# Kernel optimization log

Hardware: AMD Instinct MI355X
Metric: run time of the kernel (lower is better)

## Reference

```python
"""Two layers of a hybrid decoder trunk (Hymba-style parallel head groups: S5 diagonal state-space group + chunked gMLP spatial-gating group, squared-ReLU MLP, Gemma-3n-style per-layer input embeddings), run for a prompt group and a sample group that share all weights.

Inputs:
  x_prompt      (BATCH, SEQ, D_MODEL)              new sequences, positions 0..SEQ-1
  x_sample      (DEC_BATCH, DEC_SEQ, D_MODEL)      new tokens at positions PAST_LEN..PAST_LEN+DEC_SEQ-1
  state_ssm_re  (DEPTH, DEC_BATCH, SSM_GROUPS, SSM_STATE)  real part of S5 state after PAST_LEN tokens
  state_ssm_im  (DEPTH, DEC_BATCH, SSM_GROUPS, SSM_STATE)  imaginary part
  p_prompt      (DEPTH, BATCH, SEQ, PLE_DIM)       per-layer input embeddings, prompt group
  p_sample      (DEPTH, DEC_BATCH, DEC_SEQ, PLE_DIM) per-layer input embeddings, sample group
  followed by the weights (leading DEPTH axis where per-layer).

Returns the tuple
  (y_prompt      (BATCH, SEQ, D_MODEL),
   y_sample      (DEC_BATCH, DEC_SEQ, D_MODEL),
   ssm_re_prompt (DEPTH, BATCH, SSM_GROUPS, SSM_STATE)    final S5 state of the prompt sequences (real),
   ssm_im_prompt (DEPTH, BATCH, SSM_GROUPS, SSM_STATE)    (imaginary),
   ssm_re_sample (DEPTH, DEC_BATCH, SSM_GROUPS, SSM_STATE) updated S5 state of the sample sequences (real),
   ssm_im_sample (DEPTH, DEC_BATCH, SSM_GROUPS, SSM_STATE) (imaginary),
   v_sample      (DEPTH, DEC_BATCH, DEC_SEQ, GMLP_WIDTH)   normalised gMLP v rows of the new, still open chunk)
"""
import math
import jax, jax.numpy as jnp
from jax import lax

D_MODEL = 1024
BATCH = 8
SEQ = 2048
DEPTH = 2
DEC_BATCH = 128
DEC_SEQ = 4

MIX_WIDTH = D_MODEL
SSM_WIDTH = MIX_WIDTH // 2
GMLP_WIDTH = MIX_WIDTH - SSM_WIDTH
SSM_GROUP = 16
SSM_GROUPS = SSM_WIDTH // SSM_GROUP
SSM_STATE = 64
CHUNK = 128
GMLP_HEADS = 4
GMLP_HEAD_DIM = GMLP_WIDTH // GMLP_HEADS
PLE_DIM = 256
D_FF = 4 * D_MODEL
IN_WIDTH = SSM_WIDTH + 2 * GMLP_WIDTH
EPS = 1e-6
DT_MIN = 1e-3
DT_MAX = 1e-1
LAM_RE_MAX = -1e-4


def rmsnorm(x, g):
    xf = x.astype(jnp.float32)
    r = lax.rsqrt(jnp.mean(xf * xf, axis=-1, keepdims=True) + EPS)
    return (xf * r * g.astype(jnp.float32)).astype(x.dtype)


def layernorm(x, g, b):
    xf = x.astype(jnp.float32)
    mu = jnp.mean(xf, axis=-1, keepdims=True)
    xc = xf - mu
    r = lax.rsqrt(jnp.mean(xc * xc, axis=-1, keepdims=True) + EPS)
    return (xc * r * g.astype(jnp.float32) + b.astype(jnp.float32)).astype(x.dtype)


def _combine(e1, e2):
    a1r, a1i, b1r, b1i = e1
    a2r, a2i, b2r, b2i = e2
    return (a2r * a1r - a2i * a1i,
            a2r * a1i + a2i * a1r,
            a2r * b1r - a2i * b1i + b2r,
            a2r * b1i + a2i * b1r + b2i)


def s5_scan(u, h0_re, h0_im, lam_re, lam_im, log_dt, b_re, b_im, c_re, c_im, d_skip):
    """S5 diagonal SSM. u: (N, L, SSM_WIDTH); h0: (N, G, P). Returns y (N, L, SSM_WIDTH) and final state."""
    f32 = jnp.float32
    lr = jnp.minimum(lam_re.astype(f32), LAM_RE_MAX)
    li = lam_im.astype(f32)
    dt = jnp.exp(log_dt.astype(f32))[:, None]
    mag = jnp.exp(lr * dt)
    abr = mag * jnp.cos(li * dt)
    abi = mag * jnp.sin(li * dt)
    den = lr * lr + li * li
    nr = abr - 1.0
    ni = abi
    qr = (nr * lr + ni * li) / den
    qi = (ni * lr - nr * li) / den
    br = b_re.astype(f32)
    bi = b_im.astype(f32)
    bbr = qr[..., None] * br - qi[..., None] * bi
    bbi = qr[..., None] * bi + qi[..., None] * br
    n, seq_len, _ = u.shape
    ug = u.astype(f32).reshape(n, seq_len, SSM_GROUPS, SSM_GROUP)
    bur = jnp.einsum('nlgh,gph->nlgp', ug, bbr)
    bui = jnp.einsum('nlgh,gph->nlgp', ug, bbi)
    ar = jnp.broadcast_to(abr, bur.shape)
    ai = jnp.broadcast_to(abi, bur.shape)
    acr, aci, hr, hi = lax.associative_scan(_combine, (ar, ai, bur, bui), axis=1)
    h0r = h0_re.astype(f32)[:, None]
    h0i = h0_im.astype(f32)[:, None]
    hr = hr + acr * h0r - aci * h0i
    hi = hi + acr * h0i + aci * h0r
    y = (jnp.einsum('nlgp,ghp->nlgh', hr, c_re.astype(f32))
         - jnp.einsum('nlgp,ghp->nlgh', hi, c_im.astype(f32)))
    y = y.reshape(n, seq_len, SSM_WIDTH) + d_skip.astype(f32) * u.astype(f32)
    return y.astype(u.dtype), hr[:, -1], hi[:, -1]


def chunk_mix(v, w_s, b_s):
    """Causal gMLP spatial projection within 128-position chunks. v: (N, L, GMLP_WIDTH); chunks start at position 0 of v."""
    n, seq_len, _ = v.shape
    pad = (-seq_len) % CHUNK
    vp = jnp.pad(v, ((0, 0), (0, pad), (0, 0)))
    nc = (seq_len + pad) // CHUNK
    vr = vp.reshape(n, nc, CHUNK, GMLP_HEADS, GMLP_HEAD_DIM)
    mask = jnp.tril(jnp.ones((CHUNK, CHUNK), dtype=bool))
    w = jnp.where(mask[None], w_s, jnp.zeros_like(w_s))
    out = jnp.einsum('hts,ncshd->ncthd', w, vr) + b_s.T[None, None, :, :, None]
    return out.reshape(n, nc * CHUNK, GMLP_WIDTH)[:, :seq_len]


def block(h, p_i, h0r, h0i, w, i):
    a = rmsnorm(h, w['g_mix'][i])
    z = a @ w['w_in'][i]
    u_s = z[..., :SSM_WIDTH]
    zg = jax.nn.gelu(z[..., SSM_WIDTH:])
    u_g = zg[..., :GMLP_WIDTH]
    v_g = zg[..., GMLP_WIDTH:]
    y_s, hr, hi = s5_scan(u_s, h0r, h0i, w['lam_re'][i], w['lam_im'][i], w['log_dt'][i],
                          w['b_re'][i], w['b_im'][i], w['c_re'][i], w['c_im'][i], w['d_skip'][i])
    y_s = jax.nn.gelu(y_s)
    y_s = y_s * jax.nn.sigmoid(y_s @ w['w_glu'][i] + w['b_glu'][i])
    v_n = layernorm(v_g, w['g_v'][i], w['b_v'][i])
    y_g = u_g * chunk_mix(v_n, w['w_s'][i], w['b_s'][i])
    y = jnp.concatenate([rmsnorm(y_s, w['g_out_s'][i]), rmsnorm(y_g, w['g_out_g'][i])], axis=-1)
    h = h + y @ w['w_out'][i]
    f = rmsnorm(h, w['g_ffn'][i])
    h = h + jnp.square(jax.nn.relu(f @ w['w_up'][i])) @ w['w_down'][i]
    gate = jax.nn.sigmoid(rmsnorm(h, w['g_ple'][i]) @ w['w_ple_gate'][i])
    h = h + gate * (p_i @ w['w_ple'][i])
    return h, hr, hi, v_n


def setup_inputs(seed: int = 0) -> dict:
    key = jax.random.key(seed)
    ks = iter(jax.random.split(key, 40))
    f32 = jnp.float32

    def nrm(shape, scale):
        return jax.random.normal(next(ks), shape, f32) * scale

    n_idx = jnp.arange(SSM_STATE, dtype=f32)
    inp = {}
    inp['x_prompt'] = nrm((BATCH, SEQ, D_MODEL), 1.0)
    inp['x_sample'] = nrm((DEC_BATCH, DEC_SEQ, D_MODEL), 1.0)
    inp['state_ssm_re'] = nrm((DEPTH, DEC_BATCH, SSM_GROUPS, SSM_STATE), 0.3)
    inp['state_ssm_im'] = nrm((DEPTH, DEC_BATCH, SSM_GROUPS, SSM_STATE), 0.3)
    inp['p_prompt'] = nrm((DEPTH, BATCH, SEQ, PLE_DIM), 1.0)
    inp['p_sample'] = nrm((DEPTH, DEC_BATCH, DEC_SEQ, PLE_DIM), 1.0)
    inp['g_mix'] = 1.0 + nrm((DEPTH, D_MODEL), 0.02)
    inp['w_in'] = nrm((DEPTH, D_MODEL, IN_WIDTH), D_MODEL ** -0.5)
    inp['lam_re'] = -0.5 + nrm((DEPTH, SSM_GROUPS, SSM_STATE), 0.01)
    inp['lam_im'] = math.pi * n_idx + nrm((DEPTH, SSM_GROUPS, SSM_STATE), 0.01)
    inp['log_dt'] = jax.random.uniform(next(ks), (DEPTH, SSM_GROUPS), f32,
                                       math.log(DT_MIN), math.log(DT_MAX))
    inp['b_re'] = nrm((DEPTH, SSM_GROUPS, SSM_STATE, SSM_GROUP), (2.0 * SSM_GROUP) ** -0.5)
    inp['b_im'] = nrm((DEPTH, SSM_GROUPS, SSM_STATE, SSM_GROUP), (2.0 * SSM_GROUP) ** -0.5)
    inp['c_re'] = nrm((DEPTH, SSM_GROUPS, SSM_GROUP, SSM_STATE), (2.0 * SSM_STATE) ** -0.5)
    inp['c_im'] = nrm((DEPTH, SSM_GROUPS, SSM_GROUP, SSM_STATE), (2.0 * SSM_STATE) ** -0.5)
    inp['d_skip'] = nrm((DEPTH, SSM_WIDTH), 1.0)
    inp['w_glu'] = nrm((DEPTH, SSM_WIDTH, SSM_WIDTH), SSM_WIDTH ** -0.5)
    inp['b_glu'] = nrm((DEPTH, SSM_WIDTH), 0.02)
    inp['g_v'] = 1.0 + nrm((DEPTH, GMLP_WIDTH), 0.02)
    inp['b_v'] = nrm((DEPTH, GMLP_WIDTH), 0.02)
    inp['w_s'] = nrm((DEPTH, GMLP_HEADS, CHUNK, CHUNK), 0.5 * CHUNK ** -0.5)
    inp['b_s'] = 1.0 + nrm((DEPTH, GMLP_HEADS, CHUNK), 0.1)
    inp['g_out_s'] = 1.0 + nrm((DEPTH, SSM_WIDTH), 0.02)
    inp['g_out_g'] = 1.0 + nrm((DEPTH, GMLP_WIDTH), 0.02)
    inp['w_out'] = nrm((DEPTH, MIX_WIDTH, D_MODEL), MIX_WIDTH ** -0.5)
    inp['g_ffn'] = 1.0 + nrm((DEPTH, D_MODEL), 0.02)
    inp['w_up'] = nrm((DEPTH, D_MODEL, D_FF), D_MODEL ** -0.5)
    inp['w_down'] = nrm((DEPTH, D_FF, D_MODEL), D_FF ** -0.5)
    inp['g_ple'] = 1.0 + nrm((DEPTH, D_MODEL), 0.02)
    inp['w_ple_gate'] = nrm((DEPTH, D_MODEL, D_MODEL), D_MODEL ** -0.5)
    inp['w_ple'] = nrm((DEPTH, PLE_DIM, D_MODEL), PLE_DIM ** -0.5)
    inp['g_final'] = 1.0 + nrm((D_MODEL,), 0.02)
    return inp


def reference(x_prompt, x_sample, state_ssm_re, state_ssm_im, p_prompt, p_sample,
              g_mix, w_in, lam_re, lam_im, log_dt, b_re, b_im, c_re, c_im, d_skip,
              w_glu, b_glu, g_v, b_v, w_s, b_s, g_out_s, g_out_g, w_out,
              g_ffn, w_up, w_down, g_ple, w_ple_gate, w_ple, g_final):
    w = dict(g_mix=g_mix, w_in=w_in, lam_re=lam_re, lam_im=lam_im, log_dt=log_dt,
             b_re=b_re, b_im=b_im, c_re=c_re, c_im=c_im, d_skip=d_skip,
             w_glu=w_glu, b_glu=b_glu, g_v=g_v, b_v=b_v, w_s=w_s, b_s=b_s,
             g_out_s=g_out_s, g_out_g=g_out_g, w_out=w_out, g_ffn=g_ffn,
             w_up=w_up, w_down=w_down, g_ple=g_ple, w_ple_gate=w_ple_gate, w_ple=w_ple)
    h_p = x_prompt
    zeros_state = jnp.zeros((BATCH, SSM_GROUPS, SSM_STATE), jnp.float32)
    re_p, im_p = [], []
    for i in range(DEPTH):
        h_p, hr, hi, _ = block(h_p, p_prompt[i], zeros_state, zeros_state, w, i)
        re_p.append(hr)
        im_p.append(hi)
    y_prompt = rmsnorm(h_p, g_final)
    h_s = x_sample
    re_s, im_s, v_s = [], [], []
    for i in range(DEPTH):
        h_s, hr, hi, v_n = block(h_s, p_sample[i], state_ssm_re[i], state_ssm_im[i], w, i)
        re_s.append(hr)
        im_s.append(hi)
        v_s.append(v_n)
    y_sample = rmsnorm(h_s, g_final)
    ssm_re_prompt = jnp.stack(re_p)
    ssm_im_prompt = jnp.stack(im_p)
    ssm_re_sample = jnp.stack(re_s)
    ssm_im_sample = jnp.stack(im_s)
    v_sample = jnp.stack(v_s)
    return (y_prompt, y_sample, ssm_re_prompt, ssm_im_prompt, ssm_re_sample, ssm_im_sample, v_sample)
```

## Files before the change

kernel.hip:

```cpp
#include <hip/hip_runtime.h>
#include <cstdio>
#include <cstdint>

namespace pg8 {
#define PG8_LAS __attribute__((address_space(3)))
typedef unsigned short bf16_t;
typedef short bf16x8 __attribute__((ext_vector_type(8)));
typedef float f32x4 __attribute__((ext_vector_type(4)));
typedef unsigned u32x4 __attribute__((ext_vector_type(4)));
constexpr int BM = 256, BK = 64, HALF = 128, HTB = HALF * BK * 2  , STAGE_BYTES = 8 * HTB, NXCD = 8, WGM = 8;
constexpr int XR_OFF = STAGE_BYTES + 9216;

__host__ __device__ __forceinline__ int lds_byte(int r, int c) { const int st = (r >> 4) * 2 + (c >> 5), rr = r & 15, cc = c & 31, ob = rr * 64 + cc * 2; return st * 1024 + (ob ^ (((ob >> 9) & 1) << 5)); }
__host__ __device__ __forceinline__ void stage_rc(int b, int& R, int& C) { const int st = b / 1024, sb = b % 1024, swz = sb ^ (((sb >> 9) & 1) << 5); R = (st >> 1) * 16 + swz / 64; C = (st & 1) * 32 + (swz % 64) / 2; }
__host__ __device__ __forceinline__ int perm32(int rho) { const int n = rho >> 4, i = rho & 15; return 8 * (i >> 2) + 4 * n + (i & 3); }

struct Unit { int pm, pn, ui; };
struct Gemm { const bf16_t* A; const bf16_t* Bt; int M, N, K; int lda = 0; int kblk = 0; int t0 = 0; const bf16_t* Ax = nullptr; int ldax = 0; };

struct StaticOrder {
    int nM, nN, nwg, G, c;
    __host__ __device__ __forceinline__ void init(int M, int N, int G_, int c_) { nM = M / BM; nN = N / BM; nwg = nM * nN; G = G_; c = c_; }
    __host__ __device__ __forceinline__ bool next(int i, Unit& u) const {
        const long L = (long)i * G + c; if (L >= nwg) return false;
        int wgid = (int)L; { const int q = nwg / NXCD, r = nwg % NXCD, xcd = wgid % NXCD, off = wgid / NXCD; wgid = (xcd < r ? xcd * (q + 1) : r * (q + 1) + (xcd - r) * q) + off; }
        const int nig = WGM * nN, gid = wgid / nig, fm = gid * WGM, gsz = (nM - fm) < WGM ? (nM - fm) : WGM;
        u.pm = fm + ((wgid % nig) % gsz); u.pn = (wgid % nig) / gsz; u.ui = i; return true;
    }
    __device__ __forceinline__ void a_ready(const Unit&) const {}
    __device__ __forceinline__ void done(const Unit&) const {}
};


#ifndef WT_STORES
#define WT_STORES 0
#endif
__device__ __forceinline__ unsigned cvt_pk_bf16(float lo, float hi) { unsigned r; asm volatile("v_cvt_pk_bf16_f32 %0, %1, %2" : "=v"(r) : "v"(lo), "v"(hi)); return r; }
typedef float f32x2 __attribute__((ext_vector_type(2)));

typedef unsigned u32x2 __attribute__((ext_vector_type(2)));
__device__ __forceinline__ void store16_wt(void* p, u32x4 v) {
#if WT_STORES
    asm volatile("global_store_dwordx4 %0, %1, off sc1\n\ts_nop 1" :: "v"(p), "v"(v) : "memory");
#else
    *(u32x4*)p = v;
#endif
}
constexpr float NORM_EPS = 1e-6f;
constexpr float LOG2E = 1.4426950408889634f;
__device__ __forceinline__ float bf_lo(unsigned w) { return __uint_as_float(w << 16); }
__device__ __forceinline__ float bf_hi(unsigned w) { return __uint_as_float(w & 0xffff0000u); }
__device__ __forceinline__ float sigmoid_f(float x) { return __builtin_amdgcn_rcpf(1.0f + __builtin_amdgcn_exp2f(-LOG2E * x)); }
__device__ __forceinline__ float gelu_tanh(float x) { const float u = 1.5957691216057308f * (x + 0.044715f * x * x * x); return x * sigmoid_f(u); }
__device__ __forceinline__ float rinv16(const float* ssq, int row, float inv_n) {
    const f32x4* p = (const f32x4*)(ssq + (size_t)row * 16);
    const f32x4 a = p[0], b = p[1], c = p[2], d = p[3];
    const float s = ((a[0] + a[1]) + (a[2] + a[3])) + ((b[0] + b[1]) + (b[2] + b[3])) + ((c[0] + c[1]) + (c[2] + c[3])) + ((d[0] + d[1]) + (d[2] + d[3]));
    return __builtin_amdgcn_rsqf(s * inv_n + NORM_EPS);
}

struct RtPre { f32x4 a, b, c, d; };
__device__ __forceinline__ RtPre rtpre_load(const float* ssq, int row) { const f32x4* p = (const f32x4*)(ssq + (size_t)row * 16); RtPre r; r.a = p[0]; r.b = p[1]; r.c = p[2]; r.d = p[3]; return r; }
__device__ __forceinline__ float rtpre_rinv(const RtPre& p, float inv_n) {
    const float s = ((p.a[0] + p.a[1]) + (p.a[2] + p.a[3])) + ((p.b[0] + p.b[1]) + (p.b[2] + p.b[3])) + ((p.c[0] + p.c[1]) + (p.c[2] + p.c[3])) + ((p.d[0] + p.d[1]) + (p.d[2] + p.d[3]));
    return __builtin_amdgcn_rsqf(s * inv_n + NORM_EPS); }
template <class Sched> __device__ __forceinline__ void rtab_hook(const Sched& S, const Unit& u0, const RtPre& pre, const float* ssq, PG8_LAS float* rt) {
    int t_ = threadIdx.x; asm volatile("" : "+v"(t_));
    if (t_ < 256) { const float r0 = rtpre_rinv(pre, 1.0f / 1024.0f); Unit u_;
        for (int i_ = 0; i_ < 8 && S.next(i_, u_); ++i_) { float r = r0; if (u_.pm != u0.pm) r = rinv16(ssq, u_.pm * 256 + t_, 1.0f / 1024.0f); rt[i_ * 256 + t_] = r; } }
}
template <int MODE> struct EpiAct {
    static constexpr bool PERM = true, AFTER_DRAIN = false, MIDSCALE = false, PREHOOK = (MODE == 0 || MODE == 1);
    bf16_t* O; int ldo; size_t seg_stride; int us_rows; const float* ssq; float* st; const bf16_t* aux; const float* bias; const PG8_LAS float* rtab;
    bf16_t* Ox = nullptr; int ldox = 0; int xrow0 = 0; RtPre pre = {};
    template <class Sched> __device__ __forceinline__ void prehook(const Sched& S, const Unit& u0) const { rtab_hook(S, u0, pre, ssq, (PG8_LAS float*)rtab); }
    __device__ __forceinline__ void xrows(const f32x4 (&ax)[2], const Unit& u, int wr, int wc, int fr, int fq) const {
        static_assert(MODE == 1 || MODE == 3, "extra rows: w_up and plain epilogues only");
        int upm = u.pm, upn = u.pn; asm volatile("" : "+s"(upm), "+s"(upn));
        const int xr = (upm >> 1) * 16 + fr, c0 = upn * BM + wr * HALF + wc * 32 + 8 * fq;
        f32x4 v0 = ax[0], v1 = ax[1];
        if (MODE == 1) { const float r = rinv16(ssq, xrow0 + xr, 1.0f / 1024.0f);
#pragma unroll
            for (int j = 0; j < 4; ++j) { const float a = fmaxf(v0[j] * r, 0.f), b = fmaxf(v1[j] * r, 0.f); v0[j] = a * a; v1[j] = b * b; } }
        u32x4 w; w.x = cvt_pk_bf16(v0[0], v0[1]); w.y = cvt_pk_bf16(v0[2], v0[3]); w.z = cvt_pk_bf16(v1[0], v1[1]); w.w = cvt_pk_bf16(v1[2], v1[3]);
        store16_wt(Ox + (size_t)xr * ldox + c0, w);
    }
    __device__ __forceinline__ void operator()(const f32x4 (&acc)[2][2][4][2], const Unit& u, int wr, int wc, int fr, int fq) const {
        int upm = u.pm, upn = u.pn; asm volatile("" : "+s"(upm), "+s"(upn));
        const int row0 = upm * BM + wr * 64 + fr;
        int seg = 0; bf16_t* base = O; int colt = upn * BM;
        if (MODE == 0) { seg = upn >> 1; base = O + (size_t)seg * seg_stride; colt = (upn & 1) * BM; }
        if (MODE == 1) { base = O + ((size_t)(upm * us_rows + upn) << 16) - (size_t)(upm * BM) * ldo; colt = 0; }
        const int col0 = colt + wc * 32 + 8 * fq;
        f32x4 bv[2][2];
#pragma unroll
        for (int bj = 0; bj < 2; ++bj)
#pragma unroll
            for (int n = 0; n < 2; ++n) bv[bj][n] = (MODE == 2) ? *(const f32x4*)(bias + col0 + bj * HALF + 4 * n) : (f32x4){0.f, 0.f, 0.f, 0.f};
        float rr[2][4];
#pragma unroll
        for (int ai = 0; ai < 2; ++ai)
#pragma unroll
            for (int m = 0; m < 4; ++m) { rr[ai][m] = 1.f; if (MODE == 0 || MODE == 1) rr[ai][m] = (u.ui < 8) ? rtab[u.ui * 256 + wr * 64 + fr + ai * HALF + m * 16] : rinv16(ssq, row0 + ai * HALF + m * 16, 1.0f / 1024.0f); }
        u32x4 yq[2][2];
        if (MODE == 2) {
#pragma unroll
            for (int bj = 0; bj < 2; ++bj) yq[0][bj] = *(const u32x4*)(aux + (size_t)row0 * 512 + col0 + bj * HALF); }
#pragma unroll
        for (int ai = 0; ai < 2; ++ai)
#pragma unroll
            for (int m = 0; m < 4; ++m) {
                const int row = row0 + ai * HALF + m * 16;
                const float r = rr[ai][m];
                float s1 = 0.f, s2 = 0.f;
                if (MODE == 2) { if (ai * 4 + m < 7) { const int gn = ai * 4 + m + 1, rown = row0 + (gn >> 2) * HALF + (gn & 3) * 16;
#pragma unroll
                    for (int bj = 0; bj < 2; ++bj) yq[gn & 1][bj] = *(const u32x4*)(aux + (size_t)rown * 512 + col0 + bj * HALF); } }
#pragma unroll
                for (int bj = 0; bj < 2; ++bj) {
                    f32x4 v0 = acc[ai][bj][m][0] * r, v1 = acc[ai][bj][m][1] * r;
                    if (MODE == 0) { if (seg != 0) {
#pragma unroll
                        for (int j = 0; j < 4; ++j) { v0[j] = gelu_tanh(v0[j]); v1[j] = gelu_tanh(v1[j]); } }
                        if (seg == 2) {
#pragma unroll
                            for (int j = 0; j < 4; ++j) { s1 += v0[j] + v1[j]; s2 += v0[j] * v0[j] + v1[j] * v1[j]; } } }
                    if (MODE == 1) {
#pragma unroll
                        for (int j = 0; j < 4; ++j) { const float a = fmaxf(v0[j], 0.f), b = fmaxf(v1[j], 0.f); v0[j] = a * a; v1[j] = b * b; } }
                    if (MODE == 2) {
                        const u32x4 yv = yq[(ai * 4 + m) & 1][bj];
                        const f32x4 b0 = bv[bj][0], b1 = bv[bj][1];
                        v0[0] = bf_lo(yv.x) * sigmoid_f(v0[0] + b0[0]); v0[1] = bf_hi(yv.x) * sigmoid_f(v0[1] + b0[1]);
                        v0[2] = bf_lo(yv.y) * sigmoid_f(v0[2] + b0[2]); v0[3] = bf_hi(yv.y) * sigmoid_f(v0[3] + b0[3]);
                        v1[0] = bf_lo(yv.z) * sigmoid_f(v1[0] + b1[0]); v1[1] = bf_hi(yv.z) * sigmoid_f(v1[1] + b1[1]);
                        v1[2] = bf_lo(yv.w) * sigmoid_f(v1[2] + b1[2]); v1[3] = bf_hi(yv.w) * sigmoid_f(v1[3] + b1[3]);
#pragma unroll
                        for (int j = 0; j < 4; ++j) s2 += v0[j] * v0[j] + v1[j] * v1[j];
                    }
                    u32x4 w; w.x = cvt_pk_bf16(v0[0], v0[1]); w.y = cvt_pk_bf16(v0[2], v0[3]); w.z = cvt_pk_bf16(v1[0], v1[1]); w.w = cvt_pk_bf16(v1[2], v1[3]);
                    if (MODE == 0 && seg == 0) { const int c = col0 + bj * HALF;
                        store16_wt(base + ((size_t)(c >> 4) * us_rows + row) * 16 + (c & 8), w); }
                    else store16_wt(base + (size_t)row * ldo + col0 + bj * HALF, w);
                }
                if (MODE == 0) { if (seg == 2) {
                    s1 += __shfl_xor(s1, 16); s1 += __shfl_xor(s1, 32); s2 += __shfl_xor(s2, 16); s2 += __shfl_xor(s2, 32);
                    if (fq == 0) { f32x2 o; o.x = s1; o.y = s2; *(f32x2*)(st + (size_t)row * 16 + ((upn & 1) * 4 + wc) * 2) = o; } } }
                if (MODE == 2) { s2 += __shfl_xor(s2, 16); s2 += __shfl_xor(s2, 32); if (fq == 0) st[(size_t)row * 8 + upn * 4 + wc] = s2; }
                asm volatile("" ::: "memory");
            }
    }
};

template <bool GATED, bool MID = false> struct EpiRes {
    static constexpr bool PREHOOK = GATED || MID;
    static constexpr bool PERM = true, AFTER_DRAIN = false, MIDSCALE = MID;
    __device__ __forceinline__ void midscale(f32x4 (&acc)[2][2][4][2], const Unit& u, int wr, int fr) const {
#pragma unroll
        for (int ai = 0; ai < 2; ++ai)
#pragma unroll
            for (int m = 0; m < 4; ++m) { const float s = rtab[u.ui * 512 + 256 + wr * 64 + fr + ai * HALF + m * 16];
#pragma unroll
                for (int bj = 0; bj < 2; ++bj)
#pragma unroll
                    for (int n = 0; n < 2; ++n) acc[ai][bj][m][n] = acc[ai][bj][m][n] * s; }
    }
    const bf16_t* hin; bf16_t* hb; float* ssq_out; const float* ssq_in; const bf16_t* pl; int dry; const PG8_LAS float* rtab; RtPre pre = {}; const float* gs = nullptr; const float* gq = nullptr; int gq_stride = 0;
    template <class Sched> __device__ __forceinline__ void prehook(const Sched& S, const Unit& u0) const {
        if constexpr (!MID) rtab_hook(S, u0, pre, ssq_in, (PG8_LAS float*)rtab);
        else { int t_ = threadIdx.x; asm volatile("" : "+v"(t_)); PG8_LAS float* rt = (PG8_LAS float*)rtab;
            if (t_ < 256) { Unit u_;
                for (int i_ = 0; i_ < 4 && S.next(i_, u_); ++i_) { f32x4 a = pre.a, b = pre.b; float q0 = pre.c[0], q1 = pre.c[1];
                    if (u_.pm != u0.pm) { const size_t row = (size_t)u_.pm * 256 + t_; a = *(const f32x4*)(gs + row * 8); b = *(const f32x4*)(gs + row * 8 + 4); q0 = gq[row]; q1 = gq[gq_stride + row]; }
                    const float rs = __builtin_amdgcn_rsqf((((a[0] + a[1]) + (a[2] + a[3])) + ((b[0] + b[1]) + (b[2] + b[3]))) * (1.0f / 512.0f) + NORM_EPS), rg = __builtin_amdgcn_rsqf((q0 + q1) * (1.0f / 512.0f) + NORM_EPS);
                    rt[i_ * 512 + t_] = rg; rt[i_ * 512 + 256 + t_] = rs * __builtin_amdgcn_rcpf(rg); } } }
    }
    __device__ __forceinline__ void operator()(const f32x4 (&acc)[2][2][4][2], const Unit& u, int wr, int wc, int fr, int fq) const {
        int upm = u.pm, upn = u.pn; asm volatile("" : "+s"(upm), "+s"(upn));
        const int row0 = upm * BM + wr * 64 + fr, col0 = upn * BM + wc * 32 + 8 * fq;
        constexpr int NPF = 2;
#pragma unroll
        for (int ai = 0; ai < 2; ++ai)
#pragma unroll
            for (int mp = 0; mp < 4 / NPF; ++mp) {
                u32x4 hv[NPF][2]; u32x4 pv[NPF][2];
#pragma unroll
                for (int mm = 0; mm < NPF; ++mm) { const int row = row0 + ai * HALF + (NPF * mp + mm) * 16;
#pragma unroll
                    for (int bj = 0; bj < 2; ++bj) { const size_t off = (size_t)row * 1024 + col0 + bj * HALF; hv[mm][bj] = *(const u32x4*)(hin + off); if (GATED) pv[mm][bj] = *(const u32x4*)(pl + off); } }
#pragma unroll
                for (int mm = 0; mm < NPF; ++mm) { const int m = NPF * mp + mm, row = row0 + ai * HALF + m * 16;
                    float r = 1.f; if (GATED) r = (u.ui < 8) ? rtab[u.ui * 256 + wr * 64 + fr + ai * HALF + m * 16] : rinv16(ssq_in, row, 1.0f / 1024.0f);
                    if (MID) r = rtab[u.ui * 512 + wr * 64 + fr + ai * HALF + m * 16];
                    float sq = 0.f;
#pragma unroll
                    for (int bj = 0; bj < 2; ++bj) { const size_t off = (size_t)row * 1024 + col0 + bj * HALF;
                        f32x4 a0 = acc[ai][bj][m][0], a1 = acc[ai][bj][m][1]; const u32x4 hq = hv[mm][bj];
                        f32x4 x0 = (f32x4){bf_lo(hq.x), bf_hi(hq.x), bf_lo(hq.y), bf_hi(hq.y)}, x1 = (f32x4){bf_lo(hq.z), bf_hi(hq.z), bf_lo(hq.w), bf_hi(hq.w)};
                        if (MID) { a0 = a0 * r; a1 = a1 * r; }
                        if (GATED) { const u32x4 p4 = pv[mm][bj];
                            a0[0] = sigmoid_f(a0[0] * r) * bf_lo(p4.x); a0[1] = sigmoid_f(a0[1] * r) * bf_hi(p4.x); a0[2] = sigmoid_f(a0[2] * r) * bf_lo(p4.y); a0[3] = sigmoid_f(a0[3] * r) * bf_hi(p4.y);
                            a1[0] = sigmoid_f(a1[0] * r) * bf_lo(p4.z); a1[1] = sigmoid_f(a1[1] * r) * bf_hi(p4.z); a1[2] = sigmoid_f(a1[2] * r) * bf_lo(p4.w); a1[3] = sigmoid_f(a1[3] * r) * bf_hi(p4.w); }
                        x0 = x0 + a0; x1 = x1 + a1;
                        u32x4 w; w.x = cvt_pk_bf16(x0[0], x0[1]); w.y = cvt_pk_bf16(x0[2], x0[3]); w.z = cvt_pk_bf16(x1[0], x1[1]); w.w = cvt_pk_bf16(x1[2], x1[3]);
                        if (!dry) *(u32x4*)(hb + off) = w; else asm volatile("" :: "v"(w.x), "v"(w.y), "v"(w.z), "v"(w.w));
                        sq += ((x0[0] * x0[0] + x0[1] * x0[1]) + (x0[2] * x0[2] + x0[3] * x0[3])) + ((x1[0] * x1[0] + x1[1] * x1[1]) + (x1[2] * x1[2] + x1[3] * x1[3])); }
                    sq += __shfl_xor(sq, 16); sq += __shfl_xor(sq, 32);
                    if (fq == 0 && !dry) ssq_out[(size_t)row * 16 + upn * 4 + wc] = sq; }
                asm volatile("" ::: "memory");
            }
    }
};
struct RevOrder : StaticOrder {
    int nr, rot;
    __device__ __forceinline__ void init_rev(int M, int N, int G_, int c_) { init(M, N, G_, c_); nr = (c < nwg) ? (nwg - c + G - 1) / G : 0; rot = (c >> 3) & 3; if (rot >= nr) rot = 0; }
    __device__ __forceinline__ bool next(int i, Unit& u) const { if (i >= nr) return false; int j = nr - 1 - i + rot; if (j >= nr) j -= nr; const bool ok = StaticOrder::next(j, u); u.ui = i; return ok; }
};
struct PanelOrder {
    int nM, c;
    __device__ __forceinline__ bool next(int i, Unit& u) const { if (c >= nM || i >= 2) return false; u.pm = c; u.pn = i; u.ui = i; return true; }
    __device__ __forceinline__ void a_ready(const Unit&) const {}
    __device__ __forceinline__ void done(const Unit&) const {}
};

template <class Epi, class Sched, bool ALIGN_EPI = false, bool SP2 = false, bool DRAIN = true, bool XR = false>
__device__ __forceinline__ void gemm_phase(PG8_LAS unsigned char* lds, const Gemm g, const Sched& S, const Epi& E) {
    int tid_ = threadIdx.x; asm volatile("" : "+v"(tid_));
    const int tid = tid_, wid = __builtin_amdgcn_readfirstlane(tid >> 6), lane = tid & 63, wr = wid >> 2, wc = wid & 3, fr = lane & 15, fq = lane >> 4;
    const int K = g.K, nt = K / BK, lda = g.lda ? g.lda : K;
    unsigned voffA[2], voffB[2];
#pragma unroll
    for (int i = 0; i < 2; ++i) { int R, C; stage_rc(tid * 16 + i * 8192, R, C); const int Rb = Epi::PERM ? ((R & ~31) + perm32(R & 31)) : R;
        voffA[i] = (unsigned)(R * lda + C) * 2u; voffB[i] = (unsigned)(Rb * K + C) * 2u; }
    const size_t kstep = (size_t)(BK * 2);
    const size_t hstep = (size_t)HALF * K * 2;
    const size_t hstepA = (size_t)HALF * lda * 2;
    const int t0 = g.t0, ntm = nt - 1;
    const size_t kblkA = g.kblk ? (size_t)g.kblk : 4 * kstep;
    const size_t tstep = 2 * hstep;
    const unsigned ldsw = (unsigned)wid * 1024u;
    const int aoff = lds_byte(wr * 64 + fr, fq * 8), boff = lds_byte(wc * 32 + fr, fq * 8);
    static_assert(!XR || SP2, "extra rows: SP2 body only");
    unsigned voffX = 0; const int aoffx = lds_byte(fr, fq * 8);
    if constexpr (XR) { int R, C; stage_rc(wid * 256 + (lane & 15) * 16, R, C); voffX = (unsigned)(R * g.ldax + C) * 2u; }
    const size_t xstep = (size_t)16 * (XR ? g.ldax : 0) * 2;
#define PG8_KOA(x) ((size_t)((((x) + t0) & ntm) >> 2) * kblkA + (size_t)((((x) + t0) & ntm) & 3) * kstep)
#define PG8_KOB(x) ((size_t)(((x) + t0) & ntm) * kstep)
#define PG8_KOX(x) ((size_t)(((x) + t0) & ntm) * kstep)
#define PG8_STAGEX(b, gbase) do { if constexpr (XR) { if (lane < 16) __builtin_amdgcn_global_load_lds((const unsigned*)((const char*)(gbase) + voffX), (PG8_LAS unsigned*)(lds + XR_OFF + (b) * 2048 + wid * 256), 16, 0, 0); } } while (0)
#define PG8_LDX(b) do { if constexpr (XR) { _Pragma("unroll") for (int k = 0; k < 2; ++k) Ax_[k] = *(const PG8_LAS bf16x8*)(lds + XR_OFF + (b) * 2048 + aoffx + k * 1024); } } while (0)
#define PG8_MMAX_(Bt) do { _Pragma("unroll") for (int n = 0; n < 2; ++n) _Pragma("unroll") for (int k = 0; k < 2; ++k) accx[n] = __builtin_amdgcn_mfma_f32_16x16x32_bf16(Bt[n][k], Ax_[k], accx[n], 0, 0, 0); } while (0)
#define PG8_MMAX() do { if constexpr (XR) { if (hasx) { if (wr == 0) PG8_MMAX_(B0); else PG8_MMAX_(B1); } } } while (0)
#define PG8_WAIT_LOOP() do { if constexpr (XR) PG8_WAIT_V(9); else PG8_WAIT_V(8); } while (0)
#define PG8_SA(b, h) (((b) * 2 + (h)) * HTB)
#define PG8_SB(b, h) ((4 + (b) * 2 + (h)) * HTB)
#define PG8_STAGE(bufoff, gbase, voff) do { _Pragma("unroll") for (int _i = 0; _i < 2; ++_i) \
        __builtin_amdgcn_global_load_lds((const unsigned*)((const char*)(gbase) + (voff)[_i]), (PG8_LAS unsigned*)(lds + (bufoff) + ldsw + _i * 8192), 16, 0, 0); } while (0)
#define PG8_LDA(dst, b, h) do { _Pragma("unroll") for (int m = 0; m < 4; ++m) _Pragma("unroll") for (int k = 0; k < 2; ++k) dst[m][k] = *(const PG8_LAS bf16x8*)(lds + PG8_SA(b, h) + aoff + m * 2048 + k * 1024); } while (0)
#define PG8_LDB(dst, b, h) do { _Pragma("unroll") for (int n = 0; n < 2; ++n) _Pragma("unroll") for (int k = 0; k < 2; ++k) dst[n][k] = *(const PG8_LAS bf16x8*)(lds + PG8_SB(b, h) + boff + n * 2048 + k * 1024); } while (0)
#define PG8_MMA(ai, bj, At, Bt) do { __builtin_amdgcn_s_setprio(1); _Pragma("unroll") for (int m = 0; m < 4; ++m) _Pragma("unroll") for (int n = 0; n < 2; ++n) _Pragma("unroll") for (int k = 0; k < 2; ++k) \
        acc[ai][bj][m][n] = __builtin_amdgcn_mfma_f32_16x16x32_bf16(Bt[n][k], At[m][k], acc[ai][bj][m][n], 0, 0, 0); __builtin_amdgcn_s_setprio(0); } while (0)
#define PG8_WAIT_V(n) asm volatile("s_waitcnt vmcnt(" #n ")" ::: "memory")
#define PG8_WAIT_L(n) asm volatile("s_waitcnt lgkmcnt(" #n ")" ::: "memory")
#define PG8_BAR __builtin_amdgcn_s_barrier()
#define PG8_SCHED __builtin_amdgcn_sched_barrier(0)
    Unit cur, nxt; int ui = 0;
    if (!S.next(0, cur)) return;
    f32x4 acc[2][2][4][2];
#pragma unroll
    for (int a = 0; a < 2; ++a)
#pragma unroll
        for (int b = 0; b < 2; ++b)
#pragma unroll
            for (int m = 0; m < 4; ++m)
#pragma unroll
                for (int n = 0; n < 2; ++n) acc[a][b][m][n] = (f32x4){0.f, 0.f, 0.f, 0.f};
    bf16x8 At[4][2], B0[2][2], B1[2][2];
    f32x4 accx[2] = {(f32x4){0.f, 0.f, 0.f, 0.f}, (f32x4){0.f, 0.f, 0.f, 0.f}}; bf16x8 Ax_[2]; const int xnh = (g.N / BM) >> 1; bool hasx = XR && (((cur.pm & 1) == 0) == (cur.pn < xnh));
    const char* cX = XR ? (const char*)g.Ax + (size_t)(cur.pm >> 1) * xstep : nullptr;
    const char* cA = (const char*)g.A + (size_t)cur.pm * tstep; const char* cB = (const char*)g.Bt + (size_t)cur.pn * tstep;
    const size_t kx0 = PG8_KOX(0);
    const size_t ka0 = PG8_KOA(0), kb0 = PG8_KOB(0);
    S.a_ready(cur);
    if constexpr (SP2) {
        PG8_STAGE(PG8_SB(0, 0), cB + kb0, voffB); PG8_STAGE(PG8_SB(0, 1), cB + kb0 + hstep, voffB); PG8_STAGE(PG8_SA(0, 0), cA + ka0, voffA); PG8_STAGEX(0, cX + kx0); PG8_STAGE(PG8_SA(0, 1), cA + ka0 + hstepA, voffA);
        PG8_STAGE(PG8_SB(1, 0), cB + kb0 + kstep, voffB); PG8_STAGE(PG8_SA(1, 0), cA + ka0 + kstep, voffA); PG8_STAGE(PG8_SB(1, 1), cB + kb0 + hstep + kstep, voffB); PG8_STAGEX(1, cX + kx0 + kstep);
        if constexpr (Epi::PREHOOK) E.prehook(S, cur);
        if (wr == 1) PG8_BAR;
        if constexpr (XR) PG8_WAIT_V(9); else PG8_WAIT_V(8);
        PG8_BAR;
        if constexpr (XR) PG8_WAIT_V(7); else PG8_WAIT_V(6);
        PG8_BAR;
    } else {
        PG8_STAGE(PG8_SB(0, 0), cB + kb0, voffB); PG8_STAGE(PG8_SA(0, 0), cA + ka0, voffA); PG8_STAGE(PG8_SB(0, 1), cB + kb0 + hstep, voffB); PG8_STAGE(PG8_SA(0, 1), cA + ka0 + hstepA, voffA);
        if (wr == 1) PG8_BAR;
        PG8_WAIT_V(4); PG8_BAR;
        PG8_STAGE(PG8_SB(1, 0), cB + kb0 + kstep, voffB); PG8_STAGE(PG8_SA(1, 0), cA + ka0 + kstep, voffA); PG8_STAGE(PG8_SB(1, 1), cB + kb0 + hstep + kstep, voffB);
        PG8_WAIT_V(6); PG8_BAR;
    }
    for (;;) {
        const bool has_next = S.next(ui + 1, nxt);
        const char* nA = has_next ? (const char*)g.A + (size_t)nxt.pm * tstep : cA; const char* nB = has_next ? (const char*)g.Bt + (size_t)nxt.pn * tstep : cB;
        const char* nX = (XR && has_next) ? (const char*)g.Ax + (size_t)(nxt.pm >> 1) * xstep : cX;
        for (int t = 0; t < nt; t += 2) {
            if constexpr (Epi::MIDSCALE) { if (t == (nt >> 1)) E.midscale(acc, cur, wr, fr); }
            const bool last = (t == nt - 2);
            const char* a1 = cA + PG8_KOA(t) + kstep;
            const char* a2 = last ? nA + ka0 : cA + PG8_KOA(t + 2); const char* b2 = last ? nB + kb0 : cB + PG8_KOB(t + 2);
            const char* x2 = XR ? (last ? nX + kx0 : cX + PG8_KOX(t + 2)) : nullptr; const char* x3 = XR ? x2 + kstep : nullptr;
            const char* a3 = a2 + kstep; const char* b3 = b2 + kstep;
            if (last && has_next) S.a_ready(nxt);
            if constexpr (SP2) {
            PG8_LDB(B0, 0, 0); PG8_LDB(B1, 0, 1); PG8_SCHED; PG8_LDA(At, 0, 0); PG8_LDX(0); PG8_STAGE(PG8_SA(1, 1), a1 + hstepA, voffA);
            PG8_WAIT_LOOP(); PG8_WAIT_L(0); PG8_BAR; PG8_MMA(0, 0, At, B0); PG8_MMA(0, 1, At, B1); PG8_MMAX(); PG8_BAR; PG8_SCHED;
            PG8_LDA(At, 0, 1); PG8_STAGE(PG8_SB(0, 0), b2, voffB); PG8_STAGE(PG8_SB(0, 1), b2 + hstep, voffB); PG8_STAGE(PG8_SA(0, 0), a2, voffA); PG8_STAGEX(0, x2);
            PG8_WAIT_LOOP(); PG8_WAIT_L(0); PG8_BAR; PG8_MMA(1, 0, At, B0); PG8_MMA(1, 1, At, B1); PG8_BAR; PG8_SCHED;
            PG8_LDB(B0, 1, 0); PG8_LDB(B1, 1, 1); PG8_SCHED; PG8_LDA(At, 1, 0); PG8_LDX(1); PG8_STAGE(PG8_SA(0, 1), a2 + hstepA, voffA);
            PG8_WAIT_LOOP(); PG8_WAIT_L(0); PG8_BAR; PG8_MMA(0, 0, At, B0); PG8_MMA(0, 1, At, B1); PG8_MMAX(); PG8_BAR; PG8_SCHED;
            PG8_LDA(At, 1, 1); PG8_STAGE(PG8_SB(1, 0), b3, voffB); PG8_STAGE(PG8_SB(1, 1), b3 + hstep, voffB); PG8_STAGE(PG8_SA(1, 0), a3, voffA); PG8_STAGEX(1, x3);
            PG8_WAIT_LOOP(); PG8_WAIT_L(0); PG8_BAR; PG8_MMA(1, 0, At, B0); PG8_MMA(1, 1, At, B1); PG8_BAR; PG8_SCHED;
            } else {
            PG8_LDB(B0, 0, 0); PG8_SCHED; PG8_LDA(At, 0, 0); PG8_STAGE(PG8_SA(1, 1), a1 + hstepA, voffA);
            PG8_WAIT_L(8); PG8_BAR; PG8_WAIT_L(0); PG8_MMA(0, 0, At, B0); PG8_BAR; PG8_SCHED;
            PG8_LDB(B1, 0, 1); PG8_STAGE(PG8_SB(0, 0), b2, voffB);
            PG8_BAR; PG8_WAIT_L(0); PG8_MMA(0, 1, At, B1); PG8_BAR;
            PG8_LDA(At, 0, 1); PG8_STAGE(PG8_SA(0, 0), a2, voffA);
            PG8_BAR; PG8_WAIT_L(0); PG8_MMA(1, 0, At, B0); PG8_BAR; PG8_SCHED;
            PG8_STAGE(PG8_SB(0, 1), b2 + hstep, voffB);
            PG8_WAIT_V(6); PG8_BAR; PG8_MMA(1, 1, At, B1); PG8_BAR;
            PG8_LDB(B0, 1, 0); PG8_SCHED; PG8_LDA(At, 1, 0); PG8_STAGE(PG8_SA(0, 1), a2 + hstepA, voffA);
            PG8_WAIT_L(8); PG8_BAR; PG8_WAIT_L(0); PG8_MMA(0, 0, At, B0); PG8_BAR; PG8_SCHED;
            PG8_LDB(B1, 1, 1); PG8_STAGE(PG8_SB(1, 0), b3, voffB);
            PG8_BAR; PG8_WAIT_L(0); PG8_MMA(0, 1, At, B1); PG8_BAR;
            PG8_LDA(At, 1, 1); PG8_STAGE(PG8_SA(1, 0), a3, voffA);
            PG8_BAR; PG8_WAIT_L(0); PG8_MMA(1, 0, At, B0); PG8_BAR; PG8_SCHED;
            PG8_STAGE(PG8_SB(1, 1), b3 + hstep, voffB);
            PG8_WAIT_V(6); PG8_BAR; PG8_MMA(1, 1, At, B1); PG8_BAR;
            }
        }
        if constexpr (ALIGN_EPI) { if (wr == 0) PG8_BAR; }
        if constexpr (!Epi::AFTER_DRAIN) { E(acc, cur, wr, wc, fr, fq); if constexpr (XR) { if (hasx) E.xrows(accx, cur, wr, wc, fr, fq); } S.done(cur); }
        if (!has_next) break;
#pragma unroll
        for (int a = 0; a < 2; ++a)
#pragma unroll
            for (int b = 0; b < 2; ++b)
#pragma unroll
                for (int m = 0; m < 4; ++m)
#pragma unroll
                    for (int n = 0; n < 2; ++n) acc[a][b][m][n] = (f32x4){0.f, 0.f, 0.f, 0.f};
        cur = nxt; cA = nA; cB = nB; ++ui;
        if constexpr (XR) { cX = nX; hasx = (((cur.pm & 1) == 0) == (cur.pn < xnh)); accx[0] = (f32x4){0.f, 0.f, 0.f, 0.f}; accx[1] = (f32x4){0.f, 0.f, 0.f, 0.f}; }
        if constexpr (ALIGN_EPI) { if (wr == 1) PG8_BAR; }
    }
    if constexpr (DRAIN) PG8_WAIT_V(0);
    if constexpr (!ALIGN_EPI) { if (wr == 0) PG8_BAR; }
    if constexpr (DRAIN) PG8_BAR;
    if constexpr (Epi::AFTER_DRAIN) { E.fused(acc, cur, wr, wc, fr, fq, lds, wid, lane); S.done(cur); }
#undef PG8_KOA
#undef PG8_KOX
#undef PG8_STAGEX
#undef PG8_LDX
#undef PG8_MMAX_
#undef PG8_MMAX
#undef PG8_WAIT_LOOP
#undef PG8_KOB
#undef PG8_SA
#undef PG8_SB
#undef PG8_STAGE
#undef PG8_LDA
#undef PG8_LDB
#undef PG8_MMA
#undef PG8_WAIT_V
#undef PG8_WAIT_L
#undef PG8_BAR
#undef PG8_SCHED
}
}

#ifndef PHMASK
#define PHMASK 0x1ff
#endif
#define PHON(k) (((PHMASK) >> (k)) & 1)
#ifndef PG8_SP2
#define PG8_SP2 true
#endif
#ifndef PG8_ALIGN
#define PG8_ALIGN true
#endif

constexpr int NWAVES = 8;
constexpr int NPH = 16;
#ifndef MK_N_LAUNCHES
#define MK_N_LAUNCHES 1
#endif
constexpr int N_LAUNCHES = MK_N_LAUNCHES;

constexpr int DM = 1024, NBATCH = 8, SEQ = 2048, DEPTH = 2, DECB = 128, DECS = 4;
constexpr int MP = NBATCH * SEQ, MS = DECB * DECS, M = MP + MS;
constexpr int SSMW = 512, GMW = 512, NG = 32, GC = 16, NP = 64, CHUNK = 128, NH = 4, HDIM = 128, PLE = 256, FF = 4096, INW = 1536;
enum In { I_XP = 0, I_XS, I_STRE, I_STIM, I_PP, I_PS, I_GMIX, I_WIN, I_LRE, I_LIM, I_LDT, I_BRE, I_BIM, I_CRE, I_CIM, I_DSK, I_WGLU, I_BGLU, I_GV, I_BV, I_WS, I_BS,
          I_GOS, I_GOG, I_WOUT, I_GFFN, I_WUP, I_WDN, I_GPLE, I_WPG, I_WPLE, I_GFIN, N_IN };
constexpr size_t O_Y = 0, O_REP = (size_t)M * DM, O_IMP = O_REP + 32768, O_RES = O_IMP + 32768, O_IMS = O_RES + 524288, O_VS = O_IMS + 524288, O_END = O_VS + 524288;

constexpr size_t MiB = 1u << 20, KiB = 1u << 10;
constexpr size_t WS_CTL = 0, CTL_ZERO_BYTES = 1 * MiB;
constexpr size_t WS_W = 1 * MiB, W_LAYER = 24 * MiB;
constexpr size_t WO_IN = 0, WO_GLU = 3 * MiB, WO_OUT = 3 * MiB + 512 * KiB, WO_UP = 5 * MiB + 512 * KiB, WO_DN = 13 * MiB + 512 * KiB, WO_PG = 21 * MiB + 512 * KiB, WO_PLE = 23 * MiB + 512 * KiB;
constexpr size_t WS_HB = 49 * MiB;
constexpr size_t WS_PL = 82 * MiB;
constexpr size_t WS_SSQ0 = 115 * MiB, WS_SSQ1 = WS_SSQ0 + 1088 * KiB;
constexpr size_t WS_VST = WS_SSQ1 + 1088 * KiB;
constexpr size_t WS_GS = WS_VST + 1088 * KiB;
constexpr size_t WS_TB = WS_GS + 512 * KiB;
constexpr size_t WS_WSM = WS_TB + 576 * KiB;
constexpr size_t WS_LPOW = WS_WSM + 256 * KiB;
constexpr size_t WS_GQ = WS_LPOW + 1088 * KiB;
constexpr size_t WS_WSUM = WS_GQ + 128 * KiB;
constexpr size_t WS_OVL = 122 * MiB;
constexpr size_t OV_US = 0, OV_UG = 16 * MiB + 512 * KiB, OV_VG = 33 * MiB, OV_YS = 49 * MiB + 512 * KiB, OV_YCAT = 66 * MiB, OV_PB = 99 * MiB;
constexpr size_t OV_FT = 108 * MiB, OV_WT = 109 * MiB, OV_GT = 113 * MiB;
constexpr size_t WS_END = WS_OVL + 132 * MiB;
static_assert(WS_WSUM + 4 * KiB <= WS_OVL && OV_GT + 4 * MiB <= 132 * MiB && WS_END <= 256 * MiB && OV_PB + (size_t)M * PLE * 2 <= 132 * MiB && (size_t)M * FF * 2 <= 132 * MiB, "d_ws map");
constexpr int S5T = 32, S5NC = SEQ / S5T;
constexpr int TB_LAYER = 4096 + 2 * 32768;
constexpr int CW_BAR = 4096;

constexpr int RING_BYTES = 131072, LDSCTL_OFF = RING_BYTES, MISC_OFF = LDSCTL_OFF + 320, RT_OFF = LDSCTL_OFF + 1024, LDS_BYTES = 147456;
static_assert(RT_OFF + 8192 <= LDS_BYTES, "LDS map");
static_assert(pg8::XR_OFF == RT_OFF + 8192 && pg8::XR_OFF + 4096 <= LDS_BYTES && pg8::STAGE_BYTES == RING_BYTES, "LDS map: extra-row strip slots");

#define GAS __attribute__((address_space(1)))
#define LAS __attribute__((address_space(3)))
typedef unsigned short bf16;
typedef unsigned v4u __attribute__((ext_vector_type(4)));
typedef unsigned v2u __attribute__((ext_vector_type(2)));
typedef float f32x4 __attribute__((ext_vector_type(4)));
typedef float f32x2 __attribute__((ext_vector_type(2)));
typedef short bf16x8 __attribute__((ext_vector_type(8)));
typedef GAS unsigned gu32;
#define RLX_AGENT __ATOMIC_RELAXED, __HIP_MEMORY_SCOPE_AGENT
#define LDS_WAIT() asm volatile("s_waitcnt lgkmcnt(0)" ::: "memory")
#define VM_WAIT() asm volatile("s_waitcnt vmcnt(0)" ::: "memory")
__device__ __forceinline__ unsigned f2bf(float f) { unsigned u = __builtin_bit_cast(unsigned, f); return (u + 0x7fffu + ((u >> 16) & 1u)) >> 16; }
__device__ __forceinline__ unsigned pk2(float lo, float hi) { unsigned r; asm("v_cvt_pk_bf16_f32 %0, %1, %2" : "=v"(r) : "v"(lo), "v"(hi)); return r; }
__device__ __forceinline__ float bflo(unsigned w) { return __uint_as_float(w << 16); }
__device__ __forceinline__ float bfhi(unsigned w) { return __uint_as_float(w & 0xffff0000u); }
__device__ __forceinline__ float bf1(bf16 h) { return __uint_as_float((unsigned)h << 16); }
using pg8::sigmoid_f; using pg8::gelu_tanh; using pg8::rinv16; using pg8::NORM_EPS;

#define XB_TMO      128
#define XB_XCNT(j)  (256  + 64 * (j))
#define XB_XSUB(j)  (1280 + 64 * (j))
#define XB_XGEN(j)  (2304 + 64 * (j))
#define XB_TOP      3328
#define XB_TOPGEN   3392
#define XCD_BAR_WORDS 3456
#define XB_SPIN_CAP (1u << 18)

__device__ __forceinline__ unsigned xb_ld(unsigned* p)              { return __hip_atomic_load(p, __ATOMIC_RELAXED, __HIP_MEMORY_SCOPE_AGENT); }
__device__ __forceinline__ unsigned xb_add(unsigned* p, unsigned v) { return __hip_atomic_fetch_add(p, v, __ATOMIC_RELAXED, __HIP_MEMORY_SCOPE_AGENT); }
__device__ __forceinline__ unsigned xb_xcc_id() { return (unsigned)__builtin_amdgcn_s_getreg((3 << 11) | 20) & 0xFu; }
#define XB_SPIN(cond, bar) do { unsigned _sp = 0; while (cond) { __builtin_amdgcn_s_sleep(1); \
    if ((++_sp & 255u) == 0u) { if (xb_ld(&(bar)[XB_TMO])) break; if (_sp > XB_SPIN_CAP) { atomicAdd(&(bar)[XB_TMO], 1u); break; } } } } while (0)

struct XcdBarrier {
    unsigned* bar; unsigned x;
    volatile LAS unsigned* st;
};

__device__ __forceinline__ XcdBarrier xcd_barrier_post(unsigned* bar, volatile LAS unsigned* st) {
    XcdBarrier b; b.bar = bar; b.x = xb_xcc_id(); b.st = st;
    if (threadIdx.x == 0) (void)xb_add(&bar[XB_XCNT(b.x)], 1u);
    return b;
}
__device__ __forceinline__ void xcd_barrier_complete(unsigned* bar, unsigned x, unsigned& nloc, unsigned& nx) {
    const unsigned G = gridDim.x * gridDim.y * gridDim.z;
    unsigned sum, cnt, mine, sp = 0u;
    for (;;) {
        sum = 0u; cnt = 0u; mine = 0u;
#pragma unroll
        for (unsigned j = 0; j < 16; ++j) { const unsigned c = xb_ld(&bar[XB_XCNT(j)]); sum += c; cnt += (c > 0u) ? 1u : 0u; mine = (j == x) ? c : mine; }
        if (sum == G) break;
        __builtin_amdgcn_s_sleep(1);
        if ((++sp & 255u) == 0u) { if (xb_ld(&bar[XB_TMO])) break; if (sp > XB_SPIN_CAP) { atomicAdd(&bar[XB_TMO], 1u); break; } }
    }
    nloc = mine > 0u ? mine : 1u; nx = cnt > 0u ? cnt : 1u;
}

__device__ __forceinline__ void xcd_barrier(const XcdBarrier& b) {
    asm volatile("s_waitcnt vmcnt(0)" ::: "memory");
    __syncthreads();
    if (threadIdx.x == 0) {
        unsigned* bar = b.bar;
        __builtin_amdgcn_s_waitcnt(0);
        unsigned nloc = b.st[0], nx = b.st[1];
        if (nloc == 0u) { xcd_barrier_complete(bar, b.x, nloc, nx); b.st[0] = nloc; b.st[1] = nx; }
        const unsigned old = xb_add(&bar[XB_XSUB(b.x)], 1u);
        const unsigned gen = old / nloc;
        if (old + 1u == (gen + 1u) * nloc) {
            __builtin_amdgcn_fence(__ATOMIC_RELEASE, "agent");
            asm volatile("s_waitcnt vmcnt(0)" ::: "memory");
            const unsigned og = xb_add(&bar[XB_TOP], 1u);
            const unsigned tg = og / nx;
            if (og + 1u == (tg + 1u) * nx) xb_add(&bar[XB_TOPGEN], 1u);
            else XB_SPIN(xb_ld(&bar[XB_TOPGEN]) == tg, bar);
            __builtin_amdgcn_fence(__ATOMIC_ACQUIRE, "agent");
            xb_add(&bar[XB_XGEN(b.x)], 1u);
            asm volatile("s_waitcnt vmcnt(0)" ::: "memory");
        } else {
            XB_SPIN(xb_ld(&bar[XB_XGEN(b.x)]) == gen, bar);
            __builtin_amdgcn_fence(__ATOMIC_ACQUIRE, "agent");
            asm volatile("s_waitcnt vmcnt(0)" ::: "memory");
        }
    }
    __syncthreads();
}


__device__ __forceinline__ int opq(int x) { asm volatile("" : "+s"(x)); return x; }
__device__ __forceinline__ float wave_sum(float v) {
#pragma unroll
    for (int o = 1; o < 64; o <<= 1) v += __shfl_xor(v, o);
    return v;
}
__device__ __forceinline__ void dsincos(double x, double& s, double& c) {
    const double k = __builtin_rint(x * 0.63661977236758134308);
    double r = __builtin_fma(-k, 1.57079632679489655800e+00, x);
    r = __builtin_fma(-k, 6.12323399573676603587e-17, r);
    const int q = (int)k & 3;
    const double z = r * r;
    double sp = -1.0 / 1307674368000.0; sp = sp * z + 1.0 / 6227020800.0; sp = sp * z - 1.0 / 39916800.0; sp = sp * z + 1.0 / 362880.0; sp = sp * z - 1.0 / 5040.0; sp = sp * z + 1.0 / 120.0; sp = sp * z - 1.0 / 6.0; sp = sp * z + 1.0; sp = sp * r;
    double cp = -1.0 / 87178291200.0; cp = cp * z + 1.0 / 479001600.0; cp = cp * z - 1.0 / 3628800.0; cp = cp * z + 1.0 / 40320.0; cp = cp * z - 1.0 / 720.0; cp = cp * z + 1.0 / 24.0; cp = cp * z - 0.5; cp = cp * z + 1.0;
    s = (q == 0) ? sp : (q == 1) ? cp : (q == 2) ? -sp : -cp;
    c = (q == 0) ? cp : (q == 1) ? -sp : (q == 2) ? -cp : sp;
}
__device__ __forceinline__ double dexp(double x) {
    const double k = __builtin_rint(x * 1.44269504088896338700e+00);
    double r = __builtin_fma(-k, 6.93147180369123816490e-01, x);
    r = __builtin_fma(-k, 1.90821492927058770002e-10, r);
    double p = 1.0 / 6227020800.0;
    p = p * r + 1.0 / 479001600.0; p = p * r + 1.0 / 39916800.0; p = p * r + 1.0 / 3628800.0; p = p * r + 1.0 / 362880.0; p = p * r + 1.0 / 40320.0; p = p * r + 1.0 / 5040.0;
    p = p * r + 1.0 / 720.0; p = p * r + 1.0 / 120.0; p = p * r + 1.0 / 24.0; p = p * r + 1.0 / 6.0; p = p * r + 0.5; p = p * r + 1.0; p = p * r + 1.0;
    const long long bits = ((long long)((int)k + 1023)) << 52;
    return p * __builtin_bit_cast(double, bits);
}

struct TItem { const float* W; bf16* WT; const float* gs; int K, N, k0, n0; };
__device__ __forceinline__ void p0_t_load(const TItem& t, int lane, f32x4 (&v)[8]) {
#pragma unroll
    for (int i = 0; i < 8; ++i) v[i] = *(const f32x4*)(t.W + (size_t)(t.k0 + 8 * i + (lane >> 3)) * t.N + t.n0 + 4 * (lane & 7));
}
__device__ __forceinline__ void p0_t_finish(const TItem& t, int lane, const f32x4 (&v)[8], LAS float* scr) {
#pragma unroll
    for (int i = 0; i < 8; ++i) { const int kk = 8 * i + (lane >> 3); f32x4 x = v[i]; if (t.gs) x = x * t.gs[t.k0 + kk]; LAS float* d = scr + kk * 33 + 4 * (lane & 7); d[0] = x[0]; d[1] = x[1]; d[2] = x[2]; d[3] = x[3]; }
    LDS_WAIT(); asm volatile("" ::: "memory");
    const int c = lane & 7;
#pragma unroll
    for (int j = 0; j < 4; ++j) { const int n = (lane >> 3) + 8 * j; const LAS float* s = scr + (8 * c) * 33 + n;
        v4u o; o.x = pk2(s[0 * 33], s[1 * 33]); o.y = pk2(s[2 * 33], s[3 * 33]); o.z = pk2(s[4 * 33], s[5 * 33]); o.w = pk2(s[6 * 33], s[7 * 33]);
        *(GAS v4u*)(t.WT + (size_t)(t.n0 + n) * t.K + t.k0 + 8 * c) = o; }
    LDS_WAIT(); asm volatile("" ::: "memory");
}
struct Args { const float* in[N_IN]; float* out; unsigned char* ws; int ph_lo, ph_hi, li, pad; };

constexpr int P0_I_IN = 16 * 48, P0_I_GLU = 8 * 16, P0_I_OUT = 16 * 32, P0_I_UP = 16 * 128, P0_I_DN = 64 * 32, P0_I_PG = 16 * 32, P0_I_PLE = 4 * 32, P0_I_LAYER = P0_I_IN + P0_I_GLU + P0_I_OUT + P0_I_UP + P0_I_DN + P0_I_PG + P0_I_PLE;
__device__ __forceinline__ void p0_convert(const Args& args, LAS unsigned char* lds, int lane, int wave, int gw, int NGW, int it_lo, int it_hi) {
    unsigned char* ws = args.ws;
    LAS float* scr = (LAS float*)(lds + wave * 16384);
    constexpr int I_IN = P0_I_IN, I_GLU = P0_I_GLU, I_OUT = P0_I_OUT, I_UP = P0_I_UP, I_DN = P0_I_DN, I_PG = P0_I_PG, I_LAYER = P0_I_LAYER;
    auto item = [&](int it, TItem& t) {
        const int L = it / I_LAYER; int r = it % I_LAYER; unsigned char* wl = ws + WS_W + (size_t)L * W_LAYER; int nblk;
        if (r < I_IN) { t.W = args.in[I_WIN] + (size_t)L * DM * INW; t.K = DM; t.N = INW; t.WT = (bf16*)(wl + WO_IN); t.gs = args.in[I_GMIX] + L * DM; }
        else if ((r -= I_IN) < I_GLU) { t.W = args.in[I_WGLU] + (size_t)L * SSMW * SSMW; t.K = SSMW; t.N = SSMW; t.WT = (bf16*)(wl + WO_GLU); t.gs = nullptr; }
        else if ((r -= I_GLU) < I_OUT) { t.W = args.in[I_WOUT] + (size_t)L * DM * DM; t.K = DM; t.N = DM; t.WT = (bf16*)(wl + WO_OUT); t.gs = (r / 32 < 8) ? args.in[I_GOS] + L * SSMW : args.in[I_GOG] + L * GMW - SSMW; }
        else if ((r -= I_OUT) < I_UP) { t.W = args.in[I_WUP] + (size_t)L * DM * FF; t.K = DM; t.N = FF; t.WT = (bf16*)(wl + WO_UP); t.gs = args.in[I_GFFN] + L * DM; }
        else if ((r -= I_UP) < I_DN) { t.W = args.in[I_WDN] + (size_t)L * FF * DM; t.K = FF; t.N = DM; t.WT = (bf16*)(wl + WO_DN); t.gs = nullptr; }
        else if ((r -= I_DN) < I_PG) { t.W = args.in[I_WPG] + (size_t)L * DM * DM; t.K = DM; t.N = DM; t.WT = (bf16*)(wl + WO_PG); t.gs = args.in[I_GPLE] + L * DM; }
        else { r -= I_PG; t.W = args.in[I_WPLE] + (size_t)L * PLE * DM; t.K = PLE; t.N = DM; t.WT = (bf16*)(wl + WO_PLE); t.gs = nullptr; }
        nblk = t.N / 32; t.k0 = 64 * (r / nblk); t.n0 = 32 * (r % nblk);
    };
    for (int it = it_lo + gw; it < it_hi; it += 2 * NGW) {
        TItem ta, tb2; f32x4 va[8], vb[8]; const bool two = it + NGW < it_hi;
        item(it, ta); p0_t_load(ta, lane, va);
        if (two) { item(it + NGW, tb2); p0_t_load(tb2, lane, vb); }
        p0_t_finish(ta, lane, va, scr);
        if (two) p0_t_finish(tb2, lane, vb, scr);
    }
}
__device__ __forceinline__ void p0_prologue(const Args& args, LAS unsigned char* lds, int tid, int lane, int wave, int bx, int G) {
    unsigned char* ws = args.ws;
    const int gw = bx * NWAVES + wave, NGW = G * NWAVES;
    const int gt = bx * (NWAVES * 64) + tid, NGT = G * NWAVES * 64;
    p0_convert(args, lds, lane, wave, gw, NGW, 0, P0_I_IN);
    {
        bf16* hb = (bf16*)(ws + WS_HB); float* ssq = (float*)(ws + WS_SSQ0);
        for (int m0 = gw; m0 < M; m0 += 3 * NGW) {
            f32x4 v[3][4];
#pragma unroll
            for (int q = 0; q < 3; ++q) { const int m = m0 + q * NGW; if (m < M) { const float* src = (m < MP) ? args.in[I_XP] + (size_t)m * DM : args.in[I_XS] + (size_t)(m - MP) * DM;
                const GAS f32x4* xr = (const GAS f32x4*)src + 2 * lane;
#pragma unroll
                for (int j = 0; j < 2; ++j) { v[q][2 * j] = xr[128 * j]; v[q][2 * j + 1] = xr[128 * j + 1]; } } }
#pragma unroll
            for (int q = 0; q < 3; ++q) { const int m = m0 + q * NGW; if (m < M) { GAS v4u* br = (GAS v4u*)(hb + (size_t)m * DM) + lane; float s = 0.f;
#pragma unroll
                for (int j = 0; j < 2; ++j) { const f32x4 x = v[q][2 * j], y = v[q][2 * j + 1]; v4u o; o.x = pk2(x[0], x[1]); o.y = pk2(x[2], x[3]); o.z = pk2(y[0], y[1]); o.w = pk2(y[2], y[3]); br[64 * j] = o;
                    s += ((x[0] * x[0] + x[1] * x[1]) + (x[2] * x[2] + x[3] * x[3])) + ((y[0] * y[0] + y[1] * y[1]) + (y[2] * y[2] + y[3] * y[3])); }
                s = wave_sum(s);
                if (lane < 16) ssq[(size_t)m * 16 + lane] = (lane == 0) ? s : 0.f; } }
        }
    }
    if (gt < DEPTH * NG * NP) {
        const int L = gt >> 11, gp = gt & 2047, g = gp >> 6;
        float* tb = (float*)(ws + WS_TB) + (size_t)L * TB_LAYER;
        double lr = (double)args.in[I_LRE][L * 2048 + gp]; lr = lr < -1e-4 ? lr : -1e-4;
        const double li = (double)args.in[I_LIM][L * 2048 + gp];
        const double dt = dexp((double)args.in[I_LDT][L * NG + g]);
        const double mag = dexp(lr * dt); double sn, cs; dsincos(li * dt, sn, cs);
        const double abr = mag * cs, abi = mag * sn, den = lr * lr + li * li, nr = abr - 1.0, ni = abi;
        const double qr = (nr * lr + ni * li) / den, qi = (ni * lr - nr * li) / den;
        tb[gp] = (float)abr; tb[2048 + gp] = (float)abi;
        const float* bre = args.in[I_BRE] + ((size_t)L * 2048 + gp) * GC; const float* bim = args.in[I_BIM] + ((size_t)L * 2048 + gp) * GC;
#pragma unroll
        for (int h = 0; h < GC; ++h) { const double br = (double)bre[h], bi = (double)bim[h];
            tb[4096 + gp * GC + h] = (float)(qr * br - qi * bi); tb[4096 + 32768 + gp * GC + h] = (float)(qr * bi + qi * br); }
    }
    for (int e = gt; e < DEPTH * NG * NP * (S5T + 1); e += NGT) {
        const int d = e % (S5T + 1), lgp = e / (S5T + 1), p = lgp & 63, lg = lgp >> 6;
        double lr = (double)args.in[I_LRE][lgp]; lr = lr < -1e-4 ? lr : -1e-4; const double li = (double)args.in[I_LIM][lgp];
        const double dt = dexp((double)args.in[I_LDT][lg]);
        const double md = dexp(lr * dt * (double)d); double sd, cd; dsincos(li * dt * (double)d, sd, cd);
        float* lp = (float*)(ws + WS_LPOW) + (((size_t)lg * (S5T + 1) + d) * NP + p) * 2; lp[0] = (float)(md * cd); lp[1] = (float)(md * sd);
    }
    {
        bf16* wsm = (bf16*)(ws + WS_WSM); const float* w_s = args.in[I_WS];
        for (int e = gt; e < DEPTH * NH * CHUNK * CHUNK; e += NGT) { const int s = e & 127, t = (e >> 7) & 127; wsm[e] = (s <= t) ? (bf16)f2bf(w_s[e]) : (bf16)0; }
        float* wsum = (float*)(ws + WS_WSUM);
        for (int e = gw; e < DEPTH * NH * CHUNK; e += NGW) { const int t = e & 127;
            const float a0 = (lane <= t) ? bf1((bf16)f2bf(w_s[(size_t)e * CHUNK + lane])) : 0.f, a1 = (lane + 64 <= t) ? bf1((bf16)f2bf(w_s[(size_t)e * CHUNK + 64 + lane])) : 0.f;
            const float a = wave_sum(a0 + a1); if (lane == 0) wsum[e] = a; }
    }
}

__device__ __forceinline__ void s5_sample_wave(int lane, int b, int g, const float* tb, const float* cre, const float* cim, const float* dsk,
                                               const bf16* US, bf16* YS, const float* st_re, const float* st_im, float* out_re, float* out_im) {
    const int p = lane, gp = g * 64 + p;
    const float ar = tb[gp], ai = tb[2048 + gp];
    float bbr[16], bbi[16], cr[16], ci[16];
#pragma unroll
    for (int q = 0; q < 4; ++q) { const f32x4 a = *(const f32x4*)(tb + 4096 + gp * 16 + 4 * q), c = *(const f32x4*)(tb + 4096 + 32768 + gp * 16 + 4 * q);
#pragma unroll
        for (int j = 0; j < 4; ++j) { bbr[4 * q + j] = a[j]; bbi[4 * q + j] = c[j]; } }
#pragma unroll
    for (int h = 0; h < 16; ++h) { cr[h] = cre[(size_t)(g * 16 + h) * 64 + p]; ci[h] = cim[(size_t)(g * 16 + h) * 64 + p]; }
    float hr = st_re[(size_t)(b * NG + g) * NP + p], hi = st_im[(size_t)(b * NG + g) * NP + p];
    const int ho = ((lane >> 5) & 1) * 8 + ((lane >> 4) & 1) * 4 + ((lane >> 3) & 1) * 2 + ((lane >> 2) & 1);
    const bf16* up0 = US + ((size_t)g * M + MP + (size_t)b * DECS) * 16;
    v4u qa[DECS], qb[DECS]; float uho[DECS];
#pragma unroll
    for (int j = 0; j < DECS; ++j) { qa[j] = *(const v4u*)(up0 + 16 * j); qb[j] = *(const v4u*)(up0 + 16 * j + 8); uho[j] = bf1(up0[16 * j + ho]); }
    const float dkh = dsk[g * 16 + ho];
#pragma unroll
    for (int j = 0; j < DECS; ++j) {
        const size_t row = (size_t)MP + b * DECS + j;
        const v4u q0 = qa[j], q1 = qb[j];
        float u[16];
        u[0] = bflo(q0.x); u[1] = bfhi(q0.x); u[2] = bflo(q0.y); u[3] = bfhi(q0.y); u[4] = bflo(q0.z); u[5] = bfhi(q0.z); u[6] = bflo(q0.w); u[7] = bfhi(q0.w);
        u[8] = bflo(q1.x); u[9] = bfhi(q1.x); u[10] = bflo(q1.y); u[11] = bfhi(q1.y); u[12] = bflo(q1.z); u[13] = bfhi(q1.z); u[14] = bflo(q1.w); u[15] = bfhi(q1.w);
        float br = 0.f, bi = 0.f;
#pragma unroll
        for (int h = 0; h < 16; ++h) { br += bbr[h] * u[h]; bi += bbi[h] * u[h]; }
        const float nr = ar * hr - ai * hi + br, ni = ar * hi + ai * hr + bi; hr = nr; hi = ni;
        float v8[8], v4[4], v2[2], v1;
#pragma unroll
        for (int h = 0; h < 8; ++h) { const float lo = cr[h] * hr - ci[h] * hi, hi8 = cr[h + 8] * hr - ci[h + 8] * hi; const bool up5 = (lane & 32) != 0;
            const float keep = up5 ? hi8 : lo, send = up5 ? lo : hi8; v8[h] = keep + __shfl_xor(send, 32); }
#pragma unroll
        for (int h = 0; h < 4; ++h) { const bool b = (lane & 16) != 0; const float keep = b ? v8[h + 4] : v8[h], send = b ? v8[h] : v8[h + 4]; v4[h] = keep + __shfl_xor(send, 16); }
#pragma unroll
        for (int h = 0; h < 2; ++h) { const bool b = (lane & 8) != 0; const float keep = b ? v4[h + 2] : v4[h], send = b ? v4[h] : v4[h + 2]; v2[h] = keep + __shfl_xor(send, 8); }
        { const bool b = (lane & 4) != 0; const float keep = b ? v2[1] : v2[0], send = b ? v2[0] : v2[1]; v1 = keep + __shfl_xor(send, 4); }
        v1 += __shfl_xor(v1, 2); v1 += __shfl_xor(v1, 1);
        const float yv = v1 + dkh * uho[j];
        if ((lane & 3) == 0) YS[row * SSMW + g * 16 + ho] = (bf16)f2bf(gelu_tanh(yv));
    }
    out_re[(size_t)(b * NG + g) * NP + p] = hr; out_im[(size_t)(b * NG + g) * NP + p] = hi;
}

__device__ __forceinline__ void s5_build_tables(int vt, int NV, const float* tb, const float* lpow, const float* cre, const float* cim, bf16* FT, bf16* WT, bf16* GT) {
    const float* bbr = tb + 4096; const float* bbi = tb + 4096 + 32768;
    const float* abr = tb; const float* abi = tb + 2048;
    for (int e = vt; e < NG * GC * GC * 8; e += NV) {
        const int p8 = e & 7, hi = (e >> 3) & 15, ho = (e >> 7) & 15, g = e >> 11;
        float kd[S5T];
#pragma unroll
        for (int d = 0; d < S5T; ++d) kd[d] = 0.f;
        float ca[8], cb[8], ba[8], bb[8], la[8], lb[8];
#pragma unroll
        for (int q = 0; q < 8; ++q) { const int p = 8 * p8 + q; ca[q] = cre[(size_t)(g * GC + ho) * NP + p]; cb[q] = cim[(size_t)(g * GC + ho) * NP + p];
            ba[q] = bbr[(size_t)(g * NP + p) * GC + hi]; bb[q] = bbi[(size_t)(g * NP + p) * GC + hi]; la[q] = abr[g * NP + p]; lb[q] = abi[g * NP + p]; }
#pragma unroll
        for (int q = 0; q < 8; ++q) { const float lr = la[q], li = lb[q]; float zr = ca[q] * ba[q] - cb[q] * bb[q], zi = ca[q] * bb[q] + cb[q] * ba[q];
#pragma unroll
            for (int d = 0; d < S5T; ++d) { kd[d] += zr; const float nr = zr * lr - zi * li, ni = zr * li + zi * lr; zr = nr; zi = ni; } }
        bf16* fg = FT + (size_t)g * S5T * 512;
#pragma unroll
        for (int d = 0; d < S5T; ++d) { float v = kd[d]; v += __shfl_xor(v, 1); v += __shfl_xor(v, 2); v += __shfl_xor(v, 4);
            if (p8 == (d & 7)) { const bf16 w = (bf16)f2bf(v);
                fg[(size_t)d * 512 + (ho + 16 * (hi >> 3)) * 8 + (hi & 7)] = w;
                if (d + 1 < S5T) fg[(size_t)(d + 1) * 512 + (ho + 16 * (2 + (hi >> 3))) * 8 + (hi & 7)] = w;
                if (d == 0) fg[(ho + 16 * (2 + (hi >> 3))) * 8 + (hi & 7)] = (bf16)0; } }
    }
    for (int e0 = vt; e0 < NG * 8 * 16 * 64; e0 += 4 * NV) {
        f32x2 lq[4]; f32x4 br[4][2], bi[4][2];
#pragma unroll
        for (int u = 0; u < 4; ++u) { const int e = e0 + u * NV; if (e < NG * 8 * 16 * 64) { const int lane = e & 63, ks = (e >> 6) & 15, nb = (e >> 10) & 7, g = e >> 13, fr = lane & 15, fq = lane >> 4;
            const int p = (16 * nb + fr) >> 1, s = 2 * ks + (fq >> 1);
            lq[u] = *(const f32x2*)(lpow + (((size_t)g * (S5T + 1) + (S5T - 1 - s)) * NP + p) * 2);
            const f32x4* b0 = (const f32x4*)(bbr + (size_t)(g * NP + p) * GC + 8 * (fq & 1)); const f32x4* b1 = (const f32x4*)(bbi + (size_t)(g * NP + p) * GC + 8 * (fq & 1));
            br[u][0] = b0[0]; br[u][1] = b0[1]; bi[u][0] = b1[0]; bi[u][1] = b1[1]; } }
#pragma unroll
        for (int u = 0; u < 4; ++u) { const int e = e0 + u * NV; if (e < NG * 8 * 16 * 64) { const bool im = (e & 1) != 0;
            const float lr = lq[u].x, li = lq[u].y; float z[8];
#pragma unroll
            for (int j = 0; j < 8; ++j) { const float b_r = br[u][j >> 2][j & 3], b_i = bi[u][j >> 2][j & 3]; z[j] = im ? (lr * b_i + li * b_r) : (lr * b_r - li * b_i); }
            v4u o; o.x = pk2(z[0], z[1]); o.y = pk2(z[2], z[3]); o.z = pk2(z[4], z[5]); o.w = pk2(z[6], z[7]);
            *(v4u*)(WT + (size_t)e * 8) = o; } }
    }
    for (int e0 = vt; e0 < NG * S5T * 4 * 64; e0 += 4 * NV) {
        f32x4 lp[4][2], cr[4], ci[4];
#pragma unroll
        for (int u = 0; u < 4; ++u) { const int e = e0 + u * NV; if (e < NG * S5T * 4 * 64) { const int lane = e & 63, kk = (e >> 6) & 3, tau = (e >> 8) & 31, g = e >> 13, fr = lane & 15, fq = lane >> 4;
            const int p0 = 16 * kk + 4 * fq;
            const f32x4* l4 = (const f32x4*)(lpow + (((size_t)g * (S5T + 1) + (tau + 1)) * NP + p0) * 2); lp[u][0] = l4[0]; lp[u][1] = l4[1];
            cr[u] = *(const f32x4*)(cre + (size_t)(g * GC + fr) * NP + p0); ci[u] = *(const f32x4*)(cim + (size_t)(g * GC + fr) * NP + p0); } }
#pragma unroll
        for (int u = 0; u < 4; ++u) { const int e = e0 + u * NV; if (e < NG * S5T * 4 * 64) { float z[8];
#pragma unroll
            for (int q = 0; q < 4; ++q) { const float lr = lp[u][q >> 1][2 * (q & 1)], li = lp[u][q >> 1][2 * (q & 1) + 1], a = cr[u][q], b = ci[u][q]; z[2 * q] = a * lr - b * li; z[2 * q + 1] = -(a * li + b * lr); }
            v4u o; o.x = pk2(z[0], z[1]); o.y = pk2(z[2], z[3]); o.z = pk2(z[4], z[5]); o.w = pk2(z[6], z[7]);
            *(v4u*)(GT + (size_t)e * 8) = o; } }
    }
}
__device__ __forceinline__ void s5_prompt_item_mfma(LAS unsigned char* lds, int tid0, int lane0, int wave, int n, int g, const bf16* USg, const bf16* FTg, const bf16* WTg, const bf16* GTg,
                                                    const float* ltp, const float* dsk, bf16* YS, float* out_re, float* out_im) {
    constexpr int U_OFF = 0, R2_OFF = 64 * 1056, HP_OFF = R2_OFF + 64 * 132 * 4;
#define S5_LAUNDER() int tid_ = tid0, lane_ = lane0; asm volatile("" : "+v"(tid_), "+v"(lane_)); const int tid = tid_, lane = lane_, fr = lane & 15, fq = lane >> 4; (void)tid; (void)fr; (void)fq
    { S5_LAUNDER(); const bf16* usrc = USg + ((size_t)g * M + (size_t)n * SEQ) * 16;
#pragma unroll
      for (int it = 0; it < 8; ++it) { const int q = tid + 512 * it, token = q >> 1, half = q & 1; const v4u v = *(const v4u*)(usrc + (size_t)token * 16 + 8 * half);
          *(LAS v4u*)(lds + U_OFF + (token >> 5) * 1056 + (token & 31) * 32 + 16 * half) = v; } }
    bf16x8 wa[16];
    { S5_LAUNDER();
#pragma unroll
    for (int ks = 0; ks < 16; ++ks) wa[ks] = *(const bf16x8*)(WTg + ((size_t)(wave * 16 + ks) * 64 + lane) * 8);
    }
    __syncthreads();
    {   S5_LAUNDER();
        f32x4 accS[4];
#pragma unroll
        for (int cb = 0; cb < 4; ++cb) accS[cb] = (f32x4){0.f, 0.f, 0.f, 0.f};
#pragma unroll
        for (int ks = 0; ks < 16; ++ks) {
#pragma unroll
            for (int cb = 0; cb < 4; ++cb) { const bf16x8 b = *(const LAS bf16x8*)(lds + U_OFF + (16 * cb + fr) * 1056 + (2 * ks + (fq >> 1)) * 32 + 16 * (fq & 1));
                accS[cb] = __builtin_amdgcn_mfma_f32_16x16x32_bf16(wa[ks], b, accS[cb], 0, 0, 0); }
            if (ks & 1) asm volatile("" ::: "memory"); }
#pragma unroll
        for (int cb = 0; cb < 4; ++cb) *(LAS f32x4*)(lds + R2_OFF + ((16 * cb + fr) * 132 + 16 * wave + 4 * fq) * 4) = accS[cb];
    }
    __syncthreads();
    { S5_LAUNDER(); if (tid < 64) {
        const int p = tid; const float lr = ltp[2 * p], li = ltp[2 * p + 1]; float hr = 0.f, hi = 0.f;
#pragma unroll 8
        for (int c = 0; c < S5NC; ++c) { *(LAS unsigned*)(lds + HP_OFF + c * 272 + 4 * p) = pk2(hr, hi);
            const f32x2 sv = *(const LAS f32x2*)(lds + R2_OFF + (c * 132 + 2 * p) * 4);
            const float nr = lr * hr - li * hi + sv.x, ni = lr * hi + li * hr + sv.y; hr = nr; hi = ni; }
        out_re[p] = hr; out_im[p] = hi;
    } }
    __syncthreads();
    S5_LAUNDER();
#pragma unroll
    for (int it = 0; it < 4; ++it) { const int q = tid + 512 * it; *(LAS v4u*)(lds + R2_OFF + q * 16) = *(const v4u*)(FTg + (size_t)q * 8); }
    const int tau0 = wave, tau1 = 15 - wave, tau2 = 16 + wave, tau3 = 31 - wave;
    bf16x8 ga[4][4];
#pragma unroll
    for (int kk = 0; kk < 4; ++kk) { ga[0][kk] = *(const bf16x8*)(GTg + ((size_t)(tau0 * 4 + kk) * 64 + lane) * 8); ga[1][kk] = *(const bf16x8*)(GTg + ((size_t)(tau1 * 4 + kk) * 64 + lane) * 8);
                                     ga[2][kk] = *(const bf16x8*)(GTg + ((size_t)(tau2 * 4 + kk) * 64 + lane) * 8); ga[3][kk] = *(const bf16x8*)(GTg + ((size_t)(tau3 * 4 + kk) * 64 + lane) * 8); }
    const f32x4 dk = *(const f32x4*)(dsk + 4 * fq);
    __syncthreads();
#pragma unroll
    for (int j = 0; j < 4; ++j) {
        const int tau = (j == 0) ? tau0 : (j == 1) ? tau1 : (j == 2) ? tau2 : tau3;
        f32x4 acc[4];
#pragma unroll
        for (int cb = 0; cb < 4; ++cb) acc[cb] = (f32x4){0.f, 0.f, 0.f, 0.f};
#pragma unroll 1
        for (int ks = 0; ks <= (tau >> 1); ++ks) { const bf16x8 fa = *(const LAS bf16x8*)(lds + R2_OFF + ((tau - 2 * ks) * 64 + lane) * 16);
#pragma unroll
            for (int cb = 0; cb < 4; ++cb) { const bf16x8 ub = *(const LAS bf16x8*)(lds + U_OFF + (16 * cb + fr) * 1056 + (2 * ks + (fq >> 1)) * 32 + 16 * (fq & 1));
                acc[cb] = __builtin_amdgcn_mfma_f32_16x16x32_bf16(fa, ub, acc[cb], 0, 0, 0); } }
#pragma unroll
        for (int kk = 0; kk < 4; ++kk)
#pragma unroll
            for (int cb = 0; cb < 4; ++cb) { const bf16x8 hb = *(const LAS bf16x8*)(lds + HP_OFF + (16 * cb + fr) * 272 + 64 * kk + 16 * fq);
                acc[cb] = __builtin_amdgcn_mfma_f32_16x16x32_bf16(ga[j][kk], hb, acc[cb], 0, 0, 0); }
#pragma unroll
        for (int cb = 0; cb < 4; ++cb) { const int tok = (16 * cb + fr) * S5T + tau;
            const v2u uu = *(const LAS v2u*)(lds + U_OFF + (16 * cb + fr) * 1056 + tau * 32 + 8 * fq);
            const float y0 = gelu_tanh(acc[cb][0] + dk[0] * bflo(uu.x)), y1 = gelu_tanh(acc[cb][1] + dk[1] * bfhi(uu.x)), y2 = gelu_tanh(acc[cb][2] + dk[2] * bflo(uu.y)), y3 = gelu_tanh(acc[cb][3] + dk[3] * bfhi(uu.y));
            v2u o; o.x = pk2(y0, y1); o.y = pk2(y2, y3);
            *(v2u*)(YS + ((size_t)n * SEQ + tok) * SSMW + g * 16 + 4 * fq) = o; }
    }
    __syncthreads();
#undef S5_LAUNDER
}
__device__ __forceinline__ void gmlp_prompt_item(LAS unsigned char* lds, int tid, int lane, int wave, size_t row0, const bf16* VG, const bf16* UG, const float* VST,
                                                 const bf16* wsm, const float* wsums, const float* g_v, const float* b_v, const float* b_s, bf16* YCAT, float* GQ, int h0) {
    LAS bf16* vT = (LAS bf16*)lds;
    LAS float* mu = (LAS float*)(lds + 128 * 136 * 2);
    LAS float* rs = mu + 128;
    LAS float* red = rs + 128;
    const int fr = lane & 15, fq = lane >> 4;
    if (tid < 128) { const f32x4* q = (const f32x4*)(VST + (row0 + tid) * 16); const f32x4 a = q[0], b = q[1], c = q[2], d = q[3];
        const float s1 = (a[0] + a[2]) + (b[0] + b[2]) + (c[0] + c[2]) + (d[0] + d[2]), s2 = (a[1] + a[3]) + (b[1] + b[3]) + (c[1] + c[3]) + (d[1] + d[3]);
        const float m = s1 * (1.0f / 512.0f); float var = s2 * (1.0f / 512.0f) - m * m; var = var > 0.f ? var : 0.f;
        mu[tid] = m; rs[tid] = __builtin_amdgcn_rsqf(var + NORM_EPS); }
    __syncthreads();
    float sq[8];
#pragma unroll
    for (int i = 0; i < 8; ++i) sq[i] = 0.f;
    v4u vq[4]; v2u uqn[8]; float biasn[8];
#pragma unroll
    for (int it = 0; it < 4; ++it) { const int piece = tid + 512 * it; vq[it] = *(const v4u*)(VG + (row0 + (piece & 127)) * GMW + h0 * 128 + 8 * (piece >> 7)); }
#pragma unroll
    for (int tb = 0; tb < 8; ++tb) { uqn[tb] = *(const v2u*)(UG + (row0 + 16 * tb + fr) * GMW + h0 * 128 + 16 * wave + 4 * fq); biasn[tb] = b_s[h0 * 128 + 16 * tb + fr]; }
#pragma unroll 1
    for (int h = h0; h < h0 + 2; ++h) {
#pragma unroll
        for (int it = 0; it < 4; ++it) { const int piece = tid + 512 * it, s = piece & 127, c0 = 8 * (piece >> 7);
            const v4u q = vq[it];
            const float m = mu[s], r = rs[s];
            LAS bf16* d = vT + c0 * 136 + s;
            const unsigned p0 = pk2((bflo(q.x) - m) * r, (bfhi(q.x) - m) * r), p1 = pk2((bflo(q.y) - m) * r, (bfhi(q.y) - m) * r), p2 = pk2((bflo(q.z) - m) * r, (bfhi(q.z) - m) * r), p3 = pk2((bflo(q.w) - m) * r, (bfhi(q.w) - m) * r);
            d[0 * 136] = (bf16)p0; d[1 * 136] = (bf16)(p0 >> 16); d[2 * 136] = (bf16)p1; d[3 * 136] = (bf16)(p1 >> 16);
            d[4 * 136] = (bf16)p2; d[5 * 136] = (bf16)(p2 >> 16); d[6 * 136] = (bf16)p3; d[7 * 136] = (bf16)(p3 >> 16); }
        v2u uq[8]; float bias[8];
#pragma unroll
        for (int tb = 0; tb < 8; ++tb) { uq[tb] = uqn[tb]; bias[tb] = biasn[tb]; }
        if (h == h0) {
#pragma unroll
            for (int it = 0; it < 4; ++it) { const int piece = tid + 512 * it; vq[it] = *(const v4u*)(VG + (row0 + (piece & 127)) * GMW + (h + 1) * 128 + 8 * (piece >> 7)); }
#pragma unroll
            for (int tb = 0; tb < 8; ++tb) { uqn[tb] = *(const v2u*)(UG + (row0 + 16 * tb + fr) * GMW + (h + 1) * 128 + 16 * wave + 4 * fq); biasn[tb] = b_s[(h + 1) * 128 + 16 * tb + fr]; } }
        __syncthreads();
        bf16x8 a[4];
#pragma unroll
        for (int ks = 0; ks < 4; ++ks) a[ks] = *(const LAS bf16x8*)(vT + (16 * wave + fr) * 136 + 32 * ks + 8 * fq);
        const f32x4 gc = *(const f32x4*)(g_v + h * 128 + 16 * wave + 4 * fq), bc = *(const f32x4*)(b_v + h * 128 + 16 * wave + 4 * fq);
#pragma unroll
        for (int tb = 0; tb < 8; ++tb) {
            f32x4 acc = (f32x4){0.f, 0.f, 0.f, 0.f};
#pragma unroll
            for (int ks = 0; ks <= (tb >> 1); ++ks) { const bf16x8 b = *(const bf16x8*)(wsm + (size_t)(h * 128 + 16 * tb + fr) * 128 + 32 * ks + 8 * fq);
                acc = __builtin_amdgcn_mfma_f32_16x16x32_bf16(a[ks], b, acc, 0, 0, 0); }
            const int t = 16 * tb + fr;
            const float wsum = wsums[h * 128 + t];
            f32x4 y; y[0] = bflo(uq[tb].x) * (gc[0] * acc[0] + bc[0] * wsum + bias[tb]); y[1] = bfhi(uq[tb].x) * (gc[1] * acc[1] + bc[1] * wsum + bias[tb]);
            y[2] = bflo(uq[tb].y) * (gc[2] * acc[2] + bc[2] * wsum + bias[tb]); y[3] = bfhi(uq[tb].y) * (gc[3] * acc[3] + bc[3] * wsum + bias[tb]);
            sq[tb] += (y[0] * y[0] + y[1] * y[1]) + (y[2] * y[2] + y[3] * y[3]);
            v2u o; o.x = pk2(y[0], y[1]); o.y = pk2(y[2], y[3]);
            *(v2u*)(YCAT + (row0 + t) * DM + 512 + h * 128 + 16 * wave + 4 * fq) = o;
        }
        __syncthreads();
    }
#pragma unroll
    for (int tb = 0; tb < 8; ++tb) { float s = sq[tb]; s += __shfl_xor(s, 16); s += __shfl_xor(s, 32); if (fq == 0) red[wave * 128 + 16 * tb + fr] = s; }
    __syncthreads();
    if (tid < 128) { float tot = 0.f;
#pragma unroll
        for (int w = 0; w < 8; ++w) tot += red[w * 128 + tid];
        GQ[row0 + tid] = tot; }
    __syncthreads();
}
__device__ __forceinline__ void gmlp_sample_item(LAS unsigned char* lds, int tid, int lane, int wave, int b, const bf16* VG, const bf16* UG,
                                                 const float* w_s, const float* g_v, const float* b_v, const float* b_s, bf16* YCAT, float* vs_out) {
    LAS float* red = (LAS float*)lds;
    const int c = tid, h = c >> 7;
    const size_t row0 = (size_t)MP + b * DECS;
    float vv[4], vn[4], y[4];
    const float gv = g_v[c], bv = b_v[c];
#pragma unroll
    for (int j = 0; j < 4; ++j) { vv[j] = bf1(VG[(row0 + j) * GMW + c]); const float s1 = wave_sum(vv[j]), s2 = wave_sum(vv[j] * vv[j]); if (lane == 0) { red[wave * 8 + 2 * j] = s1; red[wave * 8 + 2 * j + 1] = s2; } }
    __syncthreads();
#pragma unroll
    for (int j = 0; j < 4; ++j) { float s1 = 0.f, s2 = 0.f;
#pragma unroll
        for (int w = 0; w < 8; ++w) { s1 += red[w * 8 + 2 * j]; s2 += red[w * 8 + 2 * j + 1]; }
        const float m = s1 * (1.0f / 512.0f); float var = s2 * (1.0f / 512.0f) - m * m; var = var > 0.f ? var : 0.f;
        vn[j] = (vv[j] - m) * __builtin_amdgcn_rsqf(var + NORM_EPS) * gv + bv;
        vs_out[((size_t)b * DECS + j) * GMW + c] = vn[j]; }
    __syncthreads();
#pragma unroll
    for (int t = 0; t < 4; ++t) { float mix = b_s[h * CHUNK + t];
#pragma unroll
        for (int s = 0; s <= t; ++s) mix += w_s[((size_t)h * CHUNK + t) * CHUNK + s] * vn[s];
        y[t] = bf1(UG[(row0 + t) * GMW + c]) * mix; }
#pragma unroll
    for (int t = 0; t < 4; ++t) { const float s = wave_sum(y[t] * y[t]); if (lane == 0) red[wave * 4 + t] = s; }
    __syncthreads();
#pragma unroll
    for (int t = 0; t < 4; ++t) { float tot = 0.f;
#pragma unroll
        for (int w = 0; w < 8; ++w) tot += red[w * 4 + t];
        YCAT[(row0 + t) * DM + 512 + c] = (bf16)f2bf(y[t] * __builtin_amdgcn_rsqf(tot * (1.0f / 512.0f) + NORM_EPS)); }
    __syncthreads();
}

template <int TN, int WK, int WN, int K, int U, int MB = 2, bool PREBAR = false, class F>
__device__ __forceinline__ void small_gemm_tile(LAS unsigned char* lds, int tid, const bf16* A, int lda, const bf16* Bt, int row0, int col0, const F& f) {
    static_assert(WK * WN == 8 && TN % (16 * WN) == 0 && (K / WK) % (32 * U) == 0, "wave split");
    constexpr int NBW = TN / (16 * WN), P = TN + 4, KPER = K / WK;
    const int lane = tid & 63, wave = __builtin_amdgcn_readfirstlane(tid >> 6), wk = wave / WN, wn = wave % WN, fr = lane & 15, fq = lane >> 4;
    const int k0 = wk * KPER;
    f32x4 acc[MB][NBW];
#pragma unroll
    for (int m = 0; m < MB; ++m)
#pragma unroll
        for (int n = 0; n < NBW; ++n) acc[m][n] = (f32x4){0.f, 0.f, 0.f, 0.f};
    const bf16* ap = A + (size_t)(row0 + fr) * lda + k0 + 8 * fq;
    const bf16* bp = Bt + (size_t)(col0 + wn * (TN / WN) + fr) * K + k0 + 8 * fq;
    bf16x8 a0[2][U], a1[2][U], b[2][U][NBW];
#define SGT_LOAD(S_, KS_) do { _Pragma("unroll") for (int u = 0; u < U; ++u) { a0[S_][u] = *(const bf16x8*)(ap + (KS_) + 32 * u); if (MB == 2) a1[S_][u] = *(const bf16x8*)(ap + (size_t)16 * lda + (KS_) + 32 * u); \
        _Pragma("unroll") for (int n = 0; n < NBW; ++n) b[S_][u][n] = *(const bf16x8*)(bp + (size_t)n * 16 * K + (KS_) + 32 * u); } } while (0)
#define SGT_MMA(S_) do { _Pragma("unroll") for (int u = 0; u < U; ++u) _Pragma("unroll") for (int n = 0; n < NBW; ++n) { acc[0][n] = __builtin_amdgcn_mfma_f32_16x16x32_bf16(b[S_][u][n], a0[S_][u], acc[0][n], 0, 0, 0); \
        if (MB == 2) acc[MB - 1][n] = __builtin_amdgcn_mfma_f32_16x16x32_bf16(b[S_][u][n], a1[S_][u], acc[MB - 1][n], 0, 0, 0); } } while (0)
    constexpr bool ONEPASS = 16 * MB * (TN / 4) <= NWAVES * 64;
    typename F::Pre pre{};
    if constexpr (ONEPASS) { if (tid < 16 * MB * (TN / 4)) pre = f.prefetch(tid / (TN / 4), 4 * (tid % (TN / 4))); }
    SGT_LOAD(0, 0);
#pragma unroll 1
    for (int ks = 0; ks < KPER; ks += 64 * U) {
        if (ks + 32 * U < KPER) SGT_LOAD(1, ks + 32 * U);
        SGT_MMA(0);
        if (ks + 64 * U < KPER) SGT_LOAD(0, ks + 64 * U);
        if (ks + 32 * U < KPER) SGT_MMA(1);
    }
#undef SGT_LOAD
#undef SGT_MMA
    if constexpr (PREBAR) { asm volatile("s_waitcnt vmcnt(0)" ::: "memory"); __syncthreads(); }
    LAS float* red = (LAS float*)lds;
#pragma unroll
    for (int m = 0; m < MB; ++m)
#pragma unroll
        for (int n = 0; n < NBW; ++n) *(LAS f32x4*)(red + (size_t)((wk * 16 * MB + 16 * m + fr) * P + wn * (TN / WN) + 16 * n + 4 * fq)) = acc[m][n];
    __syncthreads();
#pragma unroll 1
    for (int e = tid; e < 16 * MB * (TN / 4); e += NWAVES * 64) { const int row = e / (TN / 4), c4 = 4 * (e % (TN / 4));
        f32x4 v = *(const LAS f32x4*)(red + (size_t)(row * P + c4));
#pragma unroll
        for (int w = 1; w < WK; ++w) v = v + *(const LAS f32x4*)(red + (size_t)((w * 16 * MB + row) * P + c4));
        if constexpr (ONEPASS) f(row, c4, v, pre); else f(row, c4, v, f.prefetch(row, c4)); }
    __syncthreads();
}
struct SF_In { int grow0, gcol0; const float* ssq; bf16* US; size_t seg_stride;
    struct Pre {}; __device__ __forceinline__ Pre prefetch(int, int) const { return Pre{}; }
    __device__ __forceinline__ void operator()(int row, int col, f32x4 v, const Pre&) const { const int gr = grow0 + row, gc = gcol0 + col, seg = gc >> 9, c = gc & 511;
        const float r = rinv16(ssq, gr, 1.0f / 1024.0f); v = v * r;
        if (seg != 0) { v[0] = gelu_tanh(v[0]); v[1] = gelu_tanh(v[1]); v[2] = gelu_tanh(v[2]); v[3] = gelu_tanh(v[3]); }
        v2u o; o.x = pk2(v[0], v[1]); o.y = pk2(v[2], v[3]);
        if (seg == 0) *(v2u*)(US + ((size_t)(c >> 4) * M + gr) * 16 + (c & 15)) = o;
        else *(v2u*)(US + (size_t)seg * seg_stride + (size_t)gr * 512 + c) = o; } };
struct SF_Plain { int grow0, gcol0; bf16* O; int ldo;
    struct Pre {}; __device__ __forceinline__ Pre prefetch(int, int) const { return Pre{}; }
    __device__ __forceinline__ void operator()(int row, int col, f32x4 v, const Pre&) const { v2u o; o.x = pk2(v[0], v[1]); o.y = pk2(v[2], v[3]); *(v2u*)(O + (size_t)(grow0 + row) * ldo + gcol0 + col) = o; } };
struct SF_Up { int grow0, gcol0; const float* ssq; bf16* HID;
    struct Pre {}; __device__ __forceinline__ Pre prefetch(int, int) const { return Pre{}; }
    __device__ __forceinline__ void operator()(int row, int col, f32x4 v, const Pre&) const { const int gr = grow0 + row; const float r = rinv16(ssq, gr, 1.0f / 1024.0f);
#pragma unroll
        for (int j = 0; j < 4; ++j) { const float a = fmaxf(v[j] * r, 0.f); v[j] = a * a; }
        v2u o; o.x = pk2(v[0], v[1]); o.y = pk2(v[2], v[3]); *(v2u*)(HID + (size_t)gr * FF + gcol0 + col) = o; } };
template <bool GATED, bool WT = false> struct SF_Res { int grow0, gcol0; const bf16* hin; bf16* hb; float* ssq_out; const float* ssq_in; const bf16* pl;
    struct Pre { v2u hq, pv; f32x4 s0, s1, s2, s3; };
    __device__ __forceinline__ Pre prefetch(int row, int col) const { Pre p{}; const int gr = grow0 + row; const size_t off = (size_t)gr * DM + gcol0 + col;
        p.hq = *(const v2u*)(hin + off);
        if (GATED) { p.pv = *(const v2u*)(pl + off); const f32x4* q = (const f32x4*)(ssq_in + (size_t)gr * 16); p.s0 = q[0]; p.s1 = q[1]; p.s2 = q[2]; p.s3 = q[3]; }
        return p; }
    __device__ __forceinline__ void operator()(int row, int col, f32x4 a, const Pre& p) const { const int gr = grow0 + row; const size_t off = (size_t)gr * DM + gcol0 + col;
        const v2u hq = p.hq; f32x4 hv = (f32x4){bflo(hq.x), bfhi(hq.x), bflo(hq.y), bfhi(hq.y)};
        if (GATED) { const float ss = ((p.s0[0] + p.s0[1]) + (p.s0[2] + p.s0[3])) + ((p.s1[0] + p.s1[1]) + (p.s1[2] + p.s1[3])) + ((p.s2[0] + p.s2[1]) + (p.s2[2] + p.s2[3])) + ((p.s3[0] + p.s3[1]) + (p.s3[2] + p.s3[3]));
            const float r = __builtin_amdgcn_rsqf(ss * (1.0f / 1024.0f) + NORM_EPS); const v2u pv = p.pv;
            a[0] = sigmoid_f(a[0] * r) * bflo(pv.x); a[1] = sigmoid_f(a[1] * r) * bfhi(pv.x); a[2] = sigmoid_f(a[2] * r) * bflo(pv.y); a[3] = sigmoid_f(a[3] * r) * bfhi(pv.y); }
        hv = hv + a; v2u o; o.x = pk2(hv[0], hv[1]); o.y = pk2(hv[2], hv[3]);
        if (WT) __hip_atomic_store((unsigned long long*)(hb + off), (unsigned long long)o.x | ((unsigned long long)o.y << 32), __ATOMIC_RELAXED, __HIP_MEMORY_SCOPE_AGENT); else *(v2u*)(hb + off) = o;
        float sq = (hv[0] * hv[0] + hv[1] * hv[1]) + (hv[2] * hv[2] + hv[3] * hv[3]);
        sq += __shfl_xor(sq, 1); sq += __shfl_xor(sq, 2); sq += __shfl_xor(sq, 4); sq += __shfl_xor(sq, 8);
        if ((col >> 2) == 0) { if (WT) __hip_atomic_store(&ssq_out[(size_t)gr * 16 + (gcol0 >> 6)], sq, __ATOMIC_RELAXED, __HIP_MEMORY_SCOPE_AGENT); else ssq_out[(size_t)gr * 16 + (gcol0 >> 6)] = sq; } } };
struct SF_Glu { LAS float* red; int grow0; const bf16* YS; const float* bias;
    struct Pre {}; __device__ __forceinline__ Pre prefetch(int, int) const { return Pre{}; }
    __device__ __forceinline__ void operator()(int row, int col, f32x4 v, const Pre&) const { const v2u yq = *(const v2u*)(YS + (size_t)(grow0 + row) * SSMW + col); const f32x4 b = *(const f32x4*)(bias + col);
        v[0] = bflo(yq.x) * sigmoid_f(v[0] + b[0]); v[1] = bfhi(yq.x) * sigmoid_f(v[1] + b[1]); v[2] = bflo(yq.y) * sigmoid_f(v[2] + b[2]); v[3] = bfhi(yq.y) * sigmoid_f(v[3] + b[3]);
        *(LAS f32x4*)(red + (size_t)(row * 516 + col)) = v; } };
#define SAMPLE_TILES_64(Aptr, lda_, Bptr, K_, U_, FUNCTOR_INIT) do { for (int t_ = bx; t_ < 256; t_ += G) { const int grow0 = MP + 32 * (t_ >> 4), gcol0 = 64 * (t_ & 15); \
        auto f_ = FUNCTOR_INIT; small_gemm_tile<64, 8, 1, K_, U_>(lds, tid, (Aptr), (lda_), (Bptr), grow0, gcol0, f_); } } while (0)
#define SAMPLE_TILES_64_PB(Aptr, lda_, Bptr, K_, U_, FUNCTOR_INIT) do { static_assert(true, ""); for (int t_ = bx; t_ < 256; t_ += G) { const int grow0 = MP + 32 * (t_ >> 4), gcol0 = 64 * (t_ & 15); \
        auto f_ = FUNCTOR_INIT; small_gemm_tile<64, 8, 1, K_, U_, 2, true>(lds, tid, (Aptr), (lda_), (Bptr), grow0, gcol0, f_); } \
        if (bx >= 256) { VM_WAIT(); __syncthreads(); }     } while (0)
#define FILL_RTAB(SCHED, SSQP) do { int t_ = threadIdx.x; asm volatile("" : "+v"(t_)); pg8::Unit u_; int ppm_ = -1; float pr_ = 0.f; \
        for (int i_ = 0; i_ < 8 && (SCHED).next(i_, u_); ++i_) { if (u_.pm != ppm_) { if (t_ < 256) pr_ = rinv16((SSQP), u_.pm * 256 + t_, 1.0f / 1024.0f); ppm_ = u_.pm; }     \
            if (t_ < 256) ((LAS float*)(lds + RT_OFF))[i_ * 256 + t_] = pr_; } \
        __syncthreads(); } while (0)

__device__ __forceinline__ void final_norm_rows(float* y, const bf16* hz, const float* ssq, const float* gf, int m_lo, int m_hi, int widx, int nw, int lane) {
    for (int m0 = m_lo + widx; m0 < m_hi; m0 += 3 * nw) {
        f32x4 sp[3][4]; v4u hq[3][2];
#pragma unroll
        for (int q = 0; q < 3; ++q) { const int m = m0 + q * nw; if (m < m_hi) { const f32x4* p = (const f32x4*)(ssq + (size_t)m * 16); sp[q][0] = p[0]; sp[q][1] = p[1]; sp[q][2] = p[2]; sp[q][3] = p[3];
            const GAS v4u* hr = (const GAS v4u*)(hz + (size_t)m * DM) + lane; hq[q][0] = hr[0]; hq[q][1] = hr[64]; } }
#pragma unroll
        for (int q = 0; q < 3; ++q) { const int m = m0 + q * nw; if (m < m_hi) { float s = 0.f;
#pragma unroll
            for (int j = 0; j < 4; ++j) s += (sp[q][j][0] + sp[q][j][1]) + (sp[q][j][2] + sp[q][j][3]);
            const float r = __builtin_amdgcn_rsqf(s * (1.0f / 1024.0f) + NORM_EPS);
            GAS f32x4* yr = (GAS f32x4*)(y + (size_t)m * DM); const GAS f32x4* gr = (const GAS f32x4*)gf;
#pragma unroll
            for (int j = 0; j < 2; ++j) { const v4u w = hq[q][j]; const int c = 2 * (lane + 64 * j);
                const f32x4 g0 = gr[c], g1 = gr[c + 1];
                yr[c] = (f32x4){bflo(w.x) * r * g0[0], bfhi(w.x) * r * g0[1], bflo(w.y) * r * g0[2], bfhi(w.y) * r * g0[3]};
                yr[c + 1] = (f32x4){bflo(w.z) * r * g1[0], bfhi(w.z) * r * g1[1], bflo(w.w) * r * g1[2], bfhi(w.w) * r * g1[3]}; } } }
    }
}
constexpr int CW_FIN = 16384, CW_FINS = CW_FIN + 64 * 64;
static_assert((CW_FINS + 16 * 64) * 4 <= (int)CTL_ZERO_BYTES, "control words");
namespace pg8 {
struct EpiFin {
    static constexpr bool PERM = true, AFTER_DRAIN = false, MIDSCALE = false, PREHOOK = true;
    const bf16_t* hin; float* ssq_out; const float* ssq_in; const bf16_t* pl; const PG8_LAS float* rtab; PG8_LAS float* rt2; float* y; const float* gfin; unsigned* cnt; unsigned* bar; unsigned nteam; PG8_LAS unsigned char* ring; RtPre pre = {};
    template <class Sched> __device__ __forceinline__ void prehook(const Sched& S, const Unit& u0) const { rtab_hook(S, u0, pre, ssq_in, (PG8_LAS float*)rtab); }
    __device__ __forceinline__ void operator()(const f32x4 (&acc_)[2][2][4][2], const Unit& u, int wr, int wc, int fr, int fq) const {
        f32x4 (&acc)[2][2][4][2] = const_cast<f32x4 (&)[2][2][4][2]>(acc_);
        int upm = u.pm, upn = u.pn; asm volatile("" : "+s"(upm), "+s"(upn));
        const int row0 = upm * BM + wr * 64 + fr, col0 = upn * BM + wc * 32 + 8 * fq;
        constexpr int NPF = 2;
#pragma unroll
        for (int ai = 0; ai < 2; ++ai)
#pragma unroll
            for (int mp = 0; mp < 4 / NPF; ++mp) {
                u32x4 hv[NPF][2]; u32x4 pv[NPF][2];
#pragma unroll
                for (int mm = 0; mm < NPF; ++mm) { const int row = row0 + ai * HALF + (NPF * mp + mm) * 16;
#pragma unroll
                    for (int bj = 0; bj < 2; ++bj) { const size_t off = (size_t)row * 1024 + col0 + bj * HALF; hv[mm][bj] = *(const u32x4*)(hin + off); pv[mm][bj] = *(const u32x4*)(pl + off); } }
#pragma unroll
                for (int mm = 0; mm < NPF; ++mm) { const int m = NPF * mp + mm, row = row0 + ai * HALF + m * 16;
                    const float r = (u.ui < 8) ? rtab[u.ui * 256 + wr * 64 + fr + ai * HALF + m * 16] : rinv16(ssq_in, row, 1.0f / 1024.0f);
                    float sq = 0.f;
#pragma unroll
                    for (int bj = 0; bj < 2; ++bj) {
                        f32x4 a0 = acc[ai][bj][m][0], a1 = acc[ai][bj][m][1]; const u32x4 hq = hv[mm][bj], p4 = pv[mm][bj];
                        f32x4 x0 = (f32x4){bf_lo(hq.x), bf_hi(hq.x), bf_lo(hq.y), bf_hi(hq.y)}, x1 = (f32x4){bf_lo(hq.z), bf_hi(hq.z), bf_lo(hq.w), bf_hi(hq.w)};
                        a0[0] = sigmoid_f(a0[0] * r) * bf_lo(p4.x); a0[1] = sigmoid_f(a0[1] * r) * bf_hi(p4.x); a0[2] = sigmoid_f(a0[2] * r) * bf_lo(p4.y); a0[3] = sigmoid_f(a0[3] * r) * bf_hi(p4.y);
                        a1[0] = sigmoid_f(a1[0] * r) * bf_lo(p4.z); a1[1] = sigmoid_f(a1[1] * r) * bf_hi(p4.z); a1[2] = sigmoid_f(a1[2] * r) * bf_lo(p4.w); a1[3] = sigmoid_f(a1[3] * r) * bf_hi(p4.w);
                        x0 = x0 + a0; x1 = x1 + a1;
                        acc[ai][bj][m][0] = x0; acc[ai][bj][m][1] = x1;
                        sq += ((x0[0] * x0[0] + x0[1] * x0[1]) + (x0[2] * x0[2] + x0[3] * x0[3])) + ((x1[0] * x1[0] + x1[1] * x1[1]) + (x1[2] * x1[2] + x1[3] * x1[3])); }
                    sq += __shfl_xor(sq, 16); sq += __shfl_xor(sq, 32);
                    if (fq == 0) __hip_atomic_store(&ssq_out[(size_t)row * 16 + upn * 4 + wc], sq, __ATOMIC_RELAXED, __HIP_MEMORY_SCOPE_AGENT); }
                asm volatile("" ::: "memory");
            }
        asm volatile("s_waitcnt vmcnt(0)" ::: "memory");
        __syncthreads();
        if (threadIdx.x == 0) {
            (void)xb_add(&cnt[upm * 64], 1u);
            XB_SPIN(xb_ld(&cnt[upm * 64]) < nteam, bar);
            __builtin_amdgcn_fence(__ATOMIC_ACQUIRE, "agent");
            asm volatile("s_waitcnt vmcnt(0)" ::: "memory");
        }
        __syncthreads();
        { int t_ = threadIdx.x; asm volatile("" : "+v"(t_)); if (t_ < 256) rt2[t_] = rinv16(ssq_out, upm * BM + t_, 1.0f / 1024.0f); }
        __syncthreads();
        f32x4 gq[2][2];
#pragma unroll
        for (int bj = 0; bj < 2; ++bj) { gq[bj][0] = *(const f32x4*)(gfin + col0 + bj * HALF); gq[bj][1] = *(const f32x4*)(gfin + col0 + bj * HALF + 4); }
        PG8_LAS float* stg = (PG8_LAS float*)ring; const int wave = wr * 4 + wc, lane = fr + 16 * fq;
#pragma unroll
        for (int ai = 0; ai < 2; ++ai) {
#pragma unroll
            for (int m = 0; m < 4; ++m) { const int rl = wr * 64 + m * 16 + fr; const float r = rt2[rl + ai * HALF];
#pragma unroll
                for (int bj = 0; bj < 2; ++bj)
#pragma unroll
                    for (int n = 0; n < 2; ++n) { const int c16 = (bj * 32 + wc * 8 + 2 * fq + n) ^ fr;
                        *(PG8_LAS f32x4*)(stg + rl * 256 + c16 * 4) = acc[ai][bj][m][n] * r * gq[bj][n]; } }
            __syncthreads();
#pragma unroll 4
            for (int rr = 0; rr < 16; ++rr) { const int rl = wave * 16 + rr; const f32x4 v = *(const PG8_LAS f32x4*)(stg + rl * 256 + lane * 4);
                *(f32x4*)(y + (size_t)(upm * BM + ai * HALF + rl) * 1024 + upn * BM + 4 * (lane ^ (rl & 15))) = v; }
            __syncthreads();
        }
    }
};
}
__global__ void __launch_bounds__(NWAVES * 64, 2) hymba_fwd(Args args) {
    extern __shared__ __attribute__((aligned(16))) unsigned char lds_raw[];
    LAS unsigned char* lds = (LAS unsigned char*)lds_raw;
    volatile LAS unsigned* MISC = (volatile LAS unsigned*)(lds + MISC_OFF);
    const int tid = threadIdx.x, lane = tid & 63, wave = __builtin_amdgcn_readfirstlane(tid >> 6);
    const int G = gridDim.x, bx = blockIdx.x;
    const bool FUSED_FINAL = (N_LAUNCHES == 1) && G == (MP / 256) * (DM / 256);
    unsigned char* ws = args.ws;
    gu32* ctl = (gu32*)(ws + WS_CTL);
    for (int u = tid; u < (LDS_BYTES - LDSCTL_OFF) / 4; u += NWAVES * 64) ((LAS unsigned*)(lds + LDSCTL_OFF))[u] = 0u;
    __syncthreads();
    XcdBarrier bar; bar.bar = (unsigned*)(ctl + CW_BAR); bar.x = 0; bar.st = nullptr;
    if (N_LAUNCHES == 1) bar = xcd_barrier_post((unsigned*)(ctl + CW_BAR), MISC + 8);
#define GRID_BAR() do { if (N_LAUNCHES == 1) xcd_barrier(bar); } while (0)
    const int lo = args.ph_lo, hi = args.ph_hi;
#define IN(k) (lo <= (k) && (k) < hi)
#define BOTH(k) (IN(k) && IN((k) + 1))

#define PHASE_PTRS() unsigned char* ws = args.ws; float* out_ = args.out; asm volatile("" : "+s"(ws), "+s"(out_)); \
    float* hres = out_ + O_Y; bf16* HB = (bf16*)(ws + WS_HB); bf16* PL = (bf16*)(ws + WS_PL); \
    float* VST = (float*)(ws + WS_VST); float* GS = (float*)(ws + WS_GS); \
    bf16* US = (bf16*)(ws + WS_OVL + OV_US); bf16* UG = (bf16*)(ws + WS_OVL + OV_UG); bf16* VG = (bf16*)(ws + WS_OVL + OV_VG); bf16* YS = (bf16*)(ws + WS_OVL + OV_YS); \
    bf16* YCAT = (bf16*)(ws + WS_OVL + OV_YCAT); bf16* PB = (bf16*)((unsigned char*)out_ + 36 * MiB);     bf16* HID = (bf16*)(ws + WS_OVL); \
    bf16* HBY = (bf16*)out_; bf16* HBZ = (bf16*)(ws + WS_OVL); const bf16* HIN = (L == 0) ? HB : HBY; bf16* HOUT7 = (L == DEPTH - 1) ? HBZ : HBY; \
    const unsigned char* wl = ws + WS_W + (size_t)L * W_LAYER; \
    float* SA = (float*)(ws + ((L & 1) ? WS_SSQ1 : WS_SSQ0)); float* SB = (float*)(ws + ((L & 1) ? WS_SSQ0 : WS_SSQ1)); \
    const float* tb = (const float*)(ws + WS_TB) + (size_t)L * TB_LAYER; \
    (void)hres; (void)HB; (void)PL; (void)VST; (void)GS; (void)US; (void)UG; (void)VG; (void)YS; (void)YCAT; (void)PB; (void)HID; (void)HBY; (void)HBZ; (void)HIN; (void)HOUT7; (void)wl; (void)SA; (void)SB; (void)tb

    if (PHON(0) && IN(0)) { p0_prologue(args, lds, tid, lane, wave, bx, G); if (BOTH(0)) GRID_BAR(); }

#pragma unroll 1
    for (int L = 0; L < DEPTH; ++L) {
        const int pb = 1 + 7 * L;
        if (PHON(1) && IN(pb + 0)) {
            PHASE_PTRS();
            const bool conv_first = ((bx >> 3) & 1) != 0;
#pragma unroll 1
            for (int s_ = 0; s_ < 2; ++s_) {
                if (L == 0 && (s_ == 0) == conv_first) { int tid = threadIdx.x; asm volatile("" : "+v"(tid)); const int lane = tid & 63, wave = __builtin_amdgcn_readfirstlane(tid >> 6);
                    __syncthreads(); p0_convert(args, lds, lane, wave, bx * NWAVES + wave, G * NWAVES, P0_I_IN, P0_I_LAYER); __syncthreads(); }
                if (s_ != 0) continue;
            pg8::Gemm g{HIN, (const bf16*)(wl + WO_IN), MP, INW, opq(DM), 0, 0, (bx & 7) * 2}; pg8::StaticOrder S; S.init(MP, INW, G, bx);
            pg8::EpiAct<0> E{US, SSMW, (OV_UG - OV_US) / 2, M, SA, VST, nullptr, nullptr, (const LAS float*)(lds + RT_OFF)};
            { int t_ = threadIdx.x; asm volatile("" : "+v"(t_)); pg8::Unit u0_; if (S.next(0, u0_) && t_ < 256) E.pre = pg8::rtpre_load(SA, u0_.pm * 256 + t_); }
            pg8::gemm_phase<pg8::EpiAct<0>, pg8::StaticOrder, PG8_ALIGN, PG8_SP2>(lds, g, S, E);
            { int tid = threadIdx.x; asm volatile("" : "+v"(tid));
              for (int t_ = bx; t_ < 256; t_ += G) { const int grow0 = MP + 32 * (t_ >> 4), gcol0 = 96 * (t_ & 15);
                  SF_In f_{grow0, gcol0, SA, US, (OV_UG - OV_US) / 2}; small_gemm_tile<96, 8, 1, DM, 4>(lds, tid, HIN, DM, (const bf16*)(wl + WO_IN), grow0, gcol0, f_); } }
            { int tid = threadIdx.x; asm volatile("" : "+v"(tid));
              const int half = G / 2;
              if (bx >= half) s5_build_tables((bx - half) * (NWAVES * 64) + tid, (G - half) * NWAVES * 64, tb, (const float*)(ws + WS_LPOW) + (size_t)L * NG * (S5T + 1) * NP * 2,
                                              args.in[I_CRE] + (size_t)L * NG * GC * NP, args.in[I_CIM] + (size_t)L * NG * GC * NP,
                                              (bf16*)(ws + WS_OVL + OV_FT), (bf16*)(ws + WS_OVL + OV_WT), (bf16*)(ws + WS_OVL + OV_GT)); }
            { int tid = threadIdx.x; asm volatile("" : "+v"(tid));
              const int e0 = bx * (NWAVES * 64) + tid, NE = G * NWAVES * 64;
              const float* __restrict__ pp = args.in[I_PP] + (size_t)L * MP * PLE; bf16* __restrict__ pbo = PB;
#pragma unroll 4
              for (int e = e0; e < MP * (PLE / 8); e += NE) { const f32x4 a = *(const f32x4*)(pp + (size_t)e * 8), c = *(const f32x4*)(pp + (size_t)e * 8 + 4);
                  v4u o; o.x = pk2(a[0], a[1]); o.y = pk2(a[2], a[3]); o.z = pk2(c[0], c[1]); o.w = pk2(c[2], c[3]); *(v4u*)(pbo + (size_t)e * 8) = o; }
              const float* psm = args.in[I_PS] + (size_t)L * MS * PLE;
              for (int e = e0; e < MS * (PLE / 8); e += NE) { const f32x4 a = *(const f32x4*)(psm + (size_t)e * 8), c = *(const f32x4*)(psm + (size_t)e * 8 + 4);
                  v4u o; o.x = pk2(a[0], a[1]); o.y = pk2(a[2], a[3]); o.z = pk2(c[0], c[1]); o.w = pk2(c[2], c[3]); *(v4u*)(PB + (size_t)MP * PLE + (size_t)e * 8) = o; }
            }
            }
            if (BOTH(pb + 0)) GRID_BAR();
        }
        if (PHON(2) && IN(pb + 1)) {
            PHASE_PTRS();
            const bool conv_first = ((bx >> 3) & 1) != 0;
#pragma unroll 1
            for (int s_ = 0; s_ < 2; ++s_) {
                if (L == 0 && (s_ == 0) == conv_first) { int tid = threadIdx.x; asm volatile("" : "+v"(tid)); const int lane = tid & 63, wave = __builtin_amdgcn_readfirstlane(tid >> 6);
                    __syncthreads(); p0_convert(args, lds, lane, wave, bx * NWAVES + wave, G * NWAVES, P0_I_LAYER, DEPTH * P0_I_LAYER); __syncthreads(); }
                if (s_ != 0) continue;
            int tid = threadIdx.x; asm volatile("" : "+v"(tid)); const int lane = tid & 63, wave = __builtin_amdgcn_readfirstlane(tid >> 6);
            const float* cre = args.in[I_CRE] + (size_t)L * NG * GC * NP; const float* cim = args.in[I_CIM] + (size_t)L * NG * GC * NP; const float* dsk = args.in[I_DSK] + L * SSMW;
            for (int it = bx; it < NBATCH * NG; it += G) { const int n = it >> 5, g = it & 31;
                s5_prompt_item_mfma(lds, tid, lane, wave, n, g, US, (const bf16*)(ws + WS_OVL + OV_FT) + (size_t)g * S5T * 512, (const bf16*)(ws + WS_OVL + OV_WT) + (size_t)g * 8 * 16 * 512,
                                    (const bf16*)(ws + WS_OVL + OV_GT) + (size_t)g * S5T * 4 * 512, (const float*)(ws + WS_LPOW) + (((size_t)L * NG + g) * (S5T + 1) + S5T) * NP * 2, dsk + g * 16,
                                    YS, args.out + O_REP + ((size_t)(L * NBATCH + n) * NG + g) * NP, args.out + O_IMP + ((size_t)(L * NBATCH + n) * NG + g) * NP);
            }
            for (int it = bx * NWAVES + wave; it < DECB * NG; it += G * NWAVES) { const int g = it & 31, b = it >> 5;
                s5_sample_wave(lane, b, g, tb, cre, cim, dsk, US, YS, args.in[I_STRE] + (size_t)L * DECB * NG * NP, args.in[I_STIM] + (size_t)L * DECB * NG * NP,
                               args.out + O_RES + (size_t)L * DECB * NG * NP, args.out + O_IMS + (size_t)L * DECB * NG * NP); }
            __syncthreads();
            for (int it = bx; it < 2 * (MP / CHUNK); it += G)
                gmlp_prompt_item(lds, tid, lane, wave, (size_t)(it >> 1) * CHUNK, VG, UG, VST, (const bf16*)(ws + WS_WSM) + (size_t)L * NH * CHUNK * CHUNK, (const float*)(ws + WS_WSUM) + (size_t)L * NH * CHUNK,
                                 args.in[I_GV] + L * GMW, args.in[I_BV] + L * GMW, args.in[I_BS] + L * NH * CHUNK, YCAT, (float*)(ws + WS_GQ) + (size_t)(it & 1) * MP, (it & 1) * 2);
            }
            if (BOTH(pb + 1)) GRID_BAR();
        }
        if (PHON(3) && IN(pb + 2)) {
            PHASE_PTRS();
            int tid = threadIdx.x; asm volatile("" : "+v"(tid)); const int lane = tid & 63, wave = __builtin_amdgcn_readfirstlane(tid >> 6);
            constexpr int NGLU = (MP / 256) * (SSMW / 256);
            const bool split = G >= NGLU + 128;
            if (!split || bx < NGLU) {
                pg8::Gemm g{YS, (const bf16*)(wl + WO_GLU), MP, SSMW, opq(SSMW)}; pg8::StaticOrder S; S.init(MP, SSMW, split ? NGLU : G, bx);
                pg8::EpiAct<2> E{YCAT, DM, 0, 0, nullptr, GS, YS, args.in[I_BGLU] + L * SSMW, nullptr};
                pg8::gemm_phase<pg8::EpiAct<2>, pg8::StaticOrder, PG8_ALIGN, PG8_SP2>(lds, g, S, E);
            }
            {
                const bf16* wsm = (const bf16*)(ws + WS_WSM) + (size_t)L * NH * CHUNK * CHUNK;
                const float* g_v = args.in[I_GV] + L * GMW; const float* b_v = args.in[I_BV] + L * GMW; const float* b_s = args.in[I_BS] + L * NH * CHUNK;
                if (!split || bx >= NGLU) for (int k_ = 0; k_ < (split ? 2 : (DECB + 32 + G - 1) / G); ++k_) { const int bz = bx - NGLU;
                    int it; if (split) { it = (bz >= 96) ? (k_ == 0 ? 128 + DECB + (bz - 96) : -1) : (k_ == 0 ? 128 + bz : (bz < 32 ? 128 + 96 + bz : -1)); } else it = 128 + bx + k_ * G;
                    if (it < 0 || it >= 128 + DECB + 32) continue;
                    if (it < 128 + DECB) gmlp_sample_item(lds, tid, lane, wave, it - 128, VG, UG, args.in[I_WS] + (size_t)L * NH * CHUNK * CHUNK, g_v, b_v, b_s, YCAT, args.out + O_VS + (size_t)L * DECB * DECS * GMW);
                    else {
                        const int grow0 = MP + 16 * (it - 128 - DECB); LAS float* red = (LAS float*)lds;
                        SF_Glu f_{red, grow0, YS, args.in[I_BGLU] + L * SSMW}; small_gemm_tile<512, 1, 8, SSMW, 2, 1>(lds, tid, YS, SSMW, (const bf16*)(wl + WO_GLU), grow0, 0, f_);
                        for (int r4 = 0; r4 < 2; ++r4) { const int row = wave * 2 + r4; const LAS f32x4* rp = (const LAS f32x4*)(red + (size_t)row * 516) + lane; const f32x4 a = rp[0], b2 = rp[64];
                            float sq = ((a[0] * a[0] + a[1] * a[1]) + (a[2] * a[2] + a[3] * a[3])) + ((b2[0] * b2[0] + b2[1] * b2[1]) + (b2[2] * b2[2] + b2[3] * b2[3]));
                            const float r = __builtin_amdgcn_rsqf(wave_sum(sq) * (1.0f / 512.0f) + NORM_EPS);
                            v2u o0, o1; o0.x = pk2(a[0] * r, a[1] * r); o0.y = pk2(a[2] * r, a[3] * r); o1.x = pk2(b2[0] * r, b2[1] * r); o1.y = pk2(b2[2] * r, b2[3] * r);
                            v2u* yp = (v2u*)(YCAT + (size_t)(grow0 + row) * DM) + lane; yp[0] = o0; yp[64] = o1; }
                        __syncthreads();
                    }
                }
            }
            if (BOTH(pb + 2)) GRID_BAR();
        }
        if (PHON(4) && IN(pb + 3)) {
            PHASE_PTRS();
            pg8::Gemm g{YCAT, (const bf16*)(wl + WO_OUT), MP, DM, opq(DM)}; pg8::StaticOrder S; S.init(MP, DM, G, bx);
            pg8::EpiRes<false, true> E{HIN, HB, SB, nullptr, nullptr, 0, (const LAS float*)(lds + RT_OFF), {}, GS, (const float*)(ws + WS_GQ), MP};
            { int t_ = threadIdx.x; asm volatile("" : "+v"(t_)); pg8::Unit u0_; if (S.next(0, u0_) && t_ < 256) { const size_t row = (size_t)u0_.pm * 256 + t_; const float* GQp = (const float*)(ws + WS_GQ);
                E.pre.a = *(const f32x4*)(GS + row * 8); E.pre.b = *(const f32x4*)(GS + row * 8 + 4); E.pre.c = (f32x4){GQp[row], GQp[MP + row], 0.f, 0.f}; } }
            const bool tile_first = ((bx >> 3) & 1) != 0;
#pragma unroll 1
            for (int s_ = 0; s_ < 2; ++s_) {
                if ((s_ == 0) != tile_first) pg8::gemm_phase<pg8::EpiRes<false, true>, pg8::StaticOrder, PG8_ALIGN, PG8_SP2, false>(lds, g, S, E);
                else { int tid = threadIdx.x; asm volatile("" : "+v"(tid)); SAMPLE_TILES_64_PB(YCAT, DM, (const bf16*)(wl + WO_OUT), DM, 4, (SF_Res<false>{grow0, gcol0, HIN, HB, SB, nullptr, nullptr})); }
            }
            if (BOTH(pb + 3)) GRID_BAR();
        }
        if (PHON(5) && IN(pb + 4)) {
            PHASE_PTRS();
            const bool ple_first = ((bx >> 3) & 1) != 0;
#pragma unroll 1
            for (int s_ = 0; s_ < 3; ++s_) {
                if (s_ == 1) {
                    pg8::Gemm g{HB, (const bf16*)(wl + WO_UP), MP, FF, opq(DM), 0, 0, (bx & 7) * 2, HB + (size_t)MP * DM, DM}; pg8::RevOrder S; S.init_rev(MP, FF, G, bx);
                    pg8::EpiAct<1> E{HID, 256, 0, FF / 256, SB, nullptr, nullptr, nullptr, (const LAS float*)(lds + RT_OFF), HID + (size_t)MP * FF, FF, MP};
                    { int t_ = threadIdx.x; asm volatile("" : "+v"(t_)); pg8::Unit u0_; if (S.next(0, u0_) && t_ < 256) E.pre = pg8::rtpre_load(SB, u0_.pm * 256 + t_); }
                    pg8::gemm_phase<pg8::EpiAct<1>, pg8::RevOrder, PG8_ALIGN, PG8_SP2, true, true>(lds, g, S, E);
                } else {
                    if ((s_ == 0) == ple_first) {
                        pg8::Gemm g{PB, (const bf16*)(wl + WO_PLE), MP, DM, opq(PLE), 0, 0, 0, PB + (size_t)MP * PLE, PLE}; pg8::StaticOrder S; S.init(MP, DM, G, bx);
                        pg8::EpiAct<3> E{PL, DM, 0, 0, nullptr, nullptr, nullptr, nullptr, nullptr, PL + (size_t)MP * DM, DM, MP};
                        pg8::gemm_phase<pg8::EpiAct<3>, pg8::StaticOrder, PG8_ALIGN, PG8_SP2, true, true>(lds, g, S, E);
                    }
                }
            }
            if (BOTH(pb + 4)) GRID_BAR();
        }
        if (PHON(6) && IN(pb + 5)) {
            PHASE_PTRS();
            pg8::Gemm g{HID, (const bf16*)(wl + WO_DN), MP, DM, opq(FF), 256, 131072, (bx & 7) * 8}; pg8::StaticOrder S; S.init(MP, DM, G, bx);
            pg8::EpiRes<false> E{HB, HB, SA, nullptr, nullptr, 0, nullptr};
            const bool tile_first = ((bx >> 3) & 1) != 0;
#pragma unroll 1
            for (int s_ = 0; s_ < 2; ++s_) {
                if ((s_ == 0) != tile_first) pg8::gemm_phase<pg8::EpiRes<false>, pg8::StaticOrder, PG8_ALIGN, PG8_SP2, false>(lds, g, S, E);
                else { int tid = threadIdx.x; asm volatile("" : "+v"(tid)); SAMPLE_TILES_64_PB(HID, FF, (const bf16*)(wl + WO_DN), FF, 2, (SF_Res<false>{grow0, gcol0, HB, HB, SA, nullptr, nullptr})); }
            }
            if (BOTH(pb + 5)) GRID_BAR();
        }
        if (PHON(7) && IN(pb + 6)) {
            PHASE_PTRS();
            pg8::Gemm g{HB, (const bf16*)(wl + WO_PG), MP, DM, opq(DM), 0, 0, (bx & 7) * 2}; pg8::StaticOrder S; S.init(MP, DM, G, bx);
            const bool tile_first = ((bx >> 3) & 1) != 0;
            const bool fin = FUSED_FINAL && L == DEPTH - 1;
            if (!fin) {
                pg8::EpiRes<true> E{HB, HOUT7, SB, SA, PL, 0, (const LAS float*)(lds + RT_OFF)};
                { int t_ = threadIdx.x; asm volatile("" : "+v"(t_)); pg8::Unit u0_; if (S.next(0, u0_) && t_ < 256) E.pre = pg8::rtpre_load(SA, u0_.pm * 256 + t_); }
#pragma unroll 1
                for (int s_ = 0; s_ < 2; ++s_) {
                    if ((s_ == 0) != tile_first) pg8::gemm_phase<pg8::EpiRes<true>, pg8::StaticOrder, PG8_ALIGN, PG8_SP2, false>(lds, g, S, E);
                    else { int tid = threadIdx.x; asm volatile("" : "+v"(tid)); SAMPLE_TILES_64_PB(HB, DM, (const bf16*)(wl + WO_PG), DM, 4, (SF_Res<true>{grow0, gcol0, HB, HOUT7, SB, SA, PL})); }
                }
            } else {
                unsigned* ctlw = (unsigned*)(ws + WS_CTL);
                pg8::EpiFin E{HB, SB, SA, PL, (const LAS float*)(lds + RT_OFF), (LAS float*)(lds + RT_OFF) + 1024, out_ + O_Y, args.in[I_GFIN], ctlw + CW_FIN, ctlw + CW_BAR, (unsigned)(DM / 256), lds};
                { int t_ = threadIdx.x; asm volatile("" : "+v"(t_)); pg8::Unit u0_; if (S.next(0, u0_) && t_ < 256) E.pre = pg8::rtpre_load(SA, u0_.pm * 256 + t_); }
#pragma unroll 1
                for (int s_ = 0; s_ < 2; ++s_) {
                    if ((s_ == 0) != tile_first) pg8::gemm_phase<pg8::EpiFin, pg8::StaticOrder, PG8_ALIGN, PG8_SP2, false>(lds, g, S, E);
                    else { int tid = threadIdx.x; asm volatile("" : "+v"(tid)); const int lane = tid & 63, wave = __builtin_amdgcn_readfirstlane(tid >> 6);
                        SAMPLE_TILES_64_PB(HB, DM, (const bf16*)(wl + WO_PG), DM, 4, (SF_Res<true, true>{grow0, gcol0, HB, HOUT7, SB, SA, PL}));
                        for (int t_ = bx; t_ < 256; t_ += G) { const int rb = t_ >> 4;
                            asm volatile("s_waitcnt vmcnt(0)" ::: "memory");
                            __syncthreads();
                            if (tid == 0) {
                                const unsigned old = xb_add(ctlw + CW_FINS + rb * 64, 1u);
                                if (old == 15u) { __builtin_amdgcn_fence(__ATOMIC_ACQUIRE, "agent"); asm volatile("s_waitcnt vmcnt(0)" ::: "memory"); }
                                MISC[16] = (old == 15u) ? 1u : 0u; }
                            __syncthreads();
                            if (MISC[16] != 0u) final_norm_rows(out_ + O_Y, HOUT7, SB, args.in[I_GFIN], MP + 32 * rb, MP + 32 * rb + 32, wave, NWAVES, lane);
                            __syncthreads(); }
                    }
                }
            }
            if (BOTH(pb + 6) && !(FUSED_FINAL && L == DEPTH - 1)) GRID_BAR();
        }
    }
    if (PHON(8) && IN(15) && !FUSED_FINAL) {
        int tid = threadIdx.x; asm volatile("" : "+v"(tid)); const int lane = tid & 63, wave = __builtin_amdgcn_readfirstlane(tid >> 6);
        final_norm_rows(args.out + O_Y, (const bf16*)(args.ws + WS_OVL), (const float*)(args.ws + ((DEPTH & 1) ? WS_SSQ1 : WS_SSQ0)), args.in[I_GFIN], 0, M, bx * NWAVES + wave, G * NWAVES, lane);
    }
    asm volatile("s_waitcnt vmcnt(0)" ::: "memory");
#undef IN
#undef BOTH
}

extern "C" void kernel_launch(void* const* d_in, const int* in_sizes, int n_in, void* d_out, int out_size, void* d_ws, size_t ws_size, hipStream_t stream) {
    static int grid = 0;
    if (grid == 0) {
        if (n_in != N_IN || in_sizes[0] != MP * DM || (size_t)out_size != O_END || ws_size < WS_END) {
            fprintf(stderr, "kernel_launch: built for %d inputs, out of %zu floats, >= %zu bytes of workspace; got n_in %d, in0 %d, out %d, ws %zu; nothing launched\n", (int)N_IN, (size_t)O_END, (size_t)WS_END, n_in, n_in > 0 ? in_sizes[0] : -1, out_size, ws_size); grid = -1; return; }
        int dev = 0, cus = 0, per_cu = 0;
        if (hipGetDevice(&dev) != hipSuccess || hipDeviceGetAttribute(&cus, hipDeviceAttributeMultiprocessorCount, dev) != hipSuccess) { fprintf(stderr, "kernel_launch: hipGetDevice / hipDeviceGetAttribute failed\n"); grid = -1; return; }
        if (hipFuncSetAttribute((const void*)hymba_fwd, hipFuncAttributeMaxDynamicSharedMemorySize, LDS_BYTES) != hipSuccess) { fprintf(stderr, "kernel_launch: hipFuncSetAttribute failed\n"); grid = -1; return; }
        if (hipOccupancyMaxActiveBlocksPerMultiprocessor(&per_cu, (const void*)hymba_fwd, NWAVES * 64, LDS_BYTES) != hipSuccess || per_cu < 1)
            fprintf(stderr, "kernel_launch: note: occupancy query reports %d workgroups per CU\n", per_cu);
        (void)hipGetLastError();
        grid = cus;
    }
    if (grid < 0) return;
    if (hipMemsetAsync((char*)d_ws + WS_CTL, 0, CTL_ZERO_BYTES, stream) != hipSuccess) { fprintf(stderr, "kernel_launch: hipMemsetAsync failed\n"); return; }
    Args a{};
    for (int i = 0; i < N_IN; ++i) a.in[i] = (const float*)d_in[i];
    a.out = (float*)d_out; a.ws = (unsigned char*)d_ws;
    for (int li = 0; li < N_LAUNCHES; ++li) {
        a.ph_lo = (N_LAUNCHES == 1) ? 0 : li; a.ph_hi = (N_LAUNCHES == 1) ? NPH : li + 1; a.li = li;
        hipLaunchKernelGGL(hymba_fwd, dim3(grid), dim3(NWAVES * 64), LDS_BYTES, stream, a);
        const hipError_t le = hipPeekAtLastError();
        if (le != hipSuccess) { fprintf(stderr, "kernel_launch: launch %d failed: %s\n", li, hipGetErrorName(le)); break; }
    }
}
```

Before: 1.179 ms.

## Fuse sample rows into prompt GEMM tiles, use DPP reductions, flatten grid barrier

The separate sample-tile passes in the out-projection, down-projection and PLE-gate phases are removed. Those 512 sample rows are now computed as extra MFMA rows inside the prompt GEMM tiles, through the XR path and a new xrows epilogue. Cross-lane shuffles are replaced by DPP and permlane-swap reductions, and the two-level grid barrier is flattened so the last arriver bumps every XCD generation counter. The prologue staging order and wait counts change, pointers are forced into the global address space, and the extra MFMA block runs at raised priority. The aims are less phase overhead, lower shuffle latency and shorter barriers, at the cost of more LDS syncs in the epilogue and a riskier barrier protocol.

```diff
diff --git a/kernel.hip b/kernel.hip
--- a/kernel.hip
+++ b/kernel.hip
@@ -2,6 +2,19 @@
 #include <cstdio>
 #include <cstdint>
 
+typedef unsigned fshx_u2 __attribute__((ext_vector_type(2)));
+template <int M> __device__ __forceinline__ float fshx(float x) {
+    const unsigned u = __builtin_bit_cast(unsigned, x);
+    if constexpr (M == 1) return __builtin_bit_cast(float, __builtin_amdgcn_update_dpp(0u, u, 0xB1, 0xF, 0xF, true));
+    else if constexpr (M == 2) return __builtin_bit_cast(float, __builtin_amdgcn_update_dpp(0u, u, 0x4E, 0xF, 0xF, true));
+    else if constexpr (M == 4) { const unsigned t = __builtin_amdgcn_update_dpp(0u, u, 0x141, 0xF, 0xF, true);
+        return __builtin_bit_cast(float, __builtin_amdgcn_update_dpp(0u, t, 0x1B, 0xF, 0xF, true)); }
+    else if constexpr (M == 8) return __builtin_bit_cast(float, __builtin_amdgcn_update_dpp(0u, u, 0x128, 0xF, 0xF, true));
+    else { static_assert(M == 16 || M == 32, "fshx: mask");
+        const unsigned lane = __builtin_amdgcn_mbcnt_hi(~0u, __builtin_amdgcn_mbcnt_lo(~0u, 0u));
+        const fshx_u2 r = (M == 16) ? __builtin_amdgcn_permlane16_swap(u, u, false, false) : __builtin_amdgcn_permlane32_swap(u, u, false, false);
+        return __builtin_bit_cast(float, (lane & (unsigned)M) ? r.x : r.y); }
+}
 namespace pg8 {
 #define PG8_LAS __attribute__((address_space(3)))
 typedef unsigned short bf16_t;
@@ -144,9 +157,9 @@
                     else store16_wt(base + (size_t)row * ldo + col0 + bj * HALF, w);
                 }
                 if (MODE == 0) { if (seg == 2) {
-                    s1 += __shfl_xor(s1, 16); s1 += __shfl_xor(s1, 32); s2 += __shfl_xor(s2, 16); s2 += __shfl_xor(s2, 32);
+                    s1 += fshx<16>(s1); s1 += fshx<32>(s1); s2 += fshx<16>(s2); s2 += fshx<32>(s2);
                     if (fq == 0) { f32x2 o; o.x = s1; o.y = s2; *(f32x2*)(st + (size_t)row * 16 + ((upn & 1) * 4 + wc) * 2) = o; } } }
-                if (MODE == 2) { s2 += __shfl_xor(s2, 16); s2 += __shfl_xor(s2, 32); if (fq == 0) st[(size_t)row * 8 + upn * 4 + wc] = s2; }
+                if (MODE == 2) { s2 += fshx<16>(s2); s2 += fshx<32>(s2); if (fq == 0) st[(size_t)row * 8 + upn * 4 + wc] = s2; }
                 asm volatile("" ::: "memory");
             }
     }
@@ -165,7 +178,26 @@
 #pragma unroll
                     for (int n = 0; n < 2; ++n) acc[ai][bj][m][n] = acc[ai][bj][m][n] * s; }
     }
-    const bf16_t* hin; bf16_t* hb; float* ssq_out; const float* ssq_in; const bf16_t* pl; int dry; const PG8_LAS float* rtab; RtPre pre = {}; const float* gs = nullptr; const float* gq = nullptr; int gq_stride = 0;
+    const bf16_t* hin; bf16_t* hb; float* ssq_out; const float* ssq_in; const bf16_t* pl; int dry; const PG8_LAS float* rtab; RtPre pre = {}; const float* gs = nullptr; const float* gq = nullptr; int gq_stride = 0; int xrow0 = 0; PG8_LAS float* xs = nullptr;
+    __device__ __forceinline__ void xrows(const f32x4 (&ax)[2], const Unit& u, int wr, int wc, int fr_, int fq_) const {
+        int upm = u.pm, upn = u.pn; asm volatile("" : "+s"(upm), "+s"(upn));
+        int fr = fr_, fq = fq_; asm volatile("" : "+v"(fr), "+v"(fq));
+        const int row = xrow0 + (upm >> 1) * 16 + fr; const size_t off = (size_t)row * 1024 + upn * BM + wr * HALF + wc * 32 + 8 * fq;
+        const u32x4 hq = *(const u32x4*)(hin + off);
+        f32x4 a0 = ax[0], a1 = ax[1];
+        if (GATED) { const float r = rinv16(ssq_in, row, 1.0f / 1024.0f); const u32x4 p4 = *(const u32x4*)(pl + off);
+            a0[0] = sigmoid_f(a0[0] * r) * bf_lo(p4.x); a0[1] = sigmoid_f(a0[1] * r) * bf_hi(p4.x); a0[2] = sigmoid_f(a0[2] * r) * bf_lo(p4.y); a0[3] = sigmoid_f(a0[3] * r) * bf_hi(p4.y);
+            a1[0] = sigmoid_f(a1[0] * r) * bf_lo(p4.z); a1[1] = sigmoid_f(a1[1] * r) * bf_hi(p4.z); a1[2] = sigmoid_f(a1[2] * r) * bf_lo(p4.w); a1[3] = sigmoid_f(a1[3] * r) * bf_hi(p4.w); }
+        const f32x4 x0 = (f32x4){bf_lo(hq.x), bf_hi(hq.x), bf_lo(hq.y), bf_hi(hq.y)} + a0, x1 = (f32x4){bf_lo(hq.z), bf_hi(hq.z), bf_lo(hq.w), bf_hi(hq.w)} + a1;
+        u32x4 w; w.x = cvt_pk_bf16(x0[0], x0[1]); w.y = cvt_pk_bf16(x0[2], x0[3]); w.z = cvt_pk_bf16(x1[0], x1[1]); w.w = cvt_pk_bf16(x1[2], x1[3]);
+        *(u32x4*)(hb + off) = w;
+        float sq = ((x0[0] * x0[0] + x0[1] * x0[1]) + (x0[2] * x0[2] + x0[3] * x0[3])) + ((x1[0] * x1[0] + x1[1] * x1[1]) + (x1[2] * x1[2] + x1[3] * x1[3]));
+        sq += fshx<16>(sq); sq += fshx<32>(sq);
+        if (fq == 0) xs[wr * 64 + wc * 16 + fr] = sq;
+        __syncthreads();
+        if (wr == 0 && fq == 0) ssq_out[(size_t)row * 16 + upn * 4 + wc] = xs[wc * 16 + fr] + xs[64 + wc * 16 + fr];
+        __syncthreads();
+    }
     template <class Sched> __device__ __forceinline__ void prehook(const Sched& S, const Unit& u0) const {
         if constexpr (!MID) rtab_hook(S, u0, pre, ssq_in, (PG8_LAS float*)rtab);
         else { int t_ = threadIdx.x; asm volatile("" : "+v"(t_)); PG8_LAS float* rt = (PG8_LAS float*)rtab;
@@ -205,7 +237,7 @@
                         u32x4 w; w.x = cvt_pk_bf16(x0[0], x0[1]); w.y = cvt_pk_bf16(x0[2], x0[3]); w.z = cvt_pk_bf16(x1[0], x1[1]); w.w = cvt_pk_bf16(x1[2], x1[3]);
                         if (!dry) *(u32x4*)(hb + off) = w; else asm volatile("" :: "v"(w.x), "v"(w.y), "v"(w.z), "v"(w.w));
                         sq += ((x0[0] * x0[0] + x0[1] * x0[1]) + (x0[2] * x0[2] + x0[3] * x0[3])) + ((x1[0] * x1[0] + x1[1] * x1[1]) + (x1[2] * x1[2] + x1[3] * x1[3])); }
-                    sq += __shfl_xor(sq, 16); sq += __shfl_xor(sq, 32);
+                    sq += fshx<16>(sq); sq += fshx<32>(sq);
                     if (fq == 0 && !dry) ssq_out[(size_t)row * 16 + upn * 4 + wc] = sq; }
                 asm volatile("" ::: "memory");
             }
@@ -250,7 +282,7 @@
 #define PG8_STAGEX(b, gbase) do { if constexpr (XR) { if (lane < 16) __builtin_amdgcn_global_load_lds((const unsigned*)((const char*)(gbase) + voffX), (PG8_LAS unsigned*)(lds + XR_OFF + (b) * 2048 + wid * 256), 16, 0, 0); } } while (0)
 #define PG8_LDX(b) do { if constexpr (XR) { _Pragma("unroll") for (int k = 0; k < 2; ++k) Ax_[k] = *(const PG8_LAS bf16x8*)(lds + XR_OFF + (b) * 2048 + aoffx + k * 1024); } } while (0)
 #define PG8_MMAX_(Bt) do { _Pragma("unroll") for (int n = 0; n < 2; ++n) _Pragma("unroll") for (int k = 0; k < 2; ++k) accx[n] = __builtin_amdgcn_mfma_f32_16x16x32_bf16(Bt[n][k], Ax_[k], accx[n], 0, 0, 0); } while (0)
-#define PG8_MMAX() do { if constexpr (XR) { if (hasx) { if (wr == 0) PG8_MMAX_(B0); else PG8_MMAX_(B1); } } } while (0)
+#define PG8_MMAX() do { if constexpr (XR) { if (hasx) { __builtin_amdgcn_s_setprio(1); if (wr == 0) PG8_MMAX_(B0); else PG8_MMAX_(B1); __builtin_amdgcn_s_setprio(0); } } } while (0)
 #define PG8_WAIT_LOOP() do { if constexpr (XR) PG8_WAIT_V(9); else PG8_WAIT_V(8); } while (0)
 #define PG8_SA(b, h) (((b) * 2 + (h)) * HTB)
 #define PG8_SB(b, h) ((4 + (b) * 2 + (h)) * HTB)
@@ -284,11 +316,10 @@
     S.a_ready(cur);
     if constexpr (SP2) {
         PG8_STAGE(PG8_SB(0, 0), cB + kb0, voffB); PG8_STAGE(PG8_SB(0, 1), cB + kb0 + hstep, voffB); PG8_STAGE(PG8_SA(0, 0), cA + ka0, voffA); PG8_STAGEX(0, cX + kx0); PG8_STAGE(PG8_SA(0, 1), cA + ka0 + hstepA, voffA);
-        PG8_STAGE(PG8_SB(1, 0), cB + kb0 + kstep, voffB); PG8_STAGE(PG8_SA(1, 0), cA + ka0 + kstep, voffA); PG8_STAGE(PG8_SB(1, 1), cB + kb0 + hstep + kstep, voffB); PG8_STAGEX(1, cX + kx0 + kstep);
         if constexpr (Epi::PREHOOK) E.prehook(S, cur);
         if (wr == 1) PG8_BAR;
-        if constexpr (XR) PG8_WAIT_V(9); else PG8_WAIT_V(8);
-        PG8_BAR;
+        PG8_WAIT_V(2); PG8_BAR;
+        PG8_STAGE(PG8_SB(1, 0), cB + kb0 + kstep, voffB); PG8_STAGE(PG8_SA(1, 0), cA + ka0 + kstep, voffA); PG8_STAGE(PG8_SB(1, 1), cB + kb0 + hstep + kstep, voffB); PG8_STAGEX(1, cX + kx0 + kstep);
         if constexpr (XR) PG8_WAIT_V(7); else PG8_WAIT_V(6);
         PG8_BAR;
     } else {
@@ -474,54 +505,51 @@
     if (threadIdx.x == 0) (void)xb_add(&bar[XB_XCNT(b.x)], 1u);
     return b;
 }
-__device__ __forceinline__ void xcd_barrier_complete(unsigned* bar, unsigned x, unsigned& nloc, unsigned& nx) {
+__device__ __forceinline__ void xcd_barrier_complete(unsigned* bar, unsigned x, unsigned& nloc, unsigned& nx, unsigned& mask) {
     const unsigned G = gridDim.x * gridDim.y * gridDim.z;
-    unsigned sum, cnt, mine, sp = 0u;
+    unsigned sum, cnt, mine, msk, sp = 0u;
     for (;;) {
-        sum = 0u; cnt = 0u; mine = 0u;
-#pragma unroll
-        for (unsigned j = 0; j < 16; ++j) { const unsigned c = xb_ld(&bar[XB_XCNT(j)]); sum += c; cnt += (c > 0u) ? 1u : 0u; mine = (j == x) ? c : mine; }
+        sum = 0u; cnt = 0u; mine = 0u; msk = 0u;
+#pragma unroll
+        for (unsigned j = 0; j < 16; ++j) { const unsigned c = xb_ld(&bar[XB_XCNT(j)]); sum += c; cnt += (c > 0u) ? 1u : 0u; msk |= (c > 0u) ? (1u << j) : 0u; mine = (j == x) ? c : mine; }
         if (sum == G) break;
         __builtin_amdgcn_s_sleep(1);
         if ((++sp & 255u) == 0u) { if (xb_ld(&bar[XB_TMO])) break; if (sp > XB_SPIN_CAP) { atomicAdd(&bar[XB_TMO], 1u); break; } }
     }
-    nloc = mine > 0u ? mine : 1u; nx = cnt > 0u ? cnt : 1u;
+    nloc = mine > 0u ? mine : 1u; nx = cnt > 0u ? cnt : 1u; mask = msk ? msk : (1u << x);
 }
 
 __device__ __forceinline__ void xcd_barrier(const XcdBarrier& b) {
     asm volatile("s_waitcnt vmcnt(0)" ::: "memory");
     __syncthreads();
     if (threadIdx.x == 0) {
-        unsigned* bar = b.bar;
+        unsigned* bar = b.bar; unsigned bx_ = b.x; asm volatile("" : "+s"(bar), "+s"(bx_));
         __builtin_amdgcn_s_waitcnt(0);
         unsigned nloc = b.st[0], nx = b.st[1];
-        if (nloc == 0u) { xcd_barrier_complete(bar, b.x, nloc, nx); b.st[0] = nloc; b.st[1] = nx; }
-        const unsigned old = xb_add(&bar[XB_XSUB(b.x)], 1u);
+        unsigned xmask = b.st[2];
+        if (nloc == 0u) { xcd_barrier_complete(bar, bx_, nloc, nx, xmask); b.st[0] = nloc; b.st[1] = nx; b.st[2] = xmask; }
+        const unsigned old = xb_add(&bar[XB_XSUB(bx_)], 1u);
         const unsigned gen = old / nloc;
         if (old + 1u == (gen + 1u) * nloc) {
             __builtin_amdgcn_fence(__ATOMIC_RELEASE, "agent");
             asm volatile("s_waitcnt vmcnt(0)" ::: "memory");
-            const unsigned og = xb_add(&bar[XB_TOP], 1u);
-            const unsigned tg = og / nx;
-            if (og + 1u == (tg + 1u) * nx) xb_add(&bar[XB_TOPGEN], 1u);
-            else XB_SPIN(xb_ld(&bar[XB_TOPGEN]) == tg, bar);
-            __builtin_amdgcn_fence(__ATOMIC_ACQUIRE, "agent");
-            xb_add(&bar[XB_XGEN(b.x)], 1u);
-            asm volatile("s_waitcnt vmcnt(0)" ::: "memory");
-        } else {
-            XB_SPIN(xb_ld(&bar[XB_XGEN(b.x)]) == gen, bar);
-            __builtin_amdgcn_fence(__ATOMIC_ACQUIRE, "agent");
-            asm volatile("s_waitcnt vmcnt(0)" ::: "memory");
+#pragma unroll
+            for (unsigned j = 0; j < 16; ++j) if ((xmask >> j) & 1u) (void)xb_add(&bar[XB_XGEN(j)], 1u);
         }
-    }
-    __syncthreads();
-}
-
+        XB_SPIN(xb_ld(&bar[XB_XGEN(bx_)]) < (gen + 1u) * nx, bar);
+        __builtin_amdgcn_fence(__ATOMIC_ACQUIRE, "agent");
+        asm volatile("s_waitcnt vmcnt(0)" ::: "memory");
+    }
+    __syncthreads();
+}
+
+template <class T> __device__ __forceinline__ T* gptr_(T* p) { unsigned long long v_ = (unsigned long long)p; asm volatile("" : "+s"(v_)); return (T*)(GAS T*)v_; }
+#define GPTR(T, p) gptr_<T>(p)
+#define GIN(i) GPTR(const float, args.in[i])
 
 __device__ __forceinline__ int opq(int x) { asm volatile("" : "+s"(x)); return x; }
 __device__ __forceinline__ float wave_sum(float v) {
-#pragma unroll
-    for (int o = 1; o < 64; o <<= 1) v += __shfl_xor(v, o);
+    v += fshx<1>(v); v += fshx<2>(v); v += fshx<4>(v); v += fshx<8>(v); v += fshx<16>(v); v += fshx<32>(v);
     return v;
 }
 __device__ __forceinline__ void dsincos(double x, double& s, double& c) {
@@ -566,18 +594,18 @@
 
 constexpr int P0_I_IN = 16 * 48, P0_I_GLU = 8 * 16, P0_I_OUT = 16 * 32, P0_I_UP = 16 * 128, P0_I_DN = 64 * 32, P0_I_PG = 16 * 32, P0_I_PLE = 4 * 32, P0_I_LAYER = P0_I_IN + P0_I_GLU + P0_I_OUT + P0_I_UP + P0_I_DN + P0_I_PG + P0_I_PLE;
 __device__ __forceinline__ void p0_convert(const Args& args, LAS unsigned char* lds, int lane, int wave, int gw, int NGW, int it_lo, int it_hi) {
-    unsigned char* ws = args.ws;
+    unsigned char* ws = GPTR(unsigned char, args.ws);
     LAS float* scr = (LAS float*)(lds + wave * 16384);
     constexpr int I_IN = P0_I_IN, I_GLU = P0_I_GLU, I_OUT = P0_I_OUT, I_UP = P0_I_UP, I_DN = P0_I_DN, I_PG = P0_I_PG, I_LAYER = P0_I_LAYER;
     auto item = [&](int it, TItem& t) {
         const int L = it / I_LAYER; int r = it % I_LAYER; unsigned char* wl = ws + WS_W + (size_t)L * W_LAYER; int nblk;
-        if (r < I_IN) { t.W = args.in[I_WIN] + (size_t)L * DM * INW; t.K = DM; t.N = INW; t.WT = (bf16*)(wl + WO_IN); t.gs = args.in[I_GMIX] + L * DM; }
-        else if ((r -= I_IN) < I_GLU) { t.W = args.in[I_WGLU] + (size_t)L * SSMW * SSMW; t.K = SSMW; t.N = SSMW; t.WT = (bf16*)(wl + WO_GLU); t.gs = nullptr; }
-        else if ((r -= I_GLU) < I_OUT) { t.W = args.in[I_WOUT] + (size_t)L * DM * DM; t.K = DM; t.N = DM; t.WT = (bf16*)(wl + WO_OUT); t.gs = (r / 32 < 8) ? args.in[I_GOS] + L * SSMW : args.in[I_GOG] + L * GMW - SSMW; }
-        else if ((r -= I_OUT) < I_UP) { t.W = args.in[I_WUP] + (size_t)L * DM * FF; t.K = DM; t.N = FF; t.WT = (bf16*)(wl + WO_UP); t.gs = args.in[I_GFFN] + L * DM; }
-        else if ((r -= I_UP) < I_DN) { t.W = args.in[I_WDN] + (size_t)L * FF * DM; t.K = FF; t.N = DM; t.WT = (bf16*)(wl + WO_DN); t.gs = nullptr; }
-        else if ((r -= I_DN) < I_PG) { t.W = args.in[I_WPG] + (size_t)L * DM * DM; t.K = DM; t.N = DM; t.WT = (bf16*)(wl + WO_PG); t.gs = args.in[I_GPLE] + L * DM; }
-        else { r -= I_PG; t.W = args.in[I_WPLE] + (size_t)L * PLE * DM; t.K = PLE; t.N = DM; t.WT = (bf16*)(wl + WO_PLE); t.gs = nullptr; }
+        if (r < I_IN) { t.W = GIN(I_WIN) + (size_t)L * DM * INW; t.K = DM; t.N = INW; t.WT = (bf16*)(wl + WO_IN); t.gs = GIN(I_GMIX) + L * DM; }
+        else if ((r -= I_IN) < I_GLU) { t.W = GIN(I_WGLU) + (size_t)L * SSMW * SSMW; t.K = SSMW; t.N = SSMW; t.WT = (bf16*)(wl + WO_GLU); t.gs = nullptr; }
+        else if ((r -= I_GLU) < I_OUT) { t.W = GIN(I_WOUT) + (size_t)L * DM * DM; t.K = DM; t.N = DM; t.WT = (bf16*)(wl + WO_OUT); t.gs = (r / 32 < 8) ? GIN(I_GOS) + L * SSMW : GIN(I_GOG) + L * GMW - SSMW; }
+        else if ((r -= I_OUT) < I_UP) { t.W = GIN(I_WUP) + (size_t)L * DM * FF; t.K = DM; t.N = FF; t.WT = (bf16*)(wl + WO_UP); t.gs = GIN(I_GFFN) + L * DM; }
+        else if ((r -= I_UP) < I_DN) { t.W = GIN(I_WDN) + (size_t)L * FF * DM; t.K = FF; t.N = DM; t.WT = (bf16*)(wl + WO_DN); t.gs = nullptr; }
+        else if ((r -= I_DN) < I_PG) { t.W = GIN(I_WPG) + (size_t)L * DM * DM; t.K = DM; t.N = DM; t.WT = (bf16*)(wl + WO_PG); t.gs = GIN(I_GPLE) + L * DM; }
+        else { r -= I_PG; t.W = GIN(I_WPLE) + (size_t)L * PLE * DM; t.K = PLE; t.N = DM; t.WT = (bf16*)(wl + WO_PLE); t.gs = nullptr; }
         nblk = t.N / 32; t.k0 = 64 * (r / nblk); t.n0 = 32 * (r % nblk);
     };
     for (int it = it_lo + gw; it < it_hi; it += 2 * NGW) {
@@ -589,7 +617,7 @@
     }
 }
 __device__ __forceinline__ void p0_prologue(const Args& args, LAS unsigned char* lds, int tid, int lane, int wave, int bx, int G) {
-    unsigned char* ws = args.ws;
+    unsigned char* ws = GPTR(unsigned char, args.ws);
     const int gw = bx * NWAVES + wave, NGW = G * NWAVES;
     const int gt = bx * (NWAVES * 64) + tid, NGT = G * NWAVES * 64;
     p0_convert(args, lds, lane, wave, gw, NGW, 0, P0_I_IN);
@@ -598,7 +626,7 @@
         for (int m0 = gw; m0 < M; m0 += 3 * NGW) {
             f32x4 v[3][4];
 #pragma unroll
-            for (int q = 0; q < 3; ++q) { const int m = m0 + q * NGW; if (m < M) { const float* src = (m < MP) ? args.in[I_XP] + (size_t)m * DM : args.in[I_XS] + (size_t)(m - MP) * DM;
+            for (int q = 0; q < 3; ++q) { const int m = m0 + q * NGW; if (m < M) { const float* src = (m < MP) ? GIN(I_XP) + (size_t)m * DM : GIN(I_XS) + (size_t)(m - MP) * DM;
                 const GAS f32x4* xr = (const GAS f32x4*)src + 2 * lane;
 #pragma unroll
                 for (int j = 0; j < 2; ++j) { v[q][2 * j] = xr[128 * j]; v[q][2 * j + 1] = xr[128 * j + 1]; } } }
@@ -614,27 +642,27 @@
     if (gt < DEPTH * NG * NP) {
         const int L = gt >> 11, gp = gt & 2047, g = gp >> 6;
         float* tb = (float*)(ws + WS_TB) + (size_t)L * TB_LAYER;
-        double lr = (double)args.in[I_LRE][L * 2048 + gp]; lr = lr < -1e-4 ? lr : -1e-4;
-        const double li = (double)args.in[I_LIM][L * 2048 + gp];
-        const double dt = dexp((double)args.in[I_LDT][L * NG + g]);
+        double lr = (double)GIN(I_LRE)[L * 2048 + gp]; lr = lr < -1e-4 ? lr : -1e-4;
+        const double li = (double)GIN(I_LIM)[L * 2048 + gp];
+        const double dt = dexp((double)GIN(I_LDT)[L * NG + g]);
         const double mag = dexp(lr * dt); double sn, cs; dsincos(li * dt, sn, cs);
         const double abr = mag * cs, abi = mag * sn, den = lr * lr + li * li, nr = abr - 1.0, ni = abi;
         const double qr = (nr * lr + ni * li) / den, qi = (ni * lr - nr * li) / den;
         tb[gp] = (float)abr; tb[2048 + gp] = (float)abi;
-        const float* bre = args.in[I_BRE] + ((size_t)L * 2048 + gp) * GC; const float* bim = args.in[I_BIM] + ((size_t)L * 2048 + gp) * GC;
+        const float* bre = GIN(I_BRE) + ((size_t)L * 2048 + gp) * GC; const float* bim = GIN(I_BIM) + ((size_t)L * 2048 + gp) * GC;
 #pragma unroll
         for (int h = 0; h < GC; ++h) { const double br = (double)bre[h], bi = (double)bim[h];
             tb[4096 + gp * GC + h] = (float)(qr * br - qi * bi); tb[4096 + 32768 + gp * GC + h] = (float)(qr * bi + qi * br); }
     }
     for (int e = gt; e < DEPTH * NG * NP * (S5T + 1); e += NGT) {
         const int d = e % (S5T + 1), lgp = e / (S5T + 1), p = lgp & 63, lg = lgp >> 6;
-        double lr = (double)args.in[I_LRE][lgp]; lr = lr < -1e-4 ? lr : -1e-4; const double li = (double)args.in[I_LIM][lgp];
-        const double dt = dexp((double)args.in[I_LDT][lg]);
+        double lr = (double)GIN(I_LRE)[lgp]; lr = lr < -1e-4 ? lr : -1e-4; const double li = (double)GIN(I_LIM)[lgp];
+        const double dt = dexp((double)GIN(I_LDT)[lg]);
         const double md = dexp(lr * dt * (double)d); double sd, cd; dsincos(li * dt * (double)d, sd, cd);
         float* lp = (float*)(ws + WS_LPOW) + (((size_t)lg * (S5T + 1) + d) * NP + p) * 2; lp[0] = (float)(md * cd); lp[1] = (float)(md * sd);
     }
     {
-        bf16* wsm = (bf16*)(ws + WS_WSM); const float* w_s = args.in[I_WS];
+        bf16* wsm = (bf16*)(ws + WS_WSM); const float* w_s = GIN(I_WS);
         for (int e = gt; e < DEPTH * NH * CHUNK * CHUNK; e += NGT) { const int s = e & 127, t = (e >> 7) & 127; wsm[e] = (s <= t) ? (bf16)f2bf(w_s[e]) : (bf16)0; }
         float* wsum = (float*)(ws + WS_WSUM);
         for (int e = gw; e < DEPTH * NH * CHUNK; e += NGW) { const int t = e & 127;
@@ -675,13 +703,13 @@
         float v8[8], v4[4], v2[2], v1;
 #pragma unroll
         for (int h = 0; h < 8; ++h) { const float lo = cr[h] * hr - ci[h] * hi, hi8 = cr[h + 8] * hr - ci[h + 8] * hi; const bool up5 = (lane & 32) != 0;
-            const float keep = up5 ? hi8 : lo, send = up5 ? lo : hi8; v8[h] = keep + __shfl_xor(send, 32); }
-#pragma unroll
-        for (int h = 0; h < 4; ++h) { const bool b = (lane & 16) != 0; const float keep = b ? v8[h + 4] : v8[h], send = b ? v8[h] : v8[h + 4]; v4[h] = keep + __shfl_xor(send, 16); }
-#pragma unroll
-        for (int h = 0; h < 2; ++h) { const bool b = (lane & 8) != 0; const float keep = b ? v4[h + 2] : v4[h], send = b ? v4[h] : v4[h + 2]; v2[h] = keep + __shfl_xor(send, 8); }
-        { const bool b = (lane & 4) != 0; const float keep = b ? v2[1] : v2[0], send = b ? v2[0] : v2[1]; v1 = keep + __shfl_xor(send, 4); }
-        v1 += __shfl_xor(v1, 2); v1 += __shfl_xor(v1, 1);
+            const float keep = up5 ? hi8 : lo, send = up5 ? lo : hi8; v8[h] = keep + fshx<32>(send); }
+#pragma unroll
+        for (int h = 0; h < 4; ++h) { const bool b = (lane & 16) != 0; const float keep = b ? v8[h + 4] : v8[h], send = b ? v8[h] : v8[h + 4]; v4[h] = keep + fshx<16>(send); }
+#pragma unroll
+        for (int h = 0; h < 2; ++h) { const bool b = (lane & 8) != 0; const float keep = b ? v4[h + 2] : v4[h], send = b ? v4[h] : v4[h + 2]; v2[h] = keep + fshx<8>(send); }
+        { const bool b = (lane & 4) != 0; const float keep = b ? v2[1] : v2[0], send = b ? v2[0] : v2[1]; v1 = keep + fshx<4>(send); }
+        v1 += fshx<2>(v1); v1 += fshx<1>(v1);
         const float yv = v1 + dkh * uho[j];
         if ((lane & 3) == 0) YS[row * SSMW + g * 16 + ho] = (bf16)f2bf(gelu_tanh(yv));
     }
@@ -706,7 +734,7 @@
             for (int d = 0; d < S5T; ++d) { kd[d] += zr; const float nr = zr * lr - zi * li, ni = zr * li + zi * lr; zr = nr; zi = ni; } }
         bf16* fg = FT + (size_t)g * S5T * 512;
 #pragma unroll
-        for (int d = 0; d < S5T; ++d) { float v = kd[d]; v += __shfl_xor(v, 1); v += __shfl_xor(v, 2); v += __shfl_xor(v, 4);
+        for (int d = 0; d < S5T; ++d) { float v = kd[d]; v += fshx<1>(v); v += fshx<2>(v); v += fshx<4>(v);
             if (p8 == (d & 7)) { const bf16 w = (bf16)f2bf(v);
                 fg[(size_t)d * 512 + (ho + 16 * (hi >> 3)) * 8 + (hi & 7)] = w;
                 if (d + 1 < S5T) fg[(size_t)(d + 1) * 512 + (ho + 16 * (2 + (hi >> 3))) * 8 + (hi & 7)] = w;
@@ -771,6 +799,14 @@
         for (int cb = 0; cb < 4; ++cb) *(LAS f32x4*)(lds + R2_OFF + ((16 * cb + fr) * 132 + 16 * wave + 4 * fq) * 4) = accS[cb];
     }
     __syncthreads();
+    const int tau0 = wave, tau1 = 15 - wave, tau2 = 16 + wave, tau3 = 31 - wave;
+    bf16x8 ga[4][4]; v4u ftq[4];
+    { S5_LAUNDER();
+#pragma unroll
+      for (int it = 0; it < 4; ++it) { const int q = tid + 512 * it; ftq[it] = *(const v4u*)(FTg + (size_t)q * 8); }
+#pragma unroll
+      for (int kk = 0; kk < 4; ++kk) { ga[0][kk] = *(const bf16x8*)(GTg + ((size_t)(tau0 * 4 + kk) * 64 + lane) * 8); ga[1][kk] = *(const bf16x8*)(GTg + ((size_t)(tau1 * 4 + kk) * 64 + lane) * 8);
+                                       ga[2][kk] = *(const bf16x8*)(GTg + ((size_t)(tau2 * 4 + kk) * 64 + lane) * 8); ga[3][kk] = *(const bf16x8*)(GTg + ((size_t)(tau3 * 4 + kk) * 64 + lane) * 8); } }
     { S5_LAUNDER(); if (tid < 64) {
         const int p = tid; const float lr = ltp[2 * p], li = ltp[2 * p + 1]; float hr = 0.f, hi = 0.f;
 #pragma unroll 8
@@ -782,30 +818,39 @@
     __syncthreads();
     S5_LAUNDER();
 #pragma unroll
-    for (int it = 0; it < 4; ++it) { const int q = tid + 512 * it; *(LAS v4u*)(lds + R2_OFF + q * 16) = *(const v4u*)(FTg + (size_t)q * 8); }
-    const int tau0 = wave, tau1 = 15 - wave, tau2 = 16 + wave, tau3 = 31 - wave;
-    bf16x8 ga[4][4];
-#pragma unroll
-    for (int kk = 0; kk < 4; ++kk) { ga[0][kk] = *(const bf16x8*)(GTg + ((size_t)(tau0 * 4 + kk) * 64 + lane) * 8); ga[1][kk] = *(const bf16x8*)(GTg + ((size_t)(tau1 * 4 + kk) * 64 + lane) * 8);
-                                     ga[2][kk] = *(const bf16x8*)(GTg + ((size_t)(tau2 * 4 + kk) * 64 + lane) * 8); ga[3][kk] = *(const bf16x8*)(GTg + ((size_t)(tau3 * 4 + kk) * 64 + lane) * 8); }
+    for (int it = 0; it < 4; ++it) { const int q = tid + 512 * it; *(LAS v4u*)(lds + R2_OFF + q * 16) = ftq[it]; }
     const f32x4 dk = *(const f32x4*)(dsk + 4 * fq);
     __syncthreads();
+    bf16x8 hbv[4][4];
+#pragma unroll
+    for (int kk = 0; kk < 4; ++kk)
+#pragma unroll
+        for (int cb = 0; cb < 4; ++cb) hbv[kk][cb] = *(const LAS bf16x8*)(lds + HP_OFF + (16 * cb + fr) * 272 + 64 * kk + 16 * fq);
+#define S5_LOADK(FA_, UB_, KS_) do { FA_ = *(const LAS bf16x8*)(lds + R2_OFF + ((tau - 2 * (KS_)) * 64 + lane) * 16); \
+        _Pragma("unroll") for (int cb = 0; cb < 4; ++cb) UB_[cb] = *(const LAS bf16x8*)(lds + U_OFF + (16 * cb + fr) * 1056 + (2 * (KS_) + (fq >> 1)) * 32 + 16 * (fq & 1)); } while (0)
+#define S5_MMK(FA_, UB_) do { _Pragma("unroll") for (int cb = 0; cb < 4; ++cb) acc[cb] = __builtin_amdgcn_mfma_f32_16x16x32_bf16(FA_, UB_[cb], acc[cb], 0, 0, 0); } while (0)
 #pragma unroll
     for (int j = 0; j < 4; ++j) {
         const int tau = (j == 0) ? tau0 : (j == 1) ? tau1 : (j == 2) ? tau2 : tau3;
         f32x4 acc[4];
 #pragma unroll
         for (int cb = 0; cb < 4; ++cb) acc[cb] = (f32x4){0.f, 0.f, 0.f, 0.f};
+        {
+            const int nks = (tau >> 1) + 1;
+            bf16x8 fa0, fa1, ub0[4], ub1[4];
+            S5_LOADK(fa0, ub0, 0);
 #pragma unroll 1
-        for (int ks = 0; ks <= (tau >> 1); ++ks) { const bf16x8 fa = *(const LAS bf16x8*)(lds + R2_OFF + ((tau - 2 * ks) * 64 + lane) * 16);
-#pragma unroll
-            for (int cb = 0; cb < 4; ++cb) { const bf16x8 ub = *(const LAS bf16x8*)(lds + U_OFF + (16 * cb + fr) * 1056 + (2 * ks + (fq >> 1)) * 32 + 16 * (fq & 1));
-                acc[cb] = __builtin_amdgcn_mfma_f32_16x16x32_bf16(fa, ub, acc[cb], 0, 0, 0); } }
+            for (int ks = 0; ks < nks; ks += 2) {
+                if (ks + 1 < nks) S5_LOADK(fa1, ub1, ks + 1);
+                S5_MMK(fa0, ub0);
+                if (ks + 2 < nks) S5_LOADK(fa0, ub0, ks + 2);
+                if (ks + 1 < nks) S5_MMK(fa1, ub1);
+            }
+        }
 #pragma unroll
         for (int kk = 0; kk < 4; ++kk)
 #pragma unroll
-            for (int cb = 0; cb < 4; ++cb) { const bf16x8 hb = *(const LAS bf16x8*)(lds + HP_OFF + (16 * cb + fr) * 272 + 64 * kk + 16 * fq);
-                acc[cb] = __builtin_amdgcn_mfma_f32_16x16x32_bf16(ga[j][kk], hb, acc[cb], 0, 0, 0); }
+            for (int cb = 0; cb < 4; ++cb) acc[cb] = __builtin_amdgcn_mfma_f32_16x16x32_bf16(ga[j][kk], hbv[kk][cb], acc[cb], 0, 0, 0);
 #pragma unroll
         for (int cb = 0; cb < 4; ++cb) { const int tok = (16 * cb + fr) * S5T + tau;
             const v2u uu = *(const LAS v2u*)(lds + U_OFF + (16 * cb + fr) * 1056 + tau * 32 + 8 * fq);
@@ -814,6 +859,8 @@
             *(v2u*)(YS + ((size_t)n * SEQ + tok) * SSMW + g * 16 + 4 * fq) = o; }
     }
     __syncthreads();
+#undef S5_LOADK
+#undef S5_MMK
 #undef S5_LAUNDER
 }
 __device__ __forceinline__ void gmlp_prompt_item(LAS unsigned char* lds, int tid, int lane, int wave, size_t row0, const bf16* VG, const bf16* UG, const float* VST,
@@ -854,29 +901,51 @@
             for (int it = 0; it < 4; ++it) { const int piece = tid + 512 * it; vq[it] = *(const v4u*)(VG + (row0 + (piece & 127)) * GMW + (h + 1) * 128 + 8 * (piece >> 7)); }
 #pragma unroll
             for (int tb = 0; tb < 8; ++tb) { uqn[tb] = *(const v2u*)(UG + (row0 + 16 * tb + fr) * GMW + (h + 1) * 128 + 16 * wave + 4 * fq); biasn[tb] = b_s[(h + 1) * 128 + 16 * tb + fr]; } }
+        bf16x8 bw[12]; float wsv[8];
+        unsigned wlo = (unsigned)(fr * 128 + 8 * fq) * 2u, slo = (unsigned)fr * 4u; asm volatile("" : "+v"(wlo), "+v"(slo));
+        const GAS char* wbase = (const GAS char*)(wsm + (size_t)h * 128 * 128); const GAS char* sbase = (const GAS char*)(wsums + h * 128);
+        { int idx_ = 0;
+#pragma unroll
+          for (int tb = 0; tb < 8; ++tb) {
+#pragma unroll
+              for (int ks = 0; ks <= (tb >> 1); ++ks) if (tb < 6) bw[idx_++] = *(const GAS bf16x8*)(wbase + (tb * 16 * 128 + ks * 32) * 2 + wlo);
+              wsv[tb] = *(const GAS float*)(sbase + tb * 64 + slo); } }
+        const f32x4 gc = *(const GAS f32x4*)(g_v + h * 128 + 16 * wave + 4 * fq), bc = *(const GAS f32x4*)(b_v + h * 128 + 16 * wave + 4 * fq);
         __syncthreads();
         bf16x8 a[4];
 #pragma unroll
         for (int ks = 0; ks < 4; ++ks) a[ks] = *(const LAS bf16x8*)(vT + (16 * wave + fr) * 136 + 32 * ks + 8 * fq);
-        const f32x4 gc = *(const f32x4*)(g_v + h * 128 + 16 * wave + 4 * fq), bc = *(const f32x4*)(b_v + h * 128 + 16 * wave + 4 * fq);
+        f32x4 accs[8];
+        { int idx_ = 0;
+#pragma unroll
+          for (int tb = 0; tb < 6; ++tb) { accs[tb] = (f32x4){0.f, 0.f, 0.f, 0.f};
+#pragma unroll
+              for (int ks = 0; ks <= (tb >> 1); ++ks) accs[tb] = __builtin_amdgcn_mfma_f32_16x16x32_bf16(a[ks], bw[idx_++], accs[tb], 0, 0, 0); } }
+        __builtin_amdgcn_sched_barrier(0);
+        bf16x8 bw2[8];
+#pragma unroll
+        for (int tb = 6; tb < 8; ++tb)
+#pragma unroll
+            for (int ks = 0; ks < 4; ++ks) bw2[(tb - 6) * 4 + ks] = *(const GAS bf16x8*)(wbase + (tb * 16 * 128 + ks * 32) * 2 + wlo);
+        __builtin_amdgcn_sched_barrier(0);
 #pragma unroll
         for (int tb = 0; tb < 8; ++tb) {
-            f32x4 acc = (f32x4){0.f, 0.f, 0.f, 0.f};
-#pragma unroll
-            for (int ks = 0; ks <= (tb >> 1); ++ks) { const bf16x8 b = *(const bf16x8*)(wsm + (size_t)(h * 128 + 16 * tb + fr) * 128 + 32 * ks + 8 * fq);
-                acc = __builtin_amdgcn_mfma_f32_16x16x32_bf16(a[ks], b, acc, 0, 0, 0); }
+            if (tb >= 6) { accs[tb] = (f32x4){0.f, 0.f, 0.f, 0.f};
+#pragma unroll
+                for (int ks = 0; ks < 4; ++ks) accs[tb] = __builtin_amdgcn_mfma_f32_16x16x32_bf16(a[ks], bw2[(tb - 6) * 4 + ks], accs[tb], 0, 0, 0); }
+            const f32x4 acc = accs[tb];
             const int t = 16 * tb + fr;
-            const float wsum = wsums[h * 128 + t];
+            const float wsum = wsv[tb];
             f32x4 y; y[0] = bflo(uq[tb].x) * (gc[0] * acc[0] + bc[0] * wsum + bias[tb]); y[1] = bfhi(uq[tb].x) * (gc[1] * acc[1] + bc[1] * wsum + bias[tb]);
             y[2] = bflo(uq[tb].y) * (gc[2] * acc[2] + bc[2] * wsum + bias[tb]); y[3] = bfhi(uq[tb].y) * (gc[3] * acc[3] + bc[3] * wsum + bias[tb]);
             sq[tb] += (y[0] * y[0] + y[1] * y[1]) + (y[2] * y[2] + y[3] * y[3]);
             v2u o; o.x = pk2(y[0], y[1]); o.y = pk2(y[2], y[3]);
-            *(v2u*)(YCAT + (row0 + t) * DM + 512 + h * 128 + 16 * wave + 4 * fq) = o;
+            *(GAS v2u*)(YCAT + (row0 + t) * DM + 512 + h * 128 + 16 * wave + 4 * fq) = o;
         }
         __syncthreads();
     }
 #pragma unroll
-    for (int tb = 0; tb < 8; ++tb) { float s = sq[tb]; s += __shfl_xor(s, 16); s += __shfl_xor(s, 32); if (fq == 0) red[wave * 128 + 16 * tb + fr] = s; }
+    for (int tb = 0; tb < 8; ++tb) { float s = sq[tb]; s += fshx<16>(s); s += fshx<32>(s); if (fq == 0) red[wave * 128 + 16 * tb + fr] = s; }
     __syncthreads();
     if (tid < 128) { float tot = 0.f;
 #pragma unroll
@@ -995,7 +1064,7 @@
         hv = hv + a; v2u o; o.x = pk2(hv[0], hv[1]); o.y = pk2(hv[2], hv[3]);
         if (WT) __hip_atomic_store((unsigned long long*)(hb + off), (unsigned long long)o.x | ((unsigned long long)o.y << 32), __ATOMIC_RELAXED, __HIP_MEMORY_SCOPE_AGENT); else *(v2u*)(hb + off) = o;
         float sq = (hv[0] * hv[0] + hv[1] * hv[1]) + (hv[2] * hv[2] + hv[3] * hv[3]);
-        sq += __shfl_xor(sq, 1); sq += __shfl_xor(sq, 2); sq += __shfl_xor(sq, 4); sq += __shfl_xor(sq, 8);
+        sq += fshx<1>(sq); sq += fshx<2>(sq); sq += fshx<4>(sq); sq += fshx<8>(sq);
         if ((col >> 2) == 0) { if (WT) __hip_atomic_store(&ssq_out[(size_t)gr * 16 + (gcol0 >> 6)], sq, __ATOMIC_RELAXED, __HIP_MEMORY_SCOPE_AGENT); else ssq_out[(size_t)gr * 16 + (gcol0 >> 6)] = sq; } } };
 struct SF_Glu { LAS float* red; int grow0; const bf16* YS; const float* bias;
     struct Pre {}; __device__ __forceinline__ Pre prefetch(int, int) const { return Pre{}; }
@@ -1065,7 +1134,7 @@
                         x0 = x0 + a0; x1 = x1 + a1;
                         acc[ai][bj][m][0] = x0; acc[ai][bj][m][1] = x1;
                         sq += ((x0[0] * x0[0] + x0[1] * x0[1]) + (x0[2] * x0[2] + x0[3] * x0[3])) + ((x1[0] * x1[0] + x1[1] * x1[1]) + (x1[2] * x1[2] + x1[3] * x1[3])); }
-                    sq += __shfl_xor(sq, 16); sq += __shfl_xor(sq, 32);
+                    sq += fshx<16>(sq); sq += fshx<32>(sq);
                     if (fq == 0) __hip_atomic_store(&ssq_out[(size_t)row * 16 + upn * 4 + wc], sq, __ATOMIC_RELAXED, __HIP_MEMORY_SCOPE_AGENT); }
                 asm volatile("" ::: "memory");
             }
@@ -1107,9 +1176,10 @@
     LAS unsigned char* lds = (LAS unsigned char*)lds_raw;
     volatile LAS unsigned* MISC = (volatile LAS unsigned*)(lds + MISC_OFF);
     const int tid = threadIdx.x, lane = tid & 63, wave = __builtin_amdgcn_readfirstlane(tid >> 6);
-    const int G = gridDim.x, bx = blockIdx.x;
+    const int G0 = gridDim.x, bx0 = blockIdx.x;
+    const int G = G0, bx = bx0;
     const bool FUSED_FINAL = (N_LAUNCHES == 1) && G == (MP / 256) * (DM / 256);
-    unsigned char* ws = args.ws;
+    unsigned char* ws = GPTR(unsigned char, args.ws);
     gu32* ctl = (gu32*)(ws + WS_CTL);
     for (int u = tid; u < (LDS_BYTES - LDSCTL_OFF) / 4; u += NWAVES * 64) ((LAS unsigned*)(lds + LDSCTL_OFF))[u] = 0u;
     __syncthreads();
@@ -1120,7 +1190,7 @@
 #define IN(k) (lo <= (k) && (k) < hi)
 #define BOTH(k) (IN(k) && IN((k) + 1))
 
-#define PHASE_PTRS() unsigned char* ws = args.ws; float* out_ = args.out; asm volatile("" : "+s"(ws), "+s"(out_)); \
+#define PHASE_PTRS() int G = G0, bx = bx0; asm volatile("" : "+s"(G), "+s"(bx)); unsigned char* ws_ = args.ws; float* out__ = args.out; asm volatile("" : "+s"(ws_), "+s"(out__)); unsigned char* ws = GPTR(unsigned char, ws_); float* out_ = GPTR(float, out__); \
     float* hres = out_ + O_Y; bf16* HB = (bf16*)(ws + WS_HB); bf16* PL = (bf16*)(ws + WS_PL); \
     float* VST = (float*)(ws + WS_VST); float* GS = (float*)(ws + WS_GS); \
     bf16* US = (bf16*)(ws + WS_OVL + OV_US); bf16* UG = (bf16*)(ws + WS_OVL + OV_UG); bf16* VG = (bf16*)(ws + WS_OVL + OV_VG); bf16* YS = (bf16*)(ws + WS_OVL + OV_YS); \
@@ -1154,15 +1224,15 @@
             { int tid = threadIdx.x; asm volatile("" : "+v"(tid));
               const int half = G / 2;
               if (bx >= half) s5_build_tables((bx - half) * (NWAVES * 64) + tid, (G - half) * NWAVES * 64, tb, (const float*)(ws + WS_LPOW) + (size_t)L * NG * (S5T + 1) * NP * 2,
-                                              args.in[I_CRE] + (size_t)L * NG * GC * NP, args.in[I_CIM] + (size_t)L * NG * GC * NP,
+                                              GIN(I_CRE) + (size_t)L * NG * GC * NP, GIN(I_CIM) + (size_t)L * NG * GC * NP,
                                               (bf16*)(ws + WS_OVL + OV_FT), (bf16*)(ws + WS_OVL + OV_WT), (bf16*)(ws + WS_OVL + OV_GT)); }
             { int tid = threadIdx.x; asm volatile("" : "+v"(tid));
               const int e0 = bx * (NWAVES * 64) + tid, NE = G * NWAVES * 64;
-              const float* __restrict__ pp = args.in[I_PP] + (size_t)L * MP * PLE; bf16* __restrict__ pbo = PB;
+              const float* __restrict__ pp = GIN(I_PP) + (size_t)L * MP * PLE; bf16* __restrict__ pbo = PB;
 #pragma unroll 4
               for (int e = e0; e < MP * (PLE / 8); e += NE) { const f32x4 a = *(const f32x4*)(pp + (size_t)e * 8), c = *(const f32x4*)(pp + (size_t)e * 8 + 4);
                   v4u o; o.x = pk2(a[0], a[1]); o.y = pk2(a[2], a[3]); o.z = pk2(c[0], c[1]); o.w = pk2(c[2], c[3]); *(v4u*)(pbo + (size_t)e * 8) = o; }
-              const float* psm = args.in[I_PS] + (size_t)L * MS * PLE;
+              const float* psm = GIN(I_PS) + (size_t)L * MS * PLE;
               for (int e = e0; e < MS * (PLE / 8); e += NE) { const f32x4 a = *(const f32x4*)(psm + (size_t)e * 8), c = *(const f32x4*)(psm + (size_t)e * 8 + 4);
                   v4u o; o.x = pk2(a[0], a[1]); o.y = pk2(a[2], a[3]); o.z = pk2(c[0], c[1]); o.w = pk2(c[2], c[3]); *(v4u*)(PB + (size_t)MP * PLE + (size_t)e * 8) = o; }
             }
@@ -1178,19 +1248,19 @@
                     __syncthreads(); p0_convert(args, lds, lane, wave, bx * NWAVES + wave, G * NWAVES, P0_I_LAYER, DEPTH * P0_I_LAYER); __syncthreads(); }
                 if (s_ != 0) continue;
             int tid = threadIdx.x; asm volatile("" : "+v"(tid)); const int lane = tid & 63, wave = __builtin_amdgcn_readfirstlane(tid >> 6);
-            const float* cre = args.in[I_CRE] + (size_t)L * NG * GC * NP; const float* cim = args.in[I_CIM] + (size_t)L * NG * GC * NP; const float* dsk = args.in[I_DSK] + L * SSMW;
+            const float* cre = GIN(I_CRE) + (size_t)L * NG * GC * NP; const float* cim = GIN(I_CIM) + (size_t)L * NG * GC * NP; const float* dsk = GIN(I_DSK) + L * SSMW;
             for (int it = bx; it < NBATCH * NG; it += G) { const int n = it >> 5, g = it & 31;
                 s5_prompt_item_mfma(lds, tid, lane, wave, n, g, US, (const bf16*)(ws + WS_OVL + OV_FT) + (size_t)g * S5T * 512, (const bf16*)(ws + WS_OVL + OV_WT) + (size_t)g * 8 * 16 * 512,
                                     (const bf16*)(ws + WS_OVL + OV_GT) + (size_t)g * S5T * 4 * 512, (const float*)(ws + WS_LPOW) + (((size_t)L * NG + g) * (S5T + 1) + S5T) * NP * 2, dsk + g * 16,
-                                    YS, args.out + O_REP + ((size_t)(L * NBATCH + n) * NG + g) * NP, args.out + O_IMP + ((size_t)(L * NBATCH + n) * NG + g) * NP);
+                                    YS, GPTR(float, args.out) + O_REP + ((size_t)(L * NBATCH + n) * NG + g) * NP, GPTR(float, args.out) + O_IMP + ((size_t)(L * NBATCH + n) * NG + g) * NP);
             }
             for (int it = bx * NWAVES + wave; it < DECB * NG; it += G * NWAVES) { const int g = it & 31, b = it >> 5;
-                s5_sample_wave(lane, b, g, tb, cre, cim, dsk, US, YS, args.in[I_STRE] + (size_t)L * DECB * NG * NP, args.in[I_STIM] + (size_t)L * DECB * NG * NP,
-                               args.out + O_RES + (size_t)L * DECB * NG * NP, args.out + O_IMS + (size_t)L * DECB * NG * NP); }
+                s5_sample_wave(lane, b, g, tb, cre, cim, dsk, US, YS, GIN(I_STRE) + (size_t)L * DECB * NG * NP, GIN(I_STIM) + (size_t)L * DECB * NG * NP,
+                               GPTR(float, args.out) + O_RES + (size_t)L * DECB * NG * NP, GPTR(float, args.out) + O_IMS + (size_t)L * DECB * NG * NP); }
             __syncthreads();
             for (int it = bx; it < 2 * (MP / CHUNK); it += G)
                 gmlp_prompt_item(lds, tid, lane, wave, (size_t)(it >> 1) * CHUNK, VG, UG, VST, (const bf16*)(ws + WS_WSM) + (size_t)L * NH * CHUNK * CHUNK, (const float*)(ws + WS_WSUM) + (size_t)L * NH * CHUNK,
-                                 args.in[I_GV] + L * GMW, args.in[I_BV] + L * GMW, args.in[I_BS] + L * NH * CHUNK, YCAT, (float*)(ws + WS_GQ) + (size_t)(it & 1) * MP, (it & 1) * 2);
+                                 GIN(I_GV) + L * GMW, GIN(I_BV) + L * GMW, GIN(I_BS) + L * NH * CHUNK, YCAT, (float*)(ws + WS_GQ) + (size_t)(it & 1) * MP, (it & 1) * 2);
             }
             if (BOTH(pb + 1)) GRID_BAR();
         }
@@ -1201,19 +1271,19 @@
             const bool split = G >= NGLU + 128;
             if (!split || bx < NGLU) {
                 pg8::Gemm g{YS, (const bf16*)(wl + WO_GLU), MP, SSMW, opq(SSMW)}; pg8::StaticOrder S; S.init(MP, SSMW, split ? NGLU : G, bx);
-                pg8::EpiAct<2> E{YCAT, DM, 0, 0, nullptr, GS, YS, args.in[I_BGLU] + L * SSMW, nullptr};
+                pg8::EpiAct<2> E{YCAT, DM, 0, 0, nullptr, GS, YS, GIN(I_BGLU) + L * SSMW, nullptr};
                 pg8::gemm_phase<pg8::EpiAct<2>, pg8::StaticOrder, PG8_ALIGN, PG8_SP2>(lds, g, S, E);
             }
             {
                 const bf16* wsm = (const bf16*)(ws + WS_WSM) + (size_t)L * NH * CHUNK * CHUNK;
-                const float* g_v = args.in[I_GV] + L * GMW; const float* b_v = args.in[I_BV] + L * GMW; const float* b_s = args.in[I_BS] + L * NH * CHUNK;
+                const float* g_v = GIN(I_GV) + L * GMW; const float* b_v = GIN(I_BV) + L * GMW; const float* b_s = GIN(I_BS) + L * NH * CHUNK;
                 if (!split || bx >= NGLU) for (int k_ = 0; k_ < (split ? 2 : (DECB + 32 + G - 1) / G); ++k_) { const int bz = bx - NGLU;
                     int it; if (split) { it = (bz >= 96) ? (k_ == 0 ? 128 + DECB + (bz - 96) : -1) : (k_ == 0 ? 128 + bz : (bz < 32 ? 128 + 96 + bz : -1)); } else it = 128 + bx + k_ * G;
                     if (it < 0 || it >= 128 + DECB + 32) continue;
-                    if (it < 128 + DECB) gmlp_sample_item(lds, tid, lane, wave, it - 128, VG, UG, args.in[I_WS] + (size_t)L * NH * CHUNK * CHUNK, g_v, b_v, b_s, YCAT, args.out + O_VS + (size_t)L * DECB * DECS * GMW);
+                    if (it < 128 + DECB) gmlp_sample_item(lds, tid, lane, wave, it - 128, VG, UG, GIN(I_WS) + (size_t)L * NH * CHUNK * CHUNK, g_v, b_v, b_s, YCAT, GPTR(float, args.out) + O_VS + (size_t)L * DECB * DECS * GMW);
                     else {
                         const int grow0 = MP + 16 * (it - 128 - DECB); LAS float* red = (LAS float*)lds;
-                        SF_Glu f_{red, grow0, YS, args.in[I_BGLU] + L * SSMW}; small_gemm_tile<512, 1, 8, SSMW, 2, 1>(lds, tid, YS, SSMW, (const bf16*)(wl + WO_GLU), grow0, 0, f_);
+                        SF_Glu f_{red, grow0, YS, GIN(I_BGLU) + L * SSMW}; small_gemm_tile<512, 1, 8, SSMW, 2, 1>(lds, tid, YS, SSMW, (const bf16*)(wl + WO_GLU), grow0, 0, f_);
                         for (int r4 = 0; r4 < 2; ++r4) { const int row = wave * 2 + r4; const LAS f32x4* rp = (const LAS f32x4*)(red + (size_t)row * 516) + lane; const f32x4 a = rp[0], b2 = rp[64];
                             float sq = ((a[0] * a[0] + a[1] * a[1]) + (a[2] * a[2] + a[3] * a[3])) + ((b2[0] * b2[0] + b2[1] * b2[1]) + (b2[2] * b2[2] + b2[3] * b2[3]));
                             const float r = __builtin_amdgcn_rsqf(wave_sum(sq) * (1.0f / 512.0f) + NORM_EPS);
@@ -1227,16 +1297,11 @@
         }
         if (PHON(4) && IN(pb + 3)) {
             PHASE_PTRS();
-            pg8::Gemm g{YCAT, (const bf16*)(wl + WO_OUT), MP, DM, opq(DM)}; pg8::StaticOrder S; S.init(MP, DM, G, bx);
-            pg8::EpiRes<false, true> E{HIN, HB, SB, nullptr, nullptr, 0, (const LAS float*)(lds + RT_OFF), {}, GS, (const float*)(ws + WS_GQ), MP};
+            pg8::Gemm g{YCAT, (const bf16*)(wl + WO_OUT), MP, DM, opq(DM), 0, 0, 0, YCAT + (size_t)MP * DM, DM}; pg8::StaticOrder S; S.init(MP, DM, G, bx);
+            pg8::EpiRes<false, true> E{HIN, HB, SB, nullptr, nullptr, 0, (const LAS float*)(lds + RT_OFF), {}, GS, (const float*)(ws + WS_GQ), MP, MP, (LAS float*)(lds + pg8::XR_OFF + 4096)};
             { int t_ = threadIdx.x; asm volatile("" : "+v"(t_)); pg8::Unit u0_; if (S.next(0, u0_) && t_ < 256) { const size_t row = (size_t)u0_.pm * 256 + t_; const float* GQp = (const float*)(ws + WS_GQ);
                 E.pre.a = *(const f32x4*)(GS + row * 8); E.pre.b = *(const f32x4*)(GS + row * 8 + 4); E.pre.c = (f32x4){GQp[row], GQp[MP + row], 0.f, 0.f}; } }
-            const bool tile_first = ((bx >> 3) & 1) != 0;
-#pragma unroll 1
-            for (int s_ = 0; s_ < 2; ++s_) {
-                if ((s_ == 0) != tile_first) pg8::gemm_phase<pg8::EpiRes<false, true>, pg8::StaticOrder, PG8_ALIGN, PG8_SP2, false>(lds, g, S, E);
-                else { int tid = threadIdx.x; asm volatile("" : "+v"(tid)); SAMPLE_TILES_64_PB(YCAT, DM, (const bf16*)(wl + WO_OUT), DM, 4, (SF_Res<false>{grow0, gcol0, HIN, HB, SB, nullptr, nullptr})); }
-            }
+            pg8::gemm_phase<pg8::EpiRes<false, true>, pg8::StaticOrder, PG8_ALIGN, PG8_SP2, false, true>(lds, g, S, E);
             if (BOTH(pb + 3)) GRID_BAR();
         }
         if (PHON(5) && IN(pb + 4)) {
@@ -1261,32 +1326,23 @@
         }
         if (PHON(6) && IN(pb + 5)) {
             PHASE_PTRS();
-            pg8::Gemm g{HID, (const bf16*)(wl + WO_DN), MP, DM, opq(FF), 256, 131072, (bx & 7) * 8}; pg8::StaticOrder S; S.init(MP, DM, G, bx);
-            pg8::EpiRes<false> E{HB, HB, SA, nullptr, nullptr, 0, nullptr};
-            const bool tile_first = ((bx >> 3) & 1) != 0;
-#pragma unroll 1
-            for (int s_ = 0; s_ < 2; ++s_) {
-                if ((s_ == 0) != tile_first) pg8::gemm_phase<pg8::EpiRes<false>, pg8::StaticOrder, PG8_ALIGN, PG8_SP2, false>(lds, g, S, E);
-                else { int tid = threadIdx.x; asm volatile("" : "+v"(tid)); SAMPLE_TILES_64_PB(HID, FF, (const bf16*)(wl + WO_DN), FF, 2, (SF_Res<false>{grow0, gcol0, HB, HB, SA, nullptr, nullptr})); }
-            }
+            pg8::Gemm g{HID, (const bf16*)(wl + WO_DN), MP, DM, opq(FF), 256, 131072, (bx & 7) * 8, HID + (size_t)MP * FF, FF}; pg8::StaticOrder S; S.init(MP, DM, G, bx);
+            pg8::EpiRes<false> E{HB, HB, SA, nullptr, nullptr, 0, nullptr, {}, nullptr, nullptr, 0, MP, (LAS float*)(lds + pg8::XR_OFF + 4096)};
+            pg8::gemm_phase<pg8::EpiRes<false>, pg8::StaticOrder, PG8_ALIGN, PG8_SP2, false, true>(lds, g, S, E);
             if (BOTH(pb + 5)) GRID_BAR();
         }
         if (PHON(7) && IN(pb + 6)) {
             PHASE_PTRS();
-            pg8::Gemm g{HB, (const bf16*)(wl + WO_PG), MP, DM, opq(DM), 0, 0, (bx & 7) * 2}; pg8::StaticOrder S; S.init(MP, DM, G, bx);
+            pg8::Gemm g{HB, (const bf16*)(wl + WO_PG), MP, DM, opq(DM), 0, 0, (bx & 7) * 2, HB + (size_t)MP * DM, DM}; pg8::StaticOrder S; S.init(MP, DM, G, bx);
             const bool tile_first = ((bx >> 3) & 1) != 0;
             const bool fin = FUSED_FINAL && L == DEPTH - 1;
             if (!fin) {
-                pg8::EpiRes<true> E{HB, HOUT7, SB, SA, PL, 0, (const LAS float*)(lds + RT_OFF)};
+                pg8::EpiRes<true> E{HB, HOUT7, SB, SA, PL, 0, (const LAS float*)(lds + RT_OFF), {}, nullptr, nullptr, 0, MP, (LAS float*)(lds + pg8::XR_OFF + 4096)};
                 { int t_ = threadIdx.x; asm volatile("" : "+v"(t_)); pg8::Unit u0_; if (S.next(0, u0_) && t_ < 256) E.pre = pg8::rtpre_load(SA, u0_.pm * 256 + t_); }
-#pragma unroll 1
-                for (int s_ = 0; s_ < 2; ++s_) {
-                    if ((s_ == 0) != tile_first) pg8::gemm_phase<pg8::EpiRes<true>, pg8::StaticOrder, PG8_ALIGN, PG8_SP2, false>(lds, g, S, E);
-                    else { int tid = threadIdx.x; asm volatile("" : "+v"(tid)); SAMPLE_TILES_64_PB(HB, DM, (const bf16*)(wl + WO_PG), DM, 4, (SF_Res<true>{grow0, gcol0, HB, HOUT7, SB, SA, PL})); }
-                }
+                pg8::gemm_phase<pg8::EpiRes<true>, pg8::StaticOrder, PG8_ALIGN, PG8_SP2, false, true>(lds, g, S, E);
             } else {
                 unsigned* ctlw = (unsigned*)(ws + WS_CTL);
-                pg8::EpiFin E{HB, SB, SA, PL, (const LAS float*)(lds + RT_OFF), (LAS float*)(lds + RT_OFF) + 1024, out_ + O_Y, args.in[I_GFIN], ctlw + CW_FIN, ctlw + CW_BAR, (unsigned)(DM / 256), lds};
+                pg8::EpiFin E{HB, SB, SA, PL, (const LAS float*)(lds + RT_OFF), (LAS float*)(lds + RT_OFF) + 1024, out_ + O_Y, GIN(I_GFIN), ctlw + CW_FIN, ctlw + CW_BAR, (unsigned)(DM / 256), lds};
                 { int t_ = threadIdx.x; asm volatile("" : "+v"(t_)); pg8::Unit u0_; if (S.next(0, u0_) && t_ < 256) E.pre = pg8::rtpre_load(SA, u0_.pm * 256 + t_); }
 #pragma unroll 1
                 for (int s_ = 0; s_ < 2; ++s_) {
@@ -1301,7 +1357,7 @@
                                 if (old == 15u) { __builtin_amdgcn_fence(__ATOMIC_ACQUIRE, "agent"); asm volatile("s_waitcnt vmcnt(0)" ::: "memory"); }
                                 MISC[16] = (old == 15u) ? 1u : 0u; }
                             __syncthreads();
-                            if (MISC[16] != 0u) final_norm_rows(out_ + O_Y, HOUT7, SB, args.in[I_GFIN], MP + 32 * rb, MP + 32 * rb + 32, wave, NWAVES, lane);
+                            if (MISC[16] != 0u) final_norm_rows(out_ + O_Y, HOUT7, SB, GIN(I_GFIN), MP + 32 * rb, MP + 32 * rb + 32, wave, NWAVES, lane);
                             __syncthreads(); }
                     }
                 }
@@ -1311,7 +1367,7 @@
     }
     if (PHON(8) && IN(15) && !FUSED_FINAL) {
         int tid = threadIdx.x; asm volatile("" : "+v"(tid)); const int lane = tid & 63, wave = __builtin_amdgcn_readfirstlane(tid >> 6);
-        final_norm_rows(args.out + O_Y, (const bf16*)(args.ws + WS_OVL), (const float*)(args.ws + ((DEPTH & 1) ? WS_SSQ1 : WS_SSQ0)), args.in[I_GFIN], 0, M, bx * NWAVES + wave, G * NWAVES, lane);
+        final_norm_rows(GPTR(float, args.out) + O_Y, (const bf16*)(GPTR(unsigned char, args.ws) + WS_OVL), (const float*)(GPTR(unsigned char, args.ws) + ((DEPTH & 1) ? WS_SSQ1 : WS_SSQ0)), GIN(I_GFIN), 0, M, bx * NWAVES + wave, G * NWAVES, lane);
     }
     asm volatile("s_waitcnt vmcnt(0)" ::: "memory");
 #undef IN
```

Measured after the change: 1.132 ms, median of 3. -3.9%, faster.
